# Kernel optimization log

Hardware: AMD Instinct MI355X
Metric: run time of the kernel (lower is better)

The kernel has to match this reference:

```python
"""Hybrid autoregressive decoder trunk: 4 pre-RMSNorm residual layers plus a final RMSNorm.

Even layers: FoX forgetting attention (8 heads) and a Mamba-2 SSD mixer (16 heads, 2 B/C groups)
run as parallel head groups. They share one combined input projection and one output projection,
and their branch outputs are concatenated.
Odd layers: HGRN2 gated linear recurrence with state expansion (16 heads, 128x128 state), using a
learned lower bound on the forget gate that grows with layer index.
Every branch carries a Mamba-style SiLU gate path of its own width. There is no separate channel mixer.
All mixers are causal.

Input  x: (BATCH, SEQ, D_MODEL) float32
Output   : (BATCH, SEQ, D_MODEL)
"""
import jax, jax.numpy as jnp
from jax import lax
import numpy as np

D_MODEL = 1024
BATCH = 4
SEQ = 4096
DEPTH = 4

EXPAND = 2
D_MIX = EXPAND * D_MODEL
NORM_EPS = 1e-5

FOX_WIDTH = D_MIX // 2
FOX_HEAD_DIM = 128
FOX_HEADS = FOX_WIDTH // FOX_HEAD_DIM
FOX_BLOCK = 128

SSD_WIDTH = D_MIX - FOX_WIDTH
SSD_HEAD_DIM = 64
SSD_HEADS = SSD_WIDTH // SSD_HEAD_DIM
SSD_GROUPS = 2
SSD_HPG = SSD_HEADS // SSD_GROUPS
SSD_STATE = 128
SSD_CONV = 4
SSD_CHUNK = 128
SSD_CONV_DIM = SSD_WIDTH + 2 * SSD_GROUPS * SSD_STATE

HGRN_WIDTH = D_MIX
HGRN_KEY_DIM = 128
HGRN_HEADS = HGRN_WIDTH // HGRN_KEY_DIM
HGRN_VAL_DIM = HGRN_WIDTH // HGRN_HEADS
HGRN_CHUNK = 64

N_EVEN = (DEPTH + 1) // 2
N_ODD = DEPTH // 2

EVEN_SIZES = [FOX_WIDTH, FOX_WIDTH, FOX_WIDTH, FOX_WIDTH, FOX_HEADS,
              SSD_WIDTH, SSD_CONV_DIM, SSD_HEADS]
EVEN_IN = sum(EVEN_SIZES)
ODD_SIZES = [HGRN_WIDTH, HGRN_WIDTH, HGRN_WIDTH, HGRN_WIDTH]
ODD_IN = sum(ODD_SIZES)


def _split(y, sizes):
    offs = [int(o) for o in np.cumsum(sizes)[:-1]]
    return jnp.split(y, offs, axis=-1)


def rmsnorm(x, w):
    xf = x.astype(jnp.float32)
    y = xf * lax.rsqrt(jnp.mean(xf * xf, axis=-1, keepdims=True) + NORM_EPS)
    return (y * w.astype(jnp.float32)).astype(x.dtype)


def fox_attention(q, k, v, log_f):
    """q,k,v: (B,T,H,Dh); log_f: (B,T,H) float32 log forget gates.
    logit[t,s] = q_t.k_s/sqrt(Dh) + sum_{s<j<=t} log f_j, causal, swept over 128-query blocks."""
    T, Dh = q.shape[1], q.shape[3]
    scale = Dh ** -0.5
    c = jnp.transpose(jnp.cumsum(log_f, axis=1), (0, 2, 1))
    outs = []
    for blk in range(T // FOX_BLOCK):
        s0 = blk * FOX_BLOCK
        s1 = s0 + FOX_BLOCK
        logits = jnp.einsum('bqhd,bkhd->bhqk', q[:, s0:s1], k[:, :s1]).astype(jnp.float32) * scale
        logits = logits + c[:, :, s0:s1, None] - c[:, :, None, :s1]
        causal = jnp.arange(s1)[None, :] <= jnp.arange(s0, s1)[:, None]
        logits = jnp.where(causal, logits, -jnp.inf)
        p = jax.nn.softmax(logits, axis=-1).astype(v.dtype)
        outs.append(jnp.einsum('bhqk,bkhd->bqhd', p, v[:, :s1]))
    return jnp.concatenate(outs, axis=1)


def causal_depthwise_conv(x, w, b):
    """x: (B,T,C); w: (K,C); b: (C,). out[t] = sum_k w[k] x[t-K+1+k] + b."""
    C = x.shape[-1]
    y = lax.conv_general_dilated(x, w.astype(x.dtype)[:, None, :], window_strides=(1,),
                                 padding=[(SSD_CONV - 1, 0)],
                                 dimension_numbers=('NWC', 'WIO', 'NWC'),
                                 feature_group_count=C)
    return y + b.astype(x.dtype)


def segsum(a):
    """a: (...,L) -> (...,L,L) with out[t,s] = sum_{s<j<=t} a_j for s<=t, -inf otherwise."""
    L = a.shape[-1]
    cs = jnp.cumsum(a, axis=-1)
    diff = cs[..., :, None] - cs[..., None, :]
    return jnp.where(jnp.tril(jnp.ones((L, L), dtype=bool)), diff, -jnp.inf)


def ssd_scan(x, dt, A, Bm, Cm):
    """Chunked SSD. x: (B,T,G,J,P); dt: (B,T,G,J) f32; A: (G,J) f32 (<0); Bm,Cm: (B,T,G,N)."""
    f32 = jnp.float32
    Bsz, T, G, J, P = x.shape
    N = Bm.shape[-1]
    Lc = SSD_CHUNK
    nc = T // Lc
    xd = (x.astype(f32) * dt[..., None]).reshape(Bsz, nc, Lc, G, J, P)
    a = (dt * A).reshape(Bsz, nc, Lc, G, J).transpose(0, 3, 4, 1, 2)
    Bc = Bm.astype(f32).reshape(Bsz, nc, Lc, G, N)
    Cc = Cm.astype(f32).reshape(Bsz, nc, Lc, G, N)
    a_cum = jnp.cumsum(a, axis=-1)
    Ldec = jnp.exp(segsum(a))
    cb = jnp.einsum('bclgn,bcsgn->bgcls', Cc, Bc)
    y_diag = jnp.einsum('bgjcls,bcsgjp->bclgjp', cb[:, :, None] * Ldec, xd)
    decay_states = jnp.exp(a_cum[..., -1:] - a_cum).transpose(0, 3, 4, 1, 2)
    states = jnp.einsum('bclgn,bclgjp->bcgjpn', Bc, xd * decay_states[..., None])
    chunk_a = jnp.pad(a_cum[..., -1], [(0, 0), (0, 0), (0, 0), (1, 0)])
    dec_chunk = jnp.exp(segsum(chunk_a))
    states = jnp.pad(states, [(0, 0), (1, 0), (0, 0), (0, 0), (0, 0), (0, 0)])
    new_states = jnp.einsum('bgjzc,bcgjpn->bzgjpn', dec_chunk, states)
    prev_states = new_states[:, :-1]
    out_decay = jnp.exp(a_cum).transpose(0, 3, 4, 1, 2)
    y_off = jnp.einsum('bclgn,bcgjpn->bclgjp', Cc, prev_states) * out_decay[..., None]
    return (y_diag + y_off).reshape(Bsz, T, G, J, P)


def hgrn2_chunk_scan(q, k, v, g):
    """Chunkwise gated linear recurrence S_t = diag(exp g_t) S_{t-1} + k_t v_t^T, o_t = S_t^T q_t.
    q,k,g: (B,T,H,K) f32 (g <= 0); v: (B,T,H,V) f32. Returns (B,T,H,V)."""
    Bsz, T, H, K = q.shape
    V = v.shape[-1]
    Lc = HGRN_CHUNK
    nc = T // Lc

    def to_chunks(a):
        return a.reshape(Bsz, nc, Lc, H, a.shape[-1]).transpose(1, 0, 3, 2, 4)

    causal = jnp.tril(jnp.ones((Lc, Lc), dtype=bool))[:, :, None]

    def step(S, inp):
        qi, ki, vi, gi = inp
        bcum = jnp.cumsum(gi, axis=2)
        diff = bcum[:, :, :, None, :] - bcum[:, :, None, :, :]
        dec = jnp.exp(jnp.where(causal, diff, -jnp.inf))
        attn = jnp.einsum('bhtsk,bhsk->bhts', qi[:, :, :, None, :] * dec, ki)
        o = (jnp.einsum('bhts,bhsv->bhtv', attn, vi)
             + jnp.einsum('bhtk,bhkv->bhtv', qi * jnp.exp(bcum), S))
        b_last = bcum[:, :, -1:, :]
        S = (S * jnp.exp(b_last[:, :, 0, :])[..., None]
             + jnp.einsum('bhsk,bhsv->bhkv', ki * jnp.exp(b_last - bcum), vi))
        return S, o

    S0 = jnp.zeros((Bsz, H, K, V), jnp.float32)
    _, o = lax.scan(step, S0, (to_chunks(q), to_chunks(k), to_chunks(v), to_chunks(g)))
    return o.transpose(1, 0, 3, 2, 4).reshape(Bsz, T, H, V)


def hgrn_lower_bounds(lb_logits):
    """(N_ODD, W) -> monotone lower bounds: cumsum(softmax over layers) minus the first row."""
    p = jax.nn.softmax(lb_logits.astype(jnp.float32), axis=0)
    cs = jnp.cumsum(p, axis=0)
    return cs - cs[0:1]


def even_layer(u, w_in, w_out, f_bias, conv_w, conv_b, dt_bias, A_log, D_skip, ssd_norm_w):
    f32 = jnp.float32
    Bsz, T, _ = u.shape
    q, k, v, gate_a, f_logit, z, xbc, dt_raw = _split(u @ w_in.astype(u.dtype), EVEN_SIZES)
    hs = (Bsz, T, FOX_HEADS, FOX_HEAD_DIM)
    log_f = jax.nn.log_sigmoid(f_logit.astype(f32) + f_bias.astype(f32))
    o_a = fox_attention(q.reshape(hs), k.reshape(hs), v.reshape(hs), log_f)
    o_a = o_a.reshape(Bsz, T, FOX_WIDTH).astype(u.dtype) * jax.nn.silu(gate_a)
    xbc = jax.nn.silu(causal_depthwise_conv(xbc, conv_w, conv_b))
    xs, Bm, Cm = _split(xbc, [SSD_WIDTH, SSD_GROUPS * SSD_STATE, SSD_GROUPS * SSD_STATE])
    xs = xs.reshape(Bsz, T, SSD_GROUPS, SSD_HPG, SSD_HEAD_DIM)
    Bm = Bm.reshape(Bsz, T, SSD_GROUPS, SSD_STATE)
    Cm = Cm.reshape(Bsz, T, SSD_GROUPS, SSD_STATE)
    dt = jax.nn.softplus(dt_raw.astype(f32) + dt_bias.astype(f32)).reshape(Bsz, T, SSD_GROUPS, SSD_HPG)
    A = -jnp.exp(A_log.astype(f32)).reshape(SSD_GROUPS, SSD_HPG)
    y = ssd_scan(xs, dt, A, Bm, Cm) + D_skip.astype(f32).reshape(SSD_GROUPS, SSD_HPG)[:, :, None] * xs.astype(f32)
    y = y.reshape(Bsz, T, SSD_WIDTH).astype(u.dtype) * jax.nn.silu(z)
    y = rmsnorm(y.reshape(Bsz, T, SSD_GROUPS, SSD_WIDTH // SSD_GROUPS),
                ssd_norm_w.reshape(SSD_GROUPS, SSD_WIDTH // SSD_GROUPS)).reshape(Bsz, T, SSD_WIDTH)
    return jnp.concatenate([o_a, y], axis=-1) @ w_out.astype(u.dtype)


def odd_layer(u, w_in, w_out, lb, norm_w):
    f32 = jnp.float32
    Bsz, T, _ = u.shape
    q, f, i, gate = _split(u @ w_in.astype(u.dtype), ODD_SIZES)
    ks = (Bsz, T, HGRN_HEADS, HGRN_KEY_DIM)
    ff = f.astype(f32)
    log_f = jnp.logaddexp(jnp.log(lb), jnp.log1p(-lb) + jax.nn.log_sigmoid(ff))
    k_in = (1.0 - lb) * jax.nn.sigmoid(-ff)
    qf = jax.nn.silu(q.astype(f32))
    o = hgrn2_chunk_scan(qf.reshape(ks), k_in.reshape(ks), i.astype(f32).reshape(Bsz, T, HGRN_HEADS, HGRN_VAL_DIM),
                         log_f.reshape(ks))
    o = rmsnorm(o, norm_w).reshape(Bsz, T, HGRN_WIDTH).astype(u.dtype) * jax.nn.silu(gate)
    return o @ w_out.astype(u.dtype)


def setup_inputs(seed: int = 0) -> dict:
    key = jax.random.key(seed)
    ks = jax.random.split(key, 20)
    f32 = jnp.float32
    nrm = lambda k, s: jax.random.normal(k, s, f32)
    x = nrm(ks[0], (BATCH, SEQ, D_MODEL))
    norm_w = 1.0 + 0.02 * nrm(ks[1], (DEPTH, D_MODEL))
    final_norm_w = 1.0 + 0.02 * nrm(ks[2], (D_MODEL,))
    even_w_in = nrm(ks[3], (N_EVEN, D_MODEL, EVEN_IN)) * D_MODEL ** -0.5
    even_w_out = nrm(ks[4], (N_EVEN, D_MIX, D_MODEL)) * D_MIX ** -0.5
    fox_f_bias = 2.0 + 0.5 * nrm(ks[5], (N_EVEN, FOX_HEADS))
    ssd_conv_w = nrm(ks[6], (N_EVEN, SSD_CONV, SSD_CONV_DIM)) * SSD_CONV ** -0.5
    ssd_conv_b = 0.02 * nrm(ks[7], (N_EVEN, SSD_CONV_DIM))
    log_dt = jax.random.uniform(ks[8], (N_EVEN, SSD_HEADS), f32, np.log(1e-3), np.log(1e-1))
    dt0 = jnp.exp(log_dt)
    ssd_dt_bias = dt0 + jnp.log(-jnp.expm1(-dt0))
    ssd_A_log = jnp.log(jax.random.uniform(ks[9], (N_EVEN, SSD_HEADS), f32, 1.0, 16.0))
    ssd_D = 1.0 + 0.1 * nrm(ks[10], (N_EVEN, SSD_HEADS))
    ssd_norm_w = 1.0 + 0.02 * nrm(ks[11], (N_EVEN, SSD_WIDTH))
    odd_w_in = nrm(ks[12], (N_ODD, D_MODEL, ODD_IN)) * D_MODEL ** -0.5
    odd_w_out = nrm(ks[13], (N_ODD, HGRN_WIDTH, D_MODEL)) * HGRN_WIDTH ** -0.5
    hgrn_lb_logits = 0.5 * nrm(ks[14], (N_ODD, HGRN_WIDTH))
    hgrn_norm_w = 1.0 + 0.02 * nrm(ks[15], (N_ODD, HGRN_VAL_DIM))
    return {"x": x, "norm_w": norm_w, "final_norm_w": final_norm_w,
            "even_w_in": even_w_in, "even_w_out": even_w_out, "fox_f_bias": fox_f_bias,
            "ssd_conv_w": ssd_conv_w, "ssd_conv_b": ssd_conv_b, "ssd_dt_bias": ssd_dt_bias,
            "ssd_A_log": ssd_A_log, "ssd_D": ssd_D, "ssd_norm_w": ssd_norm_w,
            "odd_w_in": odd_w_in, "odd_w_out": odd_w_out,
            "hgrn_lb_logits": hgrn_lb_logits, "hgrn_norm_w": hgrn_norm_w}


def reference(x, norm_w, final_norm_w, even_w_in, even_w_out, fox_f_bias, ssd_conv_w, ssd_conv_b,
              ssd_dt_bias, ssd_A_log, ssd_D, ssd_norm_w, odd_w_in, odd_w_out, hgrn_lb_logits, hgrn_norm_w):
    lbs = hgrn_lower_bounds(hgrn_lb_logits)
    h = x
    for layer in range(DEPTH):
        u = rmsnorm(h, norm_w[layer])
        if layer % 2 == 0:
            e = layer // 2
            h = h + even_layer(u, even_w_in[e], even_w_out[e], fox_f_bias[e], ssd_conv_w[e], ssd_conv_b[e],
                               ssd_dt_bias[e], ssd_A_log[e], ssd_D[e], ssd_norm_w[e])
        else:
            o = layer // 2
            h = h + odd_layer(u, odd_w_in[o], odd_w_out[o], lbs[o].astype(jnp.float32), hgrn_norm_w[o])
    return rmsnorm(h, final_norm_w)
```

## Files before the change

kernel.hip:

```cpp
#include <hip/hip_runtime.h>
#include <cstdio>
#include <cstdint>
namespace pg8 {
#define PG8_LAS __attribute__((address_space(3)))
typedef unsigned short bf16_t;
typedef short bf16x8 __attribute__((ext_vector_type(8)));
typedef float f32x4 __attribute__((ext_vector_type(4)));
typedef unsigned u32x4 __attribute__((ext_vector_type(4)));
constexpr int BM = 256, BK = 64, HALF = 128, HTB = HALF * BK * 2  , STAGE_BYTES = 8 * HTB, NXCD = 8, WGM = 8, RSL_OFF = STAGE_BYTES + 8192  ;

__host__ __device__ __forceinline__ int lds_byte(int r, int c) { const int st = (r >> 4) * 2 + (c >> 5), rr = r & 15, cc = c & 31, ob = rr * 64 + cc * 2; return st * 1024 + (ob ^ (((ob >> 9) & 1) << 5)); }
__host__ __device__ __forceinline__ void stage_rc(int b, int& R, int& C) { const int st = b / 1024, sb = b % 1024, swz = sb ^ (((sb >> 9) & 1) << 5); R = (st >> 1) * 16 + swz / 64; C = (st & 1) * 32 + (swz % 64) / 2; }
__host__ __device__ __forceinline__ int perm32(int rho) { const int n = rho >> 4, i = rho & 15; return 8 * (i >> 2) + 4 * n + (i & 3); }

struct Unit { int pm, pn; };
struct Gemm { const bf16_t* A; const bf16_t* Bt; int M, N, K, lda; };

struct StaticOrder {
    int nM, nN, nwg, G, c, wv;
    __host__ __device__ void init(int M, int N, int G_, int c_) { nM = M / BM; nN = N / BM; nwg = nM * nN; G = G_; c = c_; }
    __host__ __device__ bool next(int i, Unit& u) const {
        const long L = (long)i * G + c; if (L >= nwg) return false;
        int wgid = (int)L; { const int q = nwg / NXCD, r = nwg % NXCD, xcd = wgid % NXCD, off = wgid / NXCD; wgid = (xcd < r ? xcd * (q + 1) : r * (q + 1) + (xcd - r) * q) + off; }
        const int nig = WGM * nN, gid = wgid / nig, fm = gid * WGM, gsz = (nM - fm) < WGM ? (nM - fm) : WGM;
        u.pm = fm + ((wgid % nig) % gsz); u.pn = (wgid % nig) / gsz; return true;
    }
    __device__ __forceinline__ void a_ready(const Unit&) const {}
    __device__ __forceinline__ void done(const Unit&) const {}
};

__device__ __forceinline__ unsigned cvt_pk_bf16(float lo, float hi) { unsigned r; asm volatile("v_cvt_pk_bf16_f32 %0, %1, %2" : "=v"(r) : "v"(lo), "v"(hi)); return r; }
__device__ __forceinline__ float bf_lo(unsigned w) { return __uint_as_float(w << 16); }
__device__ __forceinline__ float bf_hi(unsigned w) { return __uint_as_float(w & 0xffff0000u); }
typedef unsigned u32x2 __attribute__((ext_vector_type(2)));
__device__ __forceinline__ float lane_xor_f(float v, int mask, int lane) { return __int_as_float(__builtin_amdgcn_ds_bpermute((lane ^ mask) << 2, __float_as_int(v))); }

__device__ __forceinline__ float silu_f(float x) { return x * __builtin_amdgcn_rcpf(1.0f + __expf(-x)); }
struct EpiIn {
    static constexpr bool PERM = true, AFTER_DRAIN = false, RSL = true;
    bf16_t* O; int ldc; const float* RS; float* FDt; int fd_tile; int Mrows;
    PG8_LAS float* NP; float* NRM;
    int g_from; bf16_t* G0; bf16_t* G1; int ldg;
    __device__ __forceinline__ void operator()(const f32x4 (&acc)[2][2][4][2], const Unit& u, int wr, int wc, int fr, int fq, const PG8_LAS float* rsl) const {
        const int row0 = u.pm * BM + wr * 64 + fr;
        float rs[2][4];
#pragma unroll
        for (int ai = 0; ai < 2; ++ai)
#pragma unroll
            for (int m = 0; m < 4; ++m) rs[ai][m] = rsl[wr * 64 + fr + ai * HALF + m * 16];
        if (u.pn == fd_tile) {
            if (wc == 0 && fq < 3) {
#pragma unroll
                for (int ai = 0; ai < 2; ++ai)
#pragma unroll
                    for (int m = 0; m < 4; ++m) { const int r = row0 + ai * HALF + m * 16;
#pragma unroll
                        for (int n = 0; n < 2; ++n)
#pragma unroll
                            for (int j = 0; j < 4; ++j) FDt[(size_t)(8 * fq + 4 * n + j) * Mrows + r] = acc[ai][0][m][n][j] * rs[ai][m]; }
            }
            return;
        }
        if (u.pn >= g_from) {
            const int gi = u.pn - g_from; bf16_t* Gb = (gi < 4 ? G0 : G1) + (gi & 3) * BM + wc * 32 + 8 * fq;
#pragma unroll
            for (int ai = 0; ai < 2; ++ai)
#pragma unroll
                for (int m = 0; m < 4; ++m) { bf16_t* rowp = Gb + (size_t)(row0 + ai * HALF + m * 16) * ldg; const float s = rs[ai][m];
#pragma unroll
                    for (int bj = 0; bj < 2; ++bj) { const f32x4 v0 = acc[ai][bj][m][0] * s, v1 = acc[ai][bj][m][1] * s;
                        u32x4 w; w.x = cvt_pk_bf16(silu_f(v0[0]), silu_f(v0[1])); w.y = cvt_pk_bf16(silu_f(v0[2]), silu_f(v0[3])); w.z = cvt_pk_bf16(silu_f(v1[0]), silu_f(v1[1])); w.w = cvt_pk_bf16(silu_f(v1[2]), silu_f(v1[3]));
                        *(u32x4*)(rowp + bj * HALF) = w; } }
            return;
        }
        const int col0 = u.pn * BM + wc * 32 + 8 * fq;
        const bool nrm = NRM != nullptr && u.pn < 8;
#pragma unroll
        for (int ai = 0; ai < 2; ++ai)
#pragma unroll
            for (int m = 0; m < 4; ++m) { bf16_t* rowp = O + (size_t)(row0 + ai * HALF + m * 16) * ldc + col0; const float s = rs[ai][m];
#pragma unroll
                for (int bj = 0; bj < 2; ++bj) { const f32x4 v0 = acc[ai][bj][m][0] * s, v1 = acc[ai][bj][m][1] * s;
                    u32x4 w; w.x = cvt_pk_bf16(v0[0], v0[1]); w.y = cvt_pk_bf16(v0[2], v0[3]); w.z = cvt_pk_bf16(v1[0], v1[1]); w.w = cvt_pk_bf16(v1[2], v1[3]);
                    *(u32x4*)(rowp + bj * HALF) = w;
                    if (nrm) { float p = ((v0[0] * v0[0] + v0[1] * v0[1]) + (v0[2] * v0[2] + v0[3] * v0[3])) + ((v1[0] * v1[0] + v1[1] * v1[1]) + (v1[2] * v1[2] + v1[3] * v1[3]));
                        p += lane_xor_f(p, 16, fq * 16 + fr); p += lane_xor_f(p, 32, fq * 16 + fr);
                        if (fq == 0) NP[(wc * 256 + wr * 64 + fr + ai * HALF + m * 16) * 2 + bj] = p; } } }
        if (nrm) {
            asm volatile("s_waitcnt lgkmcnt(0)" ::: "memory"); __builtin_amdgcn_s_barrier();
            const int wid = wr * 4 + wc, lane = fq * 16 + fr, bjh = wid >> 2, tq = wid & 3, rl = 64 * tq + lane;
            float sq = (NP[(0 * 256 + rl) * 2 + bjh] + NP[(1 * 256 + rl) * 2 + bjh]) + (NP[(2 * 256 + rl) * 2 + bjh] + NP[(3 * 256 + rl) * 2 + bjh]);
#pragma unroll
            for (int o = 1; o < 64; o <<= 1) sq = fmaxf(sq, lane_xor_f(sq, o, lane));
            if (lane == 0) { const int b = u.pm >> 4, j = (u.pm & 15) * 4 + tq, h = (u.pn & 3) * 2 + bjh, which = u.pn < 4 ? 1 : 0;
                NRM[(size_t)(b * 8 + h) * 128 + which * 64 + j] = sqrtf(sq) * 1.003f; }
        }
    }
};
struct EpiGate {
    static constexpr bool PERM = true, AFTER_DRAIN = false, RSL = true;
    bf16_t* O; int ldc; const float* RS; int Mrows;
    __device__ __forceinline__ void operator()(const f32x4 (&acc)[2][2][4][2], const Unit& u, int wr, int wc, int fr, int fq, const PG8_LAS float* rsl) const {
        const int row0 = u.pm * BM + wr * 64 + fr;
        const int col0 = u.pn * BM + wc * 32 + 8 * fq;
        u32x4 ov[2][4][2]; float rs[2][4];
#pragma unroll
        for (int ai = 0; ai < 2; ++ai)
#pragma unroll
            for (int m = 0; m < 4; ++m) { const int r = row0 + ai * HALF + m * 16; rs[ai][m] = rsl[wr * 64 + fr + ai * HALF + m * 16]; const bf16_t* rowp = O + (size_t)r * ldc + col0;
#pragma unroll
                for (int bj = 0; bj < 2; ++bj) ov[ai][m][bj] = *(const u32x4*)(rowp + bj * HALF); }
        asm volatile("" ::: "memory");
#pragma unroll
        for (int ai = 0; ai < 2; ++ai)
#pragma unroll
            for (int m = 0; m < 4; ++m) { const int r = row0 + ai * HALF + m * 16; const float s = rs[ai][m]; bf16_t* rowp = O + (size_t)r * ldc + col0;
#pragma unroll
                for (int bj = 0; bj < 2; ++bj) { const f32x4 g0 = acc[ai][bj][m][0] * s, g1 = acc[ai][bj][m][1] * s; const u32x4 o = ov[ai][m][bj];
                    u32x4 w;
                    w.x = cvt_pk_bf16(bf_lo(o.x) * silu_f(g0[0]), bf_hi(o.x) * silu_f(g0[1])); w.y = cvt_pk_bf16(bf_lo(o.y) * silu_f(g0[2]), bf_hi(o.y) * silu_f(g0[3]));
                    w.z = cvt_pk_bf16(bf_lo(o.z) * silu_f(g1[0]), bf_hi(o.z) * silu_f(g1[1])); w.w = cvt_pk_bf16(bf_lo(o.w) * silu_f(g1[2]), bf_hi(o.w) * silu_f(g1[3]));
                    *(u32x4*)(rowp + bj * HALF) = w; } }
    }
};
struct EpiOut {
    static constexpr bool PERM = true, AFTER_DRAIN = false, RSL = false;
    bf16_t* hi; float* SS; int Mrows; bf16_t* ho; int ho_pitch;
    __device__ __forceinline__ void operator()(const f32x4 (&acc)[2][2][4][2], const Unit& u, int wr, int wc, int fr, int fq, const PG8_LAS float*) const {
        const int row0 = u.pm * BM + wr * 64 + fr, col0 = u.pn * BM + wc * 32 + 8 * fq;
        u32x4 ah[2][4][2];
#pragma unroll
        for (int ai = 0; ai < 2; ++ai)
#pragma unroll
            for (int m = 0; m < 4; ++m) { const size_t off = (size_t)(row0 + ai * HALF + m * 16) * 1024 + col0;
#pragma unroll
                for (int bj = 0; bj < 2; ++bj) ah[ai][m][bj] = *(const u32x4*)(hi + off + bj * HALF); }
        asm volatile("" ::: "memory");
#pragma unroll
        for (int ai = 0; ai < 2; ++ai)
#pragma unroll
            for (int m = 0; m < 4; ++m) { const int r = row0 + ai * HALF + m * 16; const size_t off = (size_t)r * 1024 + col0; float ssq = 0.f;
#pragma unroll
                for (int bj = 0; bj < 2; ++bj) { const u32x4 a = ah[ai][m][bj]; const f32x4 c0 = acc[ai][bj][m][0], c1 = acc[ai][bj][m][1];
                    const float h0 = bf_lo(a.x) + c0[0], h1 = bf_hi(a.x) + c0[1], h2 = bf_lo(a.y) + c0[2], h3 = bf_hi(a.y) + c0[3];
                    const float h4 = bf_lo(a.z) + c1[0], h5 = bf_hi(a.z) + c1[1], h6 = bf_lo(a.w) + c1[2], h7 = bf_hi(a.w) + c1[3];
                    ssq += ((h0 * h0 + h1 * h1) + (h2 * h2 + h3 * h3)) + ((h4 * h4 + h5 * h5) + (h6 * h6 + h7 * h7));
                    { u32x4 nh; nh.x = cvt_pk_bf16(h0, h1); nh.y = cvt_pk_bf16(h2, h3); nh.z = cvt_pk_bf16(h4, h5); nh.w = cvt_pk_bf16(h6, h7); *(u32x4*)(ho + (size_t)r * ho_pitch + col0 + bj * HALF) = nh; } }
                ssq += lane_xor_f(ssq, 16, fq * 16 + fr); ssq += lane_xor_f(ssq, 32, fq * 16 + fr);
                if (fq == 0) SS[(size_t)(u.pn * 4 + wc) * Mrows + r] = ssq; }
    }
};
template <class Epi, class Sched, bool ALIGN_EPI = false, bool SP2 = false>
__device__ __forceinline__ void gemm_phase(PG8_LAS unsigned char* lds, const Gemm g, const Sched& S, const Epi& E) {
    int l_ = __builtin_amdgcn_mbcnt_hi(~0u, __builtin_amdgcn_mbcnt_lo(~0u, 0u)); asm volatile("" : "+v"(l_)); const int wid = S.wv, tid = wid * 64 + l_, lane = tid & 63, wr = wid >> 2, wc = wid & 3, fr = lane & 15, fq = lane >> 4;
    const int K = g.K, nt = K / BK;
    unsigned voffA[2], voffB[2];
#pragma unroll
    for (int i = 0; i < 2; ++i) { int R, C; stage_rc(tid * 16 + i * 8192, R, C); const int Rb = Epi::PERM ? ((R & ~31) + perm32(R & 31)) : R;
        voffA[i] = (unsigned)(R * g.lda + C) * 2u; voffB[i] = (unsigned)(Rb * K + C) * 2u; }
    const size_t kstep = (size_t)(BK * 2);
    const size_t hstepA = (size_t)HALF * g.lda * 2, hstepB = (size_t)HALF * K * 2;
    const size_t tstepA = 2 * hstepA, tstepB = 2 * hstepB;
    const unsigned ldsw = (unsigned)wid * 1024u;
    const int aoff = lds_byte(wr * 64 + fr, fq * 8), boff = lds_byte(wc * 32 + fr, fq * 8);
#define PG8_SA(b, h) (((b) * 2 + (h)) * HTB)
#define PG8_SB(b, h) ((4 + (b) * 2 + (h)) * HTB)
#define PG8_STAGE(bufoff, gbase, voff) do { _Pragma("unroll") for (int _i = 0; _i < 2; ++_i) \
        __builtin_amdgcn_global_load_lds((const unsigned*)((const char*)(gbase) + (voff)[_i]), (PG8_LAS unsigned*)(lds + (bufoff) + ldsw + _i * 8192), 16, 0, 0); } while (0)
#define PG8_LDA(dst, b, h) do { _Pragma("unroll") for (int m = 0; m < 4; ++m) _Pragma("unroll") for (int k = 0; k < 2; ++k) dst[m][k] = *(const PG8_LAS bf16x8*)(lds + PG8_SA(b, h) + aoff + m * 2048 + k * 1024); } while (0)
#define PG8_LDB(dst, b, h) do { _Pragma("unroll") for (int n = 0; n < 2; ++n) _Pragma("unroll") for (int k = 0; k < 2; ++k) dst[n][k] = *(const PG8_LAS bf16x8*)(lds + PG8_SB(b, h) + boff + n * 2048 + k * 1024); } while (0)
#define PG8_MMA(ai, bj, At, Bt) do { __builtin_amdgcn_s_setprio(1); _Pragma("unroll") for (int m = 0; m < 4; ++m) _Pragma("unroll") for (int n = 0; n < 2; ++n) _Pragma("unroll") for (int k = 0; k < 2; ++k) \
        acc[ai][bj][m][n] = __builtin_amdgcn_mfma_f32_16x16x32_bf16(Bt[n][k], At[m][k], acc[ai][bj][m][n], 0, 0, 0); __builtin_amdgcn_s_setprio(0); } while (0)
#define PG8_WAIT_V(n) asm volatile("s_waitcnt vmcnt(" #n ")" ::: "memory")
#define PG8_WAIT_L(n) asm volatile("s_waitcnt lgkmcnt(" #n ")" ::: "memory")
#define PG8_BAR __builtin_amdgcn_s_barrier()
#define PG8_SCHED __builtin_amdgcn_sched_barrier(0)
    Unit cur, nxt; int ui = 0;
    if (!S.next(0, cur)) return;
    f32x4 acc[2][2][4][2];
#pragma unroll
    for (int a = 0; a < 2; ++a)
#pragma unroll
        for (int b = 0; b < 2; ++b)
#pragma unroll
            for (int m = 0; m < 4; ++m)
#pragma unroll
                for (int n = 0; n < 2; ++n) acc[a][b][m][n] = (f32x4){0.f, 0.f, 0.f, 0.f};
    bf16x8 At[4][2], B0[2][2], B1[2][2];
    const char* cA = (const char*)g.A + (size_t)cur.pm * tstepA; const char* cB = (const char*)g.Bt + (size_t)cur.pn * tstepB;
    S.a_ready(cur);
#define PG8_RS_STAGE(pm_, slot_) do { if (wid < 4) __builtin_amdgcn_global_load_lds((const unsigned*)(E.RS + (size_t)(pm_) * BM + wid * 64 + lane), (PG8_LAS unsigned*)(lds + RSL_OFF + (slot_) * 1024 + wid * 256), 4, 0, 0); } while (0)
    if constexpr (Epi::RSL) PG8_RS_STAGE(cur.pm, 0);
    if constexpr (SP2) {
        PG8_STAGE(PG8_SB(0, 0), cB, voffB); PG8_STAGE(PG8_SB(0, 1), cB + hstepB, voffB); PG8_STAGE(PG8_SA(0, 0), cA, voffA); PG8_STAGE(PG8_SA(0, 1), cA + hstepA, voffA);
        if (wr == 1) PG8_BAR;
        PG8_WAIT_V(2); PG8_BAR;
        PG8_STAGE(PG8_SB(1, 0), cB + kstep, voffB); PG8_STAGE(PG8_SA(1, 0), cA + kstep, voffA); PG8_STAGE(PG8_SB(1, 1), cB + hstepB + kstep, voffB);
        PG8_WAIT_V(6); PG8_BAR;
    } else {
        PG8_STAGE(PG8_SB(0, 0), cB, voffB); PG8_STAGE(PG8_SA(0, 0), cA, voffA); PG8_STAGE(PG8_SB(0, 1), cB + hstepB, voffB); PG8_STAGE(PG8_SA(0, 1), cA + hstepA, voffA);
        if (wr == 1) PG8_BAR;
        PG8_WAIT_V(4); PG8_BAR;
        PG8_STAGE(PG8_SB(1, 0), cB + kstep, voffB); PG8_STAGE(PG8_SA(1, 0), cA + kstep, voffA); PG8_STAGE(PG8_SB(1, 1), cB + hstepB + kstep, voffB);
        PG8_WAIT_V(6); PG8_BAR;
    }
    for (;;) {
        const bool has_next = S.next(ui + 1, nxt);
        const char* nA = has_next ? (const char*)g.A + (size_t)nxt.pm * tstepA : cA; const char* nB = has_next ? (const char*)g.Bt + (size_t)nxt.pn * tstepB : cB;
        for (int t = 0; t < nt; t += 2) {
            const bool last = (t == nt - 2);
            const char* a1 = cA + (size_t)(t + 1) * kstep;
            const char* a2 = last ? nA : cA + (size_t)(t + 2) * kstep; const char* b2 = last ? nB : cB + (size_t)(t + 2) * kstep;
            const char* a3 = a2 + kstep; const char* b3 = b2 + kstep;
            if (last && has_next) { S.a_ready(nxt); if constexpr (Epi::RSL) PG8_RS_STAGE(nxt.pm, (ui + 1) & 1); }
            if constexpr (SP2) {
            PG8_LDB(B0, 0, 0); PG8_LDB(B1, 0, 1); PG8_SCHED; PG8_LDA(At, 0, 0); PG8_STAGE(PG8_SA(1, 1), a1 + hstepA, voffA);
            PG8_WAIT_V(8); PG8_WAIT_L(0); PG8_BAR; PG8_MMA(0, 0, At, B0); PG8_MMA(0, 1, At, B1); PG8_BAR; PG8_SCHED;
            PG8_LDA(At, 0, 1); PG8_STAGE(PG8_SB(0, 0), b2, voffB); PG8_STAGE(PG8_SB(0, 1), b2 + hstepB, voffB); PG8_STAGE(PG8_SA(0, 0), a2, voffA);
            PG8_WAIT_V(8); PG8_WAIT_L(0); PG8_BAR; PG8_MMA(1, 0, At, B0); PG8_MMA(1, 1, At, B1); PG8_BAR; PG8_SCHED;
            PG8_LDB(B0, 1, 0); PG8_LDB(B1, 1, 1); PG8_SCHED; PG8_LDA(At, 1, 0); PG8_STAGE(PG8_SA(0, 1), a2 + hstepA, voffA);
            PG8_WAIT_V(8); PG8_WAIT_L(0); PG8_BAR; PG8_MMA(0, 0, At, B0); PG8_MMA(0, 1, At, B1); PG8_BAR; PG8_SCHED;
            PG8_LDA(At, 1, 1); PG8_STAGE(PG8_SB(1, 0), b3, voffB); PG8_STAGE(PG8_SB(1, 1), b3 + hstepB, voffB); PG8_STAGE(PG8_SA(1, 0), a3, voffA);
            PG8_WAIT_V(8); PG8_WAIT_L(0); PG8_BAR; PG8_MMA(1, 0, At, B0); PG8_MMA(1, 1, At, B1); PG8_BAR; PG8_SCHED;
            } else {
            PG8_LDB(B0, 0, 0); PG8_SCHED; PG8_LDA(At, 0, 0); PG8_STAGE(PG8_SA(1, 1), a1 + hstepA, voffA);
            PG8_WAIT_L(8); PG8_BAR; PG8_WAIT_L(0); PG8_MMA(0, 0, At, B0); PG8_BAR; PG8_SCHED;
            PG8_LDB(B1, 0, 1); PG8_STAGE(PG8_SB(0, 0), b2, voffB);
            PG8_BAR; PG8_WAIT_L(0); PG8_MMA(0, 1, At, B1); PG8_BAR;
            PG8_LDA(At, 0, 1); PG8_STAGE(PG8_SA(0, 0), a2, voffA);
            PG8_BAR; PG8_WAIT_L(0); PG8_MMA(1, 0, At, B0); PG8_BAR; PG8_SCHED;
            PG8_STAGE(PG8_SB(0, 1), b2 + hstepB, voffB);
            PG8_WAIT_V(6); PG8_BAR; PG8_MMA(1, 1, At, B1); PG8_BAR;
            PG8_LDB(B0, 1, 0); PG8_SCHED; PG8_LDA(At, 1, 0); PG8_STAGE(PG8_SA(0, 1), a2 + hstepA, voffA);
            PG8_WAIT_L(8); PG8_BAR; PG8_WAIT_L(0); PG8_MMA(0, 0, At, B0); PG8_BAR; PG8_SCHED;
            PG8_LDB(B1, 1, 1); PG8_STAGE(PG8_SB(1, 0), b3, voffB);
            PG8_BAR; PG8_WAIT_L(0); PG8_MMA(0, 1, At, B1); PG8_BAR;
            PG8_LDA(At, 1, 1); PG8_STAGE(PG8_SA(1, 0), a3, voffA);
            PG8_BAR; PG8_WAIT_L(0); PG8_MMA(1, 0, At, B0); PG8_BAR; PG8_SCHED;
            PG8_STAGE(PG8_SB(1, 1), b3 + hstepB, voffB);
            PG8_WAIT_V(6); PG8_BAR; PG8_MMA(1, 1, At, B1); PG8_BAR;
            }
        }
        if constexpr (ALIGN_EPI) { if (wr == 0) PG8_BAR; }
        if constexpr (!Epi::AFTER_DRAIN) { E(acc, cur, wr, wc, fr, fq, (const PG8_LAS float*)(lds + RSL_OFF + (ui & 1) * 1024)); S.done(cur); }
        if (!has_next) break;
#pragma unroll
        for (int a = 0; a < 2; ++a)
#pragma unroll
            for (int b = 0; b < 2; ++b)
#pragma unroll
                for (int m = 0; m < 4; ++m)
#pragma unroll
                    for (int n = 0; n < 2; ++n) acc[a][b][m][n] = (f32x4){0.f, 0.f, 0.f, 0.f};
        cur = nxt; cA = nA; cB = nB; ++ui;
        if constexpr (ALIGN_EPI) { if (wr == 1) PG8_BAR; }
    }
    PG8_WAIT_V(0);
    if constexpr (!ALIGN_EPI) { if (wr == 0) PG8_BAR; }
    PG8_BAR;
    if constexpr (Epi::AFTER_DRAIN) { E.fused(acc, cur, wr, wc, fr, fq, lds, wid, lane); S.done(cur); }
#undef PG8_RS_STAGE
#undef PG8_SA
#undef PG8_SB
#undef PG8_STAGE
#undef PG8_LDA
#undef PG8_LDB
#undef PG8_MMA
#undef PG8_WAIT_V
#undef PG8_WAIT_L
#undef PG8_BAR
#undef PG8_SCHED
}
}
namespace fa {
typedef unsigned short bf16;
typedef short bf16x8 __attribute__((ext_vector_type(8)));
typedef short s16x4 __attribute__((ext_vector_type(4)));
typedef float f32x16 __attribute__((ext_vector_type(16)));
typedef float f32x4 __attribute__((ext_vector_type(4)));
typedef unsigned u32x4 __attribute__((ext_vector_type(4)));
typedef unsigned u32x2 __attribute__((ext_vector_type(2)));
constexpr int D = 128, NW = 8, QBLK = 32, KVBLK = 64, QB = NW * QBLK, SEQ = 4096;
constexpr int PQ = 4160, PO = 2048;
constexpr int SHM_V = KVBLK * D * 2, SHM_K = KVBLK * D * 2;
constexpr int LDS_WS = 2 * SHM_V + 2 * SHM_K, LDS_CS = LDS_WS + NW * 64 * 4, LDS_Q = LDS_CS + SEQ * 4, LDS_ITEM = LDS_Q + NW * (8 - 7) * 1024, LDS_BYTES = LDS_ITEM + 16 + 256;
constexpr int QREG = 8;
constexpr float SCALE = 0.08838834764831845f, THR = 8.f;
#define KSWZ(row, colB) ((row) * 256 + ((colB) ^ (((row) & 7) << 4)))
#define SBAR() __builtin_amdgcn_sched_barrier(0)
__device__ __forceinline__ int v_st(int k, int c) { const int kk = (k & ~0xC) | ((k & 4) << 1) | ((k & 8) >> 1); return ((kk >> 3) * 4 + (c >> 5)) * 512 + ((kk & 7) * 32 + (c & 31)) * 2; }
__device__ __forceinline__ int v_rd_base(int lane) { return ((lane & 3) << 3) | (((lane >> 2) & 3) << 6) | (((lane >> 4) & 1) << 5) | (((lane >> 5) & 1) << 8); }
constexpr int v_rd_off(int d0, int ks, int half) { return d0 * 512 + ks * 4096 + half * 2048; }
__device__ __forceinline__ int crow(int r, int hi) { return (r & 3) + 8 * (r >> 2) + 4 * hi; }
__device__ __forceinline__ unsigned cvtpk(float lo, float hi) {
    unsigned r; asm volatile("v_cvt_pk_bf16_f32 %0, %1, %2" : "=v"(r) : "v"(lo), "v"(hi)); return r;
}
__device__ __forceinline__ bf16x8 pack8(f32x4 a, f32x4 b) {
    u32x4 w = {cvtpk(a[0], a[1]), cvtpk(a[2], a[3]), cvtpk(b[0], b[1]), cvtpk(b[2], b[3])};
    return *reinterpret_cast<bf16x8*>(&w);
}
__device__ __forceinline__ bf16x8 ld8(const unsigned short* p) { return *reinterpret_cast<const bf16x8*>(p); }
__device__ __forceinline__ void mask_tile(f32x16& p0, f32x16& p1, int dq, unsigned W) {
    const float NEG = -__builtin_inff();
#pragma unroll
    for (int r = 0; r < 16; ++r) {
        const int c = (r & 3) + 8 * (r >> 2);
        if ((unsigned)(dq - c) >= W) p0[r] = NEG;
        if ((unsigned)(dq - c - 32) >= W) p1[r] = NEG;
    }
}
__device__ __forceinline__ void partialSM(f32x16& p0, f32x16& p1, float& m_reg, float& mn, float& alpha) {
    float pmax = p0[0]; for (int r = 1; r < 16; ++r) pmax = fmaxf(pmax, p0[r]); for (int r = 0; r < 16; ++r) pmax = fmaxf(pmax, p1[r]);
    { auto rr = __builtin_amdgcn_permlane32_swap(__float_as_uint(pmax), __float_as_uint(pmax), false, false);
      pmax = fmaxf(__uint_as_float(rr[0]), __uint_as_float(rr[1])); }
    constexpr float C2 = 1.4426950408889634f * SCALE;
    if (__builtin_expect(__all((pmax - m_reg) * SCALE <= THR), 1)) { mn = m_reg; alpha = 1.f; }
    else { mn = fmaxf(m_reg, pmax); alpha = __builtin_amdgcn_exp2f((m_reg - mn) * C2); m_reg = mn; }
    const float mnL = -mn * C2;
    for (int r = 0; r < 16; ++r) p0[r] = fmaf(p0[r], C2, mnL); for (int r = 0; r < 16; ++r) p1[r] = fmaf(p1[r], C2, mnL);
    for (int r = 0; r < 16; ++r) p0[r] = __builtin_amdgcn_exp2f(p0[r]);
}
__device__ __forceinline__ void finishSM(f32x16& p0, f32x16& p1, float alpha, float& l_reg, bf16x8& pa0, bf16x8& pa1, bf16x8& pa2, bf16x8& pa3) {
    for (int r = 0; r < 16; ++r) p1[r] = __builtin_amdgcn_exp2f(p1[r]);
    float ps = 0; for (int r = 0; r < 16; ++r) ps += p0[r]; for (int r = 0; r < 16; ++r) ps += p1[r];
    { auto rr = __builtin_amdgcn_permlane32_swap(__float_as_uint(ps), __float_as_uint(ps), false, false);
      ps = __uint_as_float(rr[0]) + __uint_as_float(rr[1]); }
    l_reg = l_reg * alpha + ps;
#define PK4(P, B_, OUT) do { unsigned a0 = cvtpk(P[B_+0], P[B_+1]), a1 = cvtpk(P[B_+2], P[B_+3]);                          \
        unsigned b0 = cvtpk(P[B_+4], P[B_+5]), b1 = cvtpk(P[B_+6], P[B_+7]);                                             \
        auto r0 = __builtin_amdgcn_permlane32_swap(a0, b0, false, false); auto r1 = __builtin_amdgcn_permlane32_swap(a1, b1, false, false); \
        u32x4 w = {r0[0], r1[0], r0[1], r1[1]}; OUT = *reinterpret_cast<bf16x8*>(&w); } while (0)
    PK4(p0, 0, pa0); PK4(p0, 8, pa1); PK4(p1, 0, pa2); PK4(p1, 8, pa3);
#undef PK4
}
template <int KB>
__device__ __forceinline__ void qkt(f32x16& p0, f32x16& p1, const char* K_lds, const float* nck, int r32, int hi, const bf16x8* qr, const char* q_lds) {
#pragma unroll
    for (int g = 0; g < 4; ++g) { const f32x4 a = *(const f32x4*)(nck + 8 * g + 4 * hi), b = *(const f32x4*)(nck + 32 + 8 * g + 4 * hi);
#pragma unroll
        for (int j = 0; j < 4; ++j) { p0[4 * g + j] = a[j]; p1[4 * g + j] = b[j]; } }
    const char* kb[4];
#pragma unroll
    for (int dd = 0; dd < 4; ++dd) kb[dd] = K_lds + KB * SHM_K + KSWZ(r32, (dd * 16 + hi * 8) * 2);
#pragma unroll
    for (int d0 = 0; d0 < 8; ++d0) { const char* a = kb[d0 & 3] + (d0 >> 2) * 128;
        bf16x8 b0 = *reinterpret_cast<const bf16x8*>(a);
        bf16x8 b1 = *reinterpret_cast<const bf16x8*>(a + 32 * 256);
        const bf16x8 qf = d0 < QREG ? qr[d0] : *reinterpret_cast<const bf16x8*>(q_lds + (d0 - QREG) * 1024);
        p0 = __builtin_amdgcn_mfma_f32_32x32x16_bf16(b0, qf, p0, 0, 0, 0);
        p1 = __builtin_amdgcn_mfma_f32_32x32x16_bf16(b1, qf, p1, 0, 0, 0); }
}
template <int VB, bool SK>
__device__ __forceinline__ void pv_tile(f32x16* o, int vb0, bf16x8 pa0, bf16x8 pa1, bf16x8 pa2, bf16x8 pa3, bool act) {
    if (SK && !act) return;
#define TRRD(dst, off) asm volatile("ds_read_b64_tr_b16 %0, %1 offset:%2" : "=&v"(dst) : "v"(vb0), "i"(off) : "memory")
#define PV_D0(d0) do { s16x4 l0, l1, l2, l3, h0, h1, h2, h3; constexpr int b_ = VB * SHM_V + v_rd_off(d0, 0, 0);     \
        TRRD(l0, b_); TRRD(h0, b_ + 2048); TRRD(l1, b_ + 4096); TRRD(h1, b_ + 6144); TRRD(l2, b_ + 8192); TRRD(h2, b_ + 10240); TRRD(l3, b_ + 12288); TRRD(h3, b_ + 14336); \
        asm volatile("s_waitcnt lgkmcnt(0)" ::: "memory"); SBAR();                 \
        o[d0] = __builtin_amdgcn_mfma_f32_32x32x16_bf16(pa0, (bf16x8){l0[0], l0[1], l0[2], l0[3], h0[0], h0[1], h0[2], h0[3]}, o[d0], 0, 0, 0);   \
        o[d0] = __builtin_amdgcn_mfma_f32_32x32x16_bf16(pa1, (bf16x8){l1[0], l1[1], l1[2], l1[3], h1[0], h1[1], h1[2], h1[3]}, o[d0], 0, 0, 0);   \
        o[d0] = __builtin_amdgcn_mfma_f32_32x32x16_bf16(pa2, (bf16x8){l2[0], l2[1], l2[2], l2[3], h2[0], h2[1], h2[2], h2[3]}, o[d0], 0, 0, 0);   \
        o[d0] = __builtin_amdgcn_mfma_f32_32x32x16_bf16(pa3, (bf16x8){l3[0], l3[1], l3[2], l3[3], h3[0], h3[1], h3[2], h3[3]}, o[d0], 0, 0, 0); } while (0)
    PV_D0(0); PV_D0(1); PV_D0(2); PV_D0(3);
#undef PV_D0
#undef TRRD
}
struct BlockRef { const bf16* Q; const bf16* K; const bf16* V; const bf16* G; bf16* O; int P0; int jlo; int bh; int jw; };
struct Seam { bf16x8 qr[8]; bf16x8 st_v0, st_v1, st_k0, st_k1; };
#define ROW(p, k0, rr) ((p) + (size_t)((k0) + (rr)) * PQ + sc)
#define VMW() asm volatile("s_waitcnt vmcnt(0)" ::: "memory")
#define VMWN(n) asm volatile("s_waitcnt vmcnt(%0)" :: "i"(n) : "memory")
#define SLOAD_H(Kp, Vp, k0) do { S.st_v0 = ld8(ROW(Vp, k0, sr)); S.st_v1 = ld8(ROW(Vp, k0, 32 + sr)); S.st_k0 = ld8(ROW(Kp, k0, sr)); S.st_k1 = ld8(ROW(Kp, k0, 32 + sr)); } while (0)
#define SWRITE_HK(bf) do { *(bf16x8*)(K_lds + (bf) * SHM_K + kws) = S.st_k0; *(bf16x8*)(K_lds + (bf) * SHM_K + kws + 32 * 256) = S.st_k1; } while (0)
#define SWRITE_HV(bf) do { *(bf16x8*)(V_lds + (bf) * SHM_V + vst0) = S.st_v0; *(bf16x8*)(V_lds + (bf) * SHM_V + vst1) = S.st_v1; } while (0)
#define SWRITE_H(bf) do { SWRITE_HV(bf); SWRITE_HK(bf); } while (0)
__device__ __forceinline__ void fox_prime(const BlockRef& cur, char* lds, Seam& S, int tid) {
    const int wid = __builtin_amdgcn_readfirstlane(tid >> 6), lane = tid & 63, r32 = lane & 31, hi = lane >> 5;
    const int sr = tid >> 4, sc = (tid & 15) * 8, kws = KSWZ(sr, sc * 2); char* K_lds = lds + 2 * SHM_V;
#pragma unroll
    for (int d0 = 0; d0 < 8; ++d0) S.qr[d0] = ld8(cur.Q + (size_t)(wid * QBLK + r32) * PQ + d0 * 16 + hi * 8);
    SLOAD_H(cur.K, cur.V, cur.P0 + 3 * KVBLK); VMW(); SWRITE_HK(0);
    __syncthreads();
}
__device__ __forceinline__ void fox_block(const BlockRef& cur, const BlockRef& nxt, char* lds, Seam& S, int tid, const float* ncs_next  ) {
    const int wid = __builtin_amdgcn_readfirstlane(tid >> 6), lane = tid & 63, r32 = lane & 31, hi = lane >> 5;
    const int NT = cur.P0 / KVBLK + 4 - cur.jlo;
    const unsigned W = 1u << 30;
    const int koff = cur.jlo * KVBLK, klo_w = (cur.jw - cur.jlo) * KVBLK;
    const int qlo = cur.P0 - koff + wid * QBLK, qm = qlo + r32 - 4 * hi;
    char* V_lds = lds; char* K_lds = lds + 2 * SHM_V;
    float* ws = (float*)(lds + LDS_WS) + wid * 64; float* li_l = ws, * al_l = ws + 32;
    const float* cs_l = (const float*)(lds + LDS_CS) + koff;
    float m_reg = -1e30f, l_reg = 0; f32x16 o[4] = {};
    const int sr = tid >> 4, sc = (tid & 15) * 8, vst0 = v_st(sr, sc), vst1 = v_st(32 + sr, sc), kws = KSWZ(sr, sc * 2);
    const int vb0 = (int)(uintptr_t)V_lds + v_rd_base(lane);
    char* q_lds = lds + LDS_Q + wid * (8 - QREG) * 1024 + lane * 16;
    const bf16* Kh = cur.K + (size_t)koff * PQ; const bf16* Vh = cur.V + (size_t)koff * PQ;
#define RESC(a) do { if (__any((a) < 1.f)) { if (hi == 0) al_l[r32] = (a); asm volatile("s_waitcnt lgkmcnt(0)" ::: "memory");              \
                     for (int d_ = 0; d_ < 4; ++d_) for (int r = 0; r < 16; ++r) o[d_][r] *= al_l[crow(r, hi)]; } } while (0)
#define KBASE(t) ((NT - 1 - (t)) * KVBLK)
#define ACT(t) (KBASE(t) <= qlo + QBLK - 1 && KBASE(t) >= klo_w)
#define MASKT(P0_, P1_, t) do { const int kb_ = KBASE(t); if (kb_ + KVBLK - 1 > qlo) mask_tile(P0_, P1_, qm - kb_, W); } while (0)
#define SEAM_K0() do { VMWN(8); SWRITE_HK(0); SBAR(); } while (0)
    f32x16 pA0, pA1, pB0, pB1; float mnA, mnB, alA, alB; bf16x8 pa0, pa1, pa2, pa3;
    SWRITE_HV(0);
#pragma unroll
    for (int d0 = QREG; d0 < 8; ++d0) *(bf16x8*)(q_lds + (d0 - QREG) * 1024) = S.qr[d0];
    SBAR();
    if (NT > 1) SLOAD_H(Kh, Vh, KBASE(1));
    SBAR(); if (ACT(0)) { qkt<0>(pA0, pA1, K_lds, cs_l + KBASE(0), r32, hi, S.qr, q_lds);
        MASKT(pA0, pA1, 0); partialSM(pA0, pA1, m_reg, mnA, alA); } else { alA = 1.f; mnA = m_reg; }
    if (NT > 1) { VMW(); SWRITE_H(1); }
    __syncthreads();
#define HALF_STEP(PX0, PX1, mnX, alX, PY0, PY1, alY, t, KB, VB, SB) do {                                                      \
        SBAR(); if ((t) + 1 < NT) { SLOAD_H(Kh, Vh, KBASE((t) + 1)); SBAR(); }     \
        const bool ax_ = ACT(t), ay_ = ACT((t) - 1);                                                                          \
        if (ax_) qkt<KB>(PX0, PX1, K_lds, cs_l + KBASE(t), r32, hi, S.qr, q_lds);                                        \
        if (ay_) finishSM(PY0, PY1, alY, l_reg, pa0, pa1, pa2, pa3); SBAR();                                                  \
        if (ay_) pv_tile<VB, false>(o, vb0, pa0, pa1, pa2, pa3, true);                                                        \
        if (ax_) { MASKT(PX0, PX1, (t)); partialSM(PX0, PX1, m_reg, mnX, alX); } else { alX = 1.f; mnX = m_reg; }             \
        __syncthreads();                                                                                                      \
        if ((t) + 1 < NT) { VMW(); SWRITE_H(SB); }                                                                            \
        RESC(alX); __syncthreads(); } while (0)
    for (int t = 1; t + 1 < NT; t += 2) {
        HALF_STEP(pB0, pB1, mnB, alB, pA0, pA1, alA, t, 1, 0, 0);
        HALF_STEP(pA0, pA1, mnA, alA, pB0, pB1, alB, t + 1, 0, 1, 1);
    }
    const bool even = (NT & 1) == 0;
    const bool aL_ = ACT(NT - 1), aA_ = even ? ACT(NT - 2) : aL_;
    if (even) { SBAR(); if (aL_) qkt<1>(pB0, pB1, K_lds, cs_l + KBASE(NT - 1), r32, hi, S.qr, q_lds); SBAR(); }
    SLOAD_H(nxt.K, nxt.V, nxt.P0 + 3 * KVBLK); SBAR();
#pragma unroll
    for (int d0 = 0; d0 < 8; ++d0) S.qr[d0] = ld8(nxt.Q + (size_t)(wid * QBLK + r32) * PQ + d0 * 16 + hi * 8);
    SBAR();
    if (aA_) finishSM(pA0, pA1, alA, l_reg, pa0, pa1, pa2, pa3); SBAR();
    if (aA_) pv_tile<0, false>(o, vb0, pa0, pa1, pa2, pa3, true);
    if (even) { if (aL_) { MASKT(pB0, pB1, NT - 1); partialSM(pB0, pB1, m_reg, mnB, alB); } else { alB = 1.f; mnB = m_reg; } __syncthreads(); RESC(alB);
        if (aL_) { finishSM(pB0, pB1, alB, l_reg, pa0, pa1, pa2, pa3); SBAR(); pv_tile<1, false>(o, vb0, pa0, pa1, pa2, pa3, true); } }
    SBAR(); SEAM_K0();
    if (ncs_next) { const f32x4* src_ = (const f32x4*)ncs_next; f32x4* dst_ = (f32x4*)(lds + LDS_CS);
        dst_[tid] = src_[tid]; dst_[tid + 512] = src_[tid + 512]; }
    if (hi == 0) li_l[r32] = l_reg; asm volatile("s_waitcnt lgkmcnt(0)" ::: "memory");
    float rli[16];
#pragma unroll
    for (int r = 0; r < 16; ++r) rli[r] = __builtin_amdgcn_rcpf(li_l[crow(r, hi)]);
    typedef float f32x2_t __attribute__((ext_vector_type(2))); typedef __bf16 bf16x2_t __attribute__((ext_vector_type(2)));
#define FA_CVT(lo_, hi_) __builtin_bit_cast(unsigned, __builtin_convertvector((f32x2_t){lo_, hi_}, bf16x2_t))
    { const unsigned selx = (r32 & 1) ? 0x03020706u : 0x05040100u;
      const bool b1 = (r32 & 2) != 0;
      bf16* Ow = cur.O + (size_t)(wid * QBLK + 4 * hi + (r32 & 3)) * PO + (r32 & ~3);
      const bf16* Gw = cur.G + (size_t)(wid * QBLK + 4 * hi + (r32 & 3)) * PQ + (r32 & ~3);
      u32x2 gl[4][4];
#pragma unroll
      for (int g4 = 0; g4 < 4; ++g4)
#pragma unroll
          for (int d0 = 0; d0 < 4; ++d0) gl[g4][d0] = *(const u32x2*)(Gw + (size_t)(8 * g4) * PQ + d0 * 32);
#pragma unroll
      for (int g4 = 0; g4 < 4; ++g4)
#pragma unroll
          for (int d0 = 0; d0 < 4; ++d0) {
              const unsigned w01 = FA_CVT(o[d0][4 * g4] * rli[4 * g4], o[d0][4 * g4 + 1] * rli[4 * g4 + 1]), w23 = FA_CVT(o[d0][4 * g4 + 2] * rli[4 * g4 + 2], o[d0][4 * g4 + 3] * rli[4 * g4 + 3]);
              const unsigned n01 = (unsigned)__builtin_amdgcn_update_dpp(0, (int)w01, 0xB1, 0xF, 0xF, false), n23 = (unsigned)__builtin_amdgcn_update_dpp(0, (int)w23, 0xB1, 0xF, 0xF, false);
              const unsigned a = __builtin_amdgcn_perm(n01, w01, selx), bq = __builtin_amdgcn_perm(n23, w23, selx);
              const unsigned x = b1 ? a : bq;
              const unsigned y = (unsigned)__builtin_amdgcn_update_dpp(0, (int)x, 0x4E, 0xF, 0xF, false);
              const u32x2 ov = b1 ? (u32x2){y, bq} : (u32x2){a, y}; const u32x2 gv = gl[g4][d0];
#define FA_LO(w_) __uint_as_float((w_) << 16)
#define FA_HI(w_) __uint_as_float((w_) & 0xffff0000u)
              const u32x2 og = (u32x2){FA_CVT(FA_LO(ov.x) * FA_LO(gv.x), FA_HI(ov.x) * FA_HI(gv.x)), FA_CVT(FA_LO(ov.y) * FA_LO(gv.y), FA_HI(ov.y) * FA_HI(gv.y))};
#undef FA_LO
#undef FA_HI
              *(u32x2*)(Ow + (size_t)(8 * g4) * PO + d0 * 32) = og; }
    }
#undef FA_CVT
    __syncthreads();
#undef RESC
#undef KBASE
#undef ACT
#undef MASKT
#undef SEAM_K0
#undef HALF_STEP
}
#undef ROW
#undef VMW
#undef VMWN
#undef SLOAD_H
#undef SWRITE_HK
#undef SWRITE_HV
#undef SWRITE_H
__device__ __forceinline__ int fox_jlo(const float* ncs, const float* KN, const float* QN, int qb, int lane, int wid, int& jw) {
    float qn = 0.f, kd = 0.f;
#pragma unroll
    for (int i = 0; i < 4; ++i) { qn = fmaxf(qn, QN[4 * qb + i]); kd = fmaxf(kd, KN[4 * qb + i]); }
    float a_ = qn * (KN[lane] + kd); asm volatile("" : "+v"(a_));
    const float ce = ncs[64 * lane + 63];
    const float bound = SCALE * (a_ + (ce - ncs[qb * QB]));
    const float bound_w = SCALE * (a_ + (ce - ncs[qb * QB + QBLK * wid]));
    const bool need = lane >= 4 * qb || !(bound < -30.0f);
    const bool need_w = lane >= 4 * qb || !(bound_w < -30.0f);
    jw = (int)__builtin_ctzll(__ballot(need_w));
    return (int)__builtin_ctzll(__ballot(need));
}
__device__ __forceinline__ BlockRef fox_ref(int item, int lane, int wid, const int* ord, const bf16* Y2, const float* CSR, const float* NRM, bf16* AO) {
    BlockRef r; int k, qb; const int x = item >> 6, i = item & 63;
    if (i < 48) { k = i / 12; qb = 15 - (i - k * 12); } else { const int j = i - 48; k = j >> 2; qb = 3 - (j & 3); }
    const int rank = k == 0 ? x : k == 1 ? 15 - x : k == 2 ? 16 + x : 31 - x;
    const int bh = __builtin_amdgcn_readfirstlane(ord[rank]), b = bh >> 3, h = bh & 7;
    const bf16* base = Y2 + (size_t)b * SEQ * PQ + h * D;
    int jw_; r.bh = bh; r.P0 = qb * QB; r.jlo = __builtin_amdgcn_readfirstlane(fox_jlo(CSR + (size_t)bh * SEQ, NRM + (size_t)bh * 128, NRM + (size_t)bh * 128 + 64, qb, lane, wid, jw_)); { const int j0_ = __builtin_amdgcn_readfirstlane(jw_); r.jw = j0_ < r.jlo ? r.jlo : j0_; }
    r.Q = base + (size_t)r.P0 * PQ; r.K = base + 1024; r.V = base + 2048; r.G = r.Q + 3072; r.O = AO + ((size_t)b * SEQ + r.P0) * PO + h * D;
    return r;
}
__device__ __forceinline__ int fox_fetch(unsigned* qc  , int x, int lane) {
    unsigned i0 = 0; if (lane == 0) i0 = __hip_atomic_fetch_add(qc + x * 64, 1u, __ATOMIC_RELAXED, __HIP_MEMORY_SCOPE_AGENT);
    i0 = __builtin_amdgcn_readfirstlane(i0);
    if (i0 < 64u) return x * 64 + (int)i0;
    for (int tries = 0; tries < 8; ++tries) {
        unsigned cv = 64u; if (lane < 8) cv = __hip_atomic_load(qc + lane * 64, __ATOMIC_RELAXED, __HIP_MEMORY_SCOPE_AGENT);
        const unsigned m = (unsigned)__builtin_amdgcn_ballot_w64(cv < 64u) & 0xffu;
        if (m == 0u) return -1;
        const unsigned rot = ((m >> x) | (m << (8 - x))) & 0xffu;
        const int y = (x + __builtin_ctz(rot)) & 7;
        unsigned iy = 0; if (lane == 0) iy = __hip_atomic_fetch_add(qc + y * 64, 1u, __ATOMIC_RELAXED, __HIP_MEMORY_SCOPE_AGENT);
        iy = __builtin_amdgcn_readfirstlane(iy);
        if (iy < 64u) return y * 64 + (int)iy;
    }
    return -1;
}
__device__ __forceinline__ void fox_phase(char* lds, int tid, int bid, int G, const bf16* Y2, const float* CSR, const float* NRM, bf16* AO, unsigned* qcnt) {
    (void)bid; (void)G;
    volatile int* slot = (volatile int*)(lds + LDS_ITEM); const int lane = tid & 63;
    const int xcd = (int)(__builtin_amdgcn_s_getreg((3 << 11) | 20) & 7u);
    float* rk = (float*)(lds + LDS_ITEM + 16); int* ord = (int*)(lds + LDS_ITEM + 16 + 128);
    if (tid < 32) rk[tid] = CSR[(size_t)tid * SEQ + SEQ - 1];
    __syncthreads();
    if (tid < 32) { const float r = rk[tid]; int c = 0;
        for (int j = 0; j < 32; ++j) { const float rj = rk[j]; c += (rj < r || (rj == r && j < tid)) ? 1 : 0; }
        ord[c] = tid; }
    if (tid < 64) { const int it_ = fox_fetch(qcnt, xcd, lane); if (lane == 0) slot[0] = it_; }
    __syncthreads();
    const int item0 = __builtin_amdgcn_readfirstlane(slot[0]);
    if (item0 < 0) return;
    BlockRef cur = fox_ref(item0, lane, __builtin_amdgcn_readfirstlane(tid >> 6), ord, Y2, CSR, NRM, AO);
    { const f32x4* src = (const f32x4*)(CSR + (size_t)cur.bh * SEQ); f32x4* dst = (f32x4*)(lds + LDS_CS); dst[tid] = src[tid]; dst[tid + 512] = src[tid + 512]; }
    Seam S;
    fox_prime(cur, lds, S, tid);
    for (;;) {
        if (tid < 64) { const int it_ = fox_fetch(qcnt, xcd, lane); if (lane == 0) slot[1] = it_; }
        __syncthreads();
        const int nitem = __builtin_amdgcn_readfirstlane(slot[1]); const bool last = nitem < 0;
        int tid2 = tid; asm volatile("" : "+v"(tid2));
        const BlockRef nxt = last ? cur : fox_ref(nitem, tid2 & 63, __builtin_amdgcn_readfirstlane(tid2 >> 6), ord, Y2, CSR, NRM, AO);
        fox_block(cur, nxt, lds, S, tid2, (!last && nxt.bh != cur.bh) ? CSR + (size_t)nxt.bh * SEQ : nullptr);
        if (last) break;
        cur = nxt;
    }
}
__device__ __forceinline__ void fox_norms(int gw, int ngw, int lane, const bf16* Y2, float* NRM) {
    for (int task = gw; task < 32 * 2 * 64; task += ngw) {
        const int j = task & 63, which = (task >> 6) & 1, bh = task >> 7, b = bh >> 3, h = bh & 7;
        const bf16* p = Y2 + ((size_t)b * SEQ + 64 * j + lane) * PQ + (which ? 0 : 1024) + h * D;
        float s = 0.f;
#pragma unroll
        for (int i = 0; i < 16; ++i) { const u32x4 v = *(const u32x4*)(p + 8 * i);
            const float a0 = __uint_as_float(v.x << 16), a1 = __uint_as_float(v.x & 0xffff0000u), a2 = __uint_as_float(v.y << 16), a3 = __uint_as_float(v.y & 0xffff0000u),
                        a4 = __uint_as_float(v.z << 16), a5 = __uint_as_float(v.z & 0xffff0000u), a6 = __uint_as_float(v.w << 16), a7 = __uint_as_float(v.w & 0xffff0000u);
            s += (a0 * a0 + a1 * a1) + (a2 * a2 + a3 * a3) + (a4 * a4 + a5 * a5) + (a6 * a6 + a7 * a7); }
#pragma unroll
        for (int o = 1; o < 64; o <<= 1) s = fmaxf(s, __int_as_float(__builtin_amdgcn_ds_bpermute((lane ^ o) << 2, __float_as_int(s))));
        if (lane == 0) NRM[(size_t)bh * 128 + which * 64 + j] = sqrtf(s) * 1.0001f;
    }
}
#undef KSWZ
#undef SBAR
}
namespace hg {
typedef unsigned short bf16;
typedef short bf16x8 __attribute__((ext_vector_type(8)));
typedef float f32x4 __attribute__((ext_vector_type(4)));
typedef unsigned u32x4 __attribute__((ext_vector_type(4)));
typedef unsigned u32x2 __attribute__((ext_vector_type(2)));
typedef float f2 __attribute__((ext_vector_type(2)));
constexpr int T = 4096, NSEG = 4, SEGLEN = T / NSEG, NCH = SEGLEN / 64, PY = 6144;
constexpr int LQ = 136, LS = 72, LO = 132;
constexpr int O_QX = 0, O_KX = O_QX + 64 * LQ * 2, O_KT = O_KX + 64 * LQ * 2, O_VT = O_KT + 128 * LS * 2, O_AM = O_VT + 128 * LS * 2, O_TOT = O_AM + 64 * LS * 2, O_E1 = O_TOT + 4096, O_E2 = O_E1 + 512,
              O_OSTF = O_E2 + 512, O_NW = O_OSTF + 64 * LO * 4, O_OSTF1 = O_NW + 512, LDS_BYTES = O_OSTF1 + 64 * LO * 4;
constexpr float LOG2E = 1.4426950408889634f;
typedef float f32x2_t __attribute__((ext_vector_type(2))); typedef __bf16 bf16x2_t __attribute__((ext_vector_type(2)));
__device__ __forceinline__ unsigned cvtpk(float lo, float hi) { f32x2_t v = {lo, hi}; bf16x2_t b = __builtin_convertvector(v, bf16x2_t); return __builtin_bit_cast(unsigned, b); }
__device__ __forceinline__ f2 ex2(f2 x) { return (f2){__builtin_amdgcn_exp2f(x.x), __builtin_amdgcn_exp2f(x.y)}; }
__device__ __forceinline__ f2 rcp2(f2 x) { return (f2){__builtin_amdgcn_rcpf(x.x), __builtin_amdgcn_rcpf(x.y)}; }
__device__ __forceinline__ f2 lg2(f2 x) { return (f2){__builtin_amdgcn_logf(x.x), __builtin_amdgcn_logf(x.y)}; }
__device__ __forceinline__ f2 max2(f2 a, float b) { return (f2){fmaxf(a.x, b), fmaxf(a.y, b)}; }
__device__ __forceinline__ f2 min2(f2 a, float b) { return (f2){fminf(a.x, b), fminf(a.y, b)}; }
__device__ __forceinline__ f2 clamp2(f2 a, float lim) { return (f2){fminf(fmaxf(a.x, -lim), lim), fminf(fmaxf(a.y, -lim), lim)}; }
__device__ __forceinline__ f2 bf2(unsigned w) { return (f2){__uint_as_float(w << 16), __uint_as_float(w & 0xffff0000u)}; }
__device__ __forceinline__ unsigned pk2(f2 v) { return cvtpk(v.x, v.y); }
#define HG_BAR() __syncthreads()

template <bool STATE_ONLY>
__device__ __forceinline__ void hgrn_stream(char* lds, int tid, int stream, bf16* Y, const float* lbl, int oi, const float* nw, float* SLOC, float* DSEG, const bf16* GA = nullptr, const bf16* GB = nullptr, bf16* Yo = nullptr, int po = PY) {
    const int lane = tid & 63, w = __builtin_amdgcn_readfirstlane(tid >> 6), c = lane & 15, q = lane >> 4;
    const int seg = stream & 3, h = (stream >> 2) & 15, b = stream >> 6;
    if (STATE_ONLY && seg == NSEG - 1) return;
    f2 lbv = (f2){0.f, 0.f};
    if (oi == 1) { const float2 l0 = *(const float2*)(lbl + h * 128 + 2 * lane), l1 = *(const float2*)(lbl + 2048 + h * 128 + 2 * lane);
        lbv = (f2){1.0f / (1.0f + __builtin_amdgcn_exp2f((l0.x - l1.x) * LOG2E)), 1.0f / (1.0f + __builtin_amdgcn_exp2f((l0.y - l1.y) * LOG2E))}; }
    const f2 oml = 1.0f - lbv;
    const size_t row0 = (size_t)b * T + (size_t)seg * SEGLEN;
    bf16* Yq = Y + row0 * PY + h * 128; const bf16* Yf = Yq + 2048; const bf16* Yv = Yq + 4096;
    f32x4 S[8];
#pragma unroll
    for (int i = 0; i < 8; ++i) S[i] = (f32x4){0.f, 0.f, 0.f, 0.f};
    if (!STATE_ONLY && seg > 0) {
        const int s0 = stream - seg;
        float sl[3][32]; f32x4 dd[3][8];
#pragma unroll
        for (int k = 0; k < 3; ++k) { const int sp = seg - 3 + k, spc = sp < 0 ? 0 : sp;
            const float* slp = SLOC + (size_t)(s0 + spc) * 16384 + w * 64 + lane; const float* dg = DSEG + (size_t)(s0 + spc) * 128;
#pragma unroll
            for (int i = 0; i < 8; ++i) { dd[k][i] = *(const f32x4*)(dg + 16 * i + 4 * q);
#pragma unroll
                for (int r = 0; r < 4; ++r) sl[k][i * 4 + r] = slp[(size_t)(i * 4 + r) * 512]; } }
#pragma unroll
        for (int k = 0; k < 3; ++k) { const bool valid = seg - 3 + k >= 0;
#pragma unroll
            for (int i = 0; i < 8; ++i)
#pragma unroll
                for (int r = 0; r < 4; ++r) S[i][r] = S[i][r] * dd[k][i][r] + (valid ? sl[k][i * 4 + r] : 0.f); }
    }
    if (!STATE_ONLY && tid < 128) ((float*)(lds + O_NW))[tid] = nw[tid];
    f2 bseg; { float one_ = 1.f; asm volatile("" : "+v"(one_)); bseg = (f2){one_, one_}; }
    unsigned qraw[8], fraw[8]; u32x4 vraw[2];
    unsigned fraw2[STATE_ONLY ? 8 : 1]; u32x4 vraw2[STATE_ONLY ? 2 : 1];
#define HG_LOADX(cc, FR, VR) do { const size_t r_ = (size_t)(cc) * 64; \
        _Pragma("unroll") for (int j = 0; j < 8; ++j) { FR[j] = *(const unsigned*)(Yf + (r_ + 8 * w + j) * PY + 2 * lane); if (!STATE_ONLY) qraw[j] = *(const unsigned*)(Yq + (r_ + 8 * w + j) * PY + 2 * lane); } \
        _Pragma("unroll") for (int i = 0; i < 2; ++i) VR[i] = *(const u32x4*)(Yv + (r_ + 2 * (tid >> 4) + i) * PY + (tid & 15) * 8); } while (0)
    const bf16* Gu = STATE_ONLY ? nullptr : (h < 8 ? GA : GB) + row0 * 1024 + (h & 7) * 128;
    auto chunk = [&](const int ch, unsigned (&fr)[8], u32x4 (&vr)[2], const int ld_ch) {
        u32x4 gt0, gt1;
        if (!STATE_ONLY) { const bf16* gp = Gu + (size_t)ch * 64 * 1024; const int go = (tid >> 3) * 1024 + (tid & 7) * 16; gt0 = *(const u32x4*)(gp + go); gt1 = *(const u32x4*)(gp + go + 8); }
        f2 fj[8], kin[8], qs[8];
        float* TOT = (float*)(lds + O_TOT);
        { f2 tot;
#pragma unroll
          for (int j = 0; j < 8; ++j) { const f2 e = ex2(min2(bf2(fr[j]) * (-LOG2E), 64.f)), sig = rcp2(1.0f + e);
              fj[j] = lbv + oml * sig; kin[j] = oml - oml * sig; tot = j == 0 ? fj[0] : tot * fj[j];
              if (!STATE_ONLY) { const f2 qq = bf2(qraw[j]); qs[j] = qq * rcp2(1.0f + ex2(min2(qq * (-LOG2E), 64.f))); } }
          *(f2*)(TOT + w * 128 + 2 * lane) = tot; }
        HG_BAR();
        { const int s2 = tid >> 4, v0 = (tid & 15) * 8;
          unsigned* vt = (unsigned*)((bf16*)(lds + O_VT) + v0 * LS + ((((s2 >> 2) ^ (tid & 7)) & 7) << 3) + 2 * (s2 & 3));
          vt[0 * (LS / 2)] = (vr[0].x & 0xffffu) | (vr[1].x << 16); vt[1 * (LS / 2)] = (vr[0].x >> 16) | (vr[1].x & 0xffff0000u);
          vt[2 * (LS / 2)] = (vr[0].y & 0xffffu) | (vr[1].y << 16); vt[3 * (LS / 2)] = (vr[0].y >> 16) | (vr[1].y & 0xffff0000u);
          vt[4 * (LS / 2)] = (vr[0].z & 0xffffu) | (vr[1].z << 16); vt[5 * (LS / 2)] = (vr[0].z >> 16) | (vr[1].z & 0xffff0000u);
          vt[6 * (LS / 2)] = (vr[0].w & 0xffffu) | (vr[1].w << 16); vt[7 * (LS / 2)] = (vr[0].w >> 16) | (vr[1].w & 0xffff0000u); }
        if (ld_ch < NCH) HG_LOADX(ld_ch, fr, vr);
        f2 lo4, hi4, part; { float one_ = 1.f; asm volatile("" : "+v"(one_)); part = (f2){one_, one_}; }
#pragma unroll
        for (int g8 = 0; g8 < 8; ++g8) { const f2 t_ = *(const f2*)(TOT + g8 * 128 + 2 * lane); if (g8 == 0) lo4 = t_; else if (g8 < 4) lo4 *= t_; else if (g8 == 4) hi4 = t_; else hi4 *= t_;
            const bool in_ = STATE_ONLY ? (g8 > w) : (w < 4 ? (g8 > w && g8 < 4) : (g8 >= 4 && g8 < w)); if (in_) part *= t_; }
        if (w == 0) {
            if (STATE_ONLY) { const f2 tt = lo4 * hi4; bseg *= tt; *(f2*)((float*)(lds + O_E1) + 2 * lane) = tt; }
            else { *(f2*)((float*)(lds + O_E1) + 2 * lane) = lo4; *(f2*)((float*)(lds + O_E2) + 2 * lane) = hi4; } }
        { f2 kt[8];
          const float TINY = 7.888609052210118e-31f;
          if (STATE_ONLY) {
              f2 s = part;
#pragma unroll
              for (int j = 7; j >= 0; --j) { kt[j] = kin[j] * s; s *= fj[j]; }
          } else {
              unsigned* QX = (unsigned*)((bf16*)(lds + O_QX) + (8 * w) * LQ + 2 * lane); unsigned* KX = (unsigned*)((bf16*)(lds + O_KX) + (8 * w) * LQ + 2 * lane);
              if (w < 4) { f2 s = part;
#pragma unroll
                  for (int j = 7; j >= 0; --j) { const f2 uc = max2(s, TINY), ed = rcp2(uc); kt[j] = kin[j] * uc; QX[j * (LQ / 2)] = pk2(qs[j] * ed); KX[j * (LQ / 2)] = pk2(kt[j]); s *= fj[j]; }
              } else { f2 p = part;
#pragma unroll
                  for (int j = 0; j < 8; ++j) { p *= fj[j]; const f2 wc = max2(p, TINY); kt[j] = kin[j] * rcp2(wc); QX[j * (LQ / 2)] = pk2(qs[j] * wc); KX[j * (LQ / 2)] = pk2(kt[j]); } }
          }
          u32x4* kd = (u32x4*)((bf16*)(lds + O_KT) + (2 * lane) * LS + 8 * w);
          kd[0] = (u32x4){cvtpk(kt[0].x, kt[1].x), cvtpk(kt[2].x, kt[3].x), cvtpk(kt[4].x, kt[5].x), cvtpk(kt[6].x, kt[7].x)};
          *(u32x4*)((bf16*)kd + LS) = (u32x4){cvtpk(kt[0].y, kt[1].y), cvtpk(kt[2].y, kt[3].y), cvtpk(kt[4].y, kt[5].y), cvtpk(kt[6].y, kt[7].y)}; }
        HG_BAR();
        f32x4 O[4];
        if (!STATE_ONLY) {
            for (int ti = w; ti < 12; ti += 8) {
                int I, J; if (ti < 1) { I = 0; J = 0; } else if (ti < 3) { I = 1; J = ti - 1; } else if (ti < 6) { I = 2; J = ti - 3; } else if (ti < 10) { I = 3; J = ti - 6; } else { I = (ti - 10) * 2; J = I + 1; }
                f32x4 acc = (f32x4){0.f, 0.f, 0.f, 0.f};
                if (ti < 10) {
                    const bf16* Kt = (const bf16*)(lds + O_KX) + (16 * J + c) * LQ + 8 * q; const bf16* Qt = (const bf16*)(lds + O_QX) + (16 * I + c) * LQ + 8 * q;
                    bf16x8 ka[4], qa[4];
#pragma unroll
                    for (int ks = 0; ks < 4; ++ks) { ka[ks] = *(const bf16x8*)(Kt + 32 * ks); qa[ks] = *(const bf16x8*)(Qt + 32 * ks); }
                    __builtin_amdgcn_sched_barrier(0);
#pragma unroll
                    for (int ks = 0; ks < 4; ++ks) acc = __builtin_amdgcn_mfma_f32_16x16x32_bf16(ka[ks], qa[ks], acc, 0, 0, 0);
                    if (I == J) {
#pragma unroll
                        for (int r = 0; r < 4; ++r) if (4 * q + r > c) acc[r] = 0.f; }
                }
                *(u32x2*)((bf16*)(lds + O_AM) + (16 * I + c) * LS + 16 * J + 4 * q) = (u32x2){cvtpk(acc[0], acc[1]), cvtpk(acc[2], acc[3])};
            }
            HG_BAR();
        }
        const bf16* VTw = (const bf16*)(lds + O_VT) + (16 * w + c) * LS; const int vsw = (2 * w + (c >> 3)) & 7;
        const float* E1 = (const float*)(lds + O_E1);
        if (!STATE_ONLY) {
            f32x4 e1[8]; u32x4 qa[4][4];
            const bf16x8 bv0 = *(const bf16x8*)(VTw + 8 * (q ^ vsw)), bv1 = *(const bf16x8*)(VTw + 8 * ((4 + q) ^ vsw));
#pragma unroll
            for (int kt_ = 0; kt_ < 8; ++kt_) e1[kt_] = *(const f32x4*)(E1 + 16 * kt_ + 4 * q);
#pragma unroll
            for (int ks = 0; ks < 4; ++ks)
#pragma unroll
                for (int mt = 0; mt < 4; ++mt) { const bf16* qh = (const bf16*)(lds + O_QX) + (16 * mt + c) * LQ + 32 * ks + 4 * q;
                    const u32x2 a0 = *(const u32x2*)qh, a1 = *(const u32x2*)(qh + 16); qa[ks][mt] = (u32x4){a0.x, a0.y, a1.x, a1.y}; }
            __builtin_amdgcn_sched_barrier(0);
#pragma unroll
            for (int kt_ = 0; kt_ < 8; ++kt_) S[kt_] = S[kt_] * e1[kt_];
#pragma unroll
            for (int mt = 0; mt < 4; ++mt) O[mt] = (f32x4){0.f, 0.f, 0.f, 0.f};
#pragma unroll
            for (int ks = 0; ks < 4; ++ks) {
                const u32x4 sb = (u32x4){cvtpk(S[2 * ks][0], S[2 * ks][1]), cvtpk(S[2 * ks][2], S[2 * ks][3]), cvtpk(S[2 * ks + 1][0], S[2 * ks + 1][1]), cvtpk(S[2 * ks + 1][2], S[2 * ks + 1][3])};
                const bf16x8 bS = __builtin_bit_cast(bf16x8, sb);
#pragma unroll
                for (int mt = 0; mt < 4; ++mt) O[mt] = __builtin_amdgcn_mfma_f32_16x16x32_bf16(__builtin_bit_cast(bf16x8, qa[ks][mt]), bS, O[mt], 0, 0, 0);
            }
            __builtin_amdgcn_sched_barrier(0);
            bf16x8 am[6], kh[8][2]; f32x4 e2[8];
#pragma unroll
            for (int mt = 0; mt < 4; ++mt) { const bf16* amp = (const bf16*)(lds + O_AM) + (16 * mt + c) * LS + 8 * q;
                am[mt] = *(const bf16x8*)amp; if (mt >= 2) am[2 + mt] = *(const bf16x8*)(amp + 32); }
#pragma unroll
            for (int kt_ = 0; kt_ < 4; ++kt_) { const bf16* khp = (const bf16*)(lds + O_KT) + (16 * kt_ + c) * LS + 8 * q; kh[kt_][0] = *(const bf16x8*)khp; kh[kt_][1] = *(const bf16x8*)(khp + 32); }
            __builtin_amdgcn_sched_barrier(0);
#pragma unroll
            for (int mt = 0; mt < 4; ++mt) { O[mt] = __builtin_amdgcn_mfma_f32_16x16x32_bf16(am[mt], bv0, O[mt], 0, 0, 0);
                if (mt >= 2) O[mt] = __builtin_amdgcn_mfma_f32_16x16x32_bf16(am[2 + mt], bv1, O[mt], 0, 0, 0); }
#pragma unroll
            for (int kt_ = 4; kt_ < 8; ++kt_) { const bf16* khp = (const bf16*)(lds + O_KT) + (16 * kt_ + c) * LS + 8 * q; kh[kt_][0] = *(const bf16x8*)khp; kh[kt_][1] = *(const bf16x8*)(khp + 32); }
            { const float* E2 = (const float*)(lds + O_E2);
#pragma unroll
              for (int kt_ = 0; kt_ < 8; ++kt_) e2[kt_] = *(const f32x4*)(E2 + 16 * kt_ + 4 * q); }
            __builtin_amdgcn_sched_barrier(0);
#pragma unroll
            for (int kt_ = 0; kt_ < 8; ++kt_) { S[kt_] = __builtin_amdgcn_mfma_f32_16x16x32_bf16(kh[kt_][0], bv0, S[kt_], 0, 0, 0);
                S[kt_] = __builtin_amdgcn_mfma_f32_16x16x32_bf16(kh[kt_][1], bv1, S[kt_], 0, 0, 0); }
#pragma unroll
            for (int kt_ = 0; kt_ < 8; ++kt_) S[kt_] = S[kt_] * e2[kt_];
        } else {
            const bf16x8 bv0 = *(const bf16x8*)(VTw + 8 * (q ^ vsw)), bv1 = *(const bf16x8*)(VTw + 8 * ((4 + q) ^ vsw));
#pragma unroll
            for (int kt_ = 0; kt_ < 8; ++kt_) S[kt_] = S[kt_] * *(const f32x4*)(E1 + 16 * kt_ + 4 * q);
#pragma unroll
            for (int kt_ = 0; kt_ < 8; ++kt_) { const bf16* khp = (const bf16*)(lds + O_KT) + (16 * kt_ + c) * LS + 8 * q;
                S[kt_] = __builtin_amdgcn_mfma_f32_16x16x32_bf16(*(const bf16x8*)khp, bv0, S[kt_], 0, 0, 0);
                S[kt_] = __builtin_amdgcn_mfma_f32_16x16x32_bf16(*(const bf16x8*)(khp + 32), bv1, S[kt_], 0, 0, 0); }
        }
        if (!STATE_ONLY) {
            float* OS = (float*)(lds + O_OSTF);
#pragma unroll
            for (int mt = 0; mt < 4; ++mt)
#pragma unroll
                for (int r = 0; r < 4; ++r) OS[(16 * mt + 4 * q + r) * LO + 16 * w + c] = O[mt][r];
            HG_BAR();
            const int t = tid >> 3, v0 = (tid & 7) * 16; const float* orow = OS + t * LO + v0;
            f32x4 x[4]; float ss = 0.f;
#pragma unroll
            for (int i = 0; i < 4; ++i) { x[i] = *(const f32x4*)(orow + 4 * i); ss += (x[i][0] * x[i][0] + x[i][1] * x[i][1]) + (x[i][2] * x[i][2] + x[i][3] * x[i][3]); }
            ss += __int_as_float(__builtin_amdgcn_update_dpp(0, __float_as_int(ss), 0xB1, 0xF, 0xF, false));
            ss += __int_as_float(__builtin_amdgcn_update_dpp(0, __float_as_int(ss), 0x4E, 0xF, 0xF, false));
            ss += __int_as_float(__builtin_amdgcn_ds_swizzle(__float_as_int(ss), 0x101F));
            const float rs = rsqrtf(ss * (1.0f / 128.0f) + 1e-5f);
            u32x4 o0, o1; const float* wv = (const float*)(lds + O_NW) + v0;
#define HG_G(w_, i_) ((i_) ? __uint_as_float((w_) & 0xffff0000u) : __uint_as_float((w_) << 16))
            o0.x = cvtpk(x[0][0] * rs * wv[0] * HG_G(gt0.x, 0), x[0][1] * rs * wv[1] * HG_G(gt0.x, 1)); o0.y = cvtpk(x[0][2] * rs * wv[2] * HG_G(gt0.y, 0), x[0][3] * rs * wv[3] * HG_G(gt0.y, 1));
            o0.z = cvtpk(x[1][0] * rs * wv[4] * HG_G(gt0.z, 0), x[1][1] * rs * wv[5] * HG_G(gt0.z, 1)); o0.w = cvtpk(x[1][2] * rs * wv[6] * HG_G(gt0.w, 0), x[1][3] * rs * wv[7] * HG_G(gt0.w, 1));
            o1.x = cvtpk(x[2][0] * rs * wv[8] * HG_G(gt1.x, 0), x[2][1] * rs * wv[9] * HG_G(gt1.x, 1)); o1.y = cvtpk(x[2][2] * rs * wv[10] * HG_G(gt1.y, 0), x[2][3] * rs * wv[11] * HG_G(gt1.y, 1));
            o1.z = cvtpk(x[3][0] * rs * wv[12] * HG_G(gt1.z, 0), x[3][1] * rs * wv[13] * HG_G(gt1.z, 1)); o1.w = cvtpk(x[3][2] * rs * wv[14] * HG_G(gt1.w, 0), x[3][3] * rs * wv[15] * HG_G(gt1.w, 1));
#undef HG_G
            bf16* dst = (Yo ? Yo : Yq) + ((size_t)ch * 64 + t) * po + v0;
            *(u32x4*)dst = o0; *(u32x4*)(dst + 8) = o1;
        }
    };
    if (STATE_ONLY) {
        HG_LOADX(0, fraw, vraw); HG_LOADX(1, fraw2, vraw2);
        for (int ch = 0; ch < NCH; ch += 2) { chunk(ch, fraw, vraw, ch + 2); chunk(ch + 1, (unsigned (&)[8])fraw2, (u32x4 (&)[2])vraw2, ch + 3); }
    } else {
        HG_LOADX(0, fraw, vraw);
        for (int ch = 0; ch < NCH; ++ch) chunk(ch, fraw, vraw, ch + 1);
    }
    if (STATE_ONLY) {
        float* sl = SLOC + (size_t)stream * 16384 + w * 64 + lane;
#pragma unroll
        for (int i = 0; i < 8; ++i)
#pragma unroll
            for (int r = 0; r < 4; ++r) sl[(size_t)(i * 4 + r) * 512] = S[i][r];
        if (w == 0) *(f2*)(DSEG + (size_t)stream * 128 + 2 * lane) = bseg;
    }
#undef HG_LOADX
}

__device__ __forceinline__ void hgrn_state128(char* lds, int tid, int stream, const bf16* Y, const float* lbl, int oi, float* SLOC, float* DSEG) {
    const int lane = tid & 63, w = __builtin_amdgcn_readfirstlane(tid >> 6), c = lane & 15, q = lane >> 4;
    const int seg = stream & 3, h = (stream >> 2) & 15, b = stream >> 6;
    if (seg == NSEG - 1) return;
    constexpr int CH = 128, NC = SEGLEN / CH, L2 = CH + 8, P_KT = 0, P_VT = P_KT + 128 * L2 * 2, P_TOT = P_VT + 128 * L2 * 2, P_E1 = P_TOT + 4096;
    f2 lbv = (f2){0.f, 0.f};
    if (oi == 1) { const float2 l0 = *(const float2*)(lbl + h * 128 + 2 * lane), l1 = *(const float2*)(lbl + 2048 + h * 128 + 2 * lane);
        lbv = (f2){1.0f / (1.0f + __builtin_amdgcn_exp2f((l0.x - l1.x) * LOG2E)), 1.0f / (1.0f + __builtin_amdgcn_exp2f((l0.y - l1.y) * LOG2E))}; }
    const f2 oml = 1.0f - lbv;
    const size_t row0 = (size_t)b * T + (size_t)seg * SEGLEN;
    const bf16* Yf = Y + row0 * PY + h * 128 + 2048; const bf16* Yv = Yf + 2048;
    f32x4 S[8];
#pragma unroll
    for (int i = 0; i < 8; ++i) S[i] = (f32x4){0.f, 0.f, 0.f, 0.f};
    f2 bseg; { float one_ = 1.f; asm volatile("" : "+v"(one_)); bseg = (f2){one_, one_}; }
    unsigned fr[16]; u32x4 vr[4];
#define HA_LOAD(cc) do { const size_t r_ = (size_t)(cc) * CH; \
        _Pragma("unroll") for (int j = 0; j < 16; ++j) fr[j] = *(const unsigned*)(Yf + (r_ + 16 * w + j) * PY + 2 * lane); \
        _Pragma("unroll") for (int i = 0; i < 4; ++i) vr[i] = *(const u32x4*)(Yv + (r_ + 4 * (tid >> 4) + i) * PY + (tid & 15) * 8); } while (0)
    HA_LOAD(0);
    float* TOT = (float*)(lds + P_TOT); float* E1 = (float*)(lds + P_E1);
    for (int ch = 0; ch < NC; ++ch) {
        f2 fj[16], kin[16];
        { f2 tot;
#pragma unroll
          for (int j = 0; j < 16; ++j) { const f2 e = ex2(bf2(fr[j]) * (-LOG2E)), sig = rcp2(1.0f + e);
              fj[j] = lbv + oml * sig; kin[j] = oml - oml * sig; tot = j == 0 ? fj[0] : tot * fj[j]; }
          *(f2*)(TOT + w * 128 + 2 * lane) = tot; }
        __syncthreads();
        { const int s4 = tid >> 4, v0 = (tid & 15) * 8;
          bf16* vt = (bf16*)(lds + P_VT) + v0 * L2 + ((((s4 >> 1) ^ (tid & 7)) & 15) << 3) + 4 * (s4 & 1);
#define HA_VW(i_, comp, hi_) *(u32x2*)(vt + (i_) * L2) = (hi_) ? (u32x2){(vr[0].comp >> 16) | (vr[1].comp & 0xffff0000u), (vr[2].comp >> 16) | (vr[3].comp & 0xffff0000u)} \
                                                              : (u32x2){(vr[0].comp & 0xffffu) | (vr[1].comp << 16), (vr[2].comp & 0xffffu) | (vr[3].comp << 16)}
          HA_VW(0, x, 0); HA_VW(1, x, 1); HA_VW(2, y, 0); HA_VW(3, y, 1); HA_VW(4, z, 0); HA_VW(5, z, 1); HA_VW(6, w, 0); HA_VW(7, w, 1);
#undef HA_VW
        }
        if (ch + 1 < NC) HA_LOAD(ch + 1);
        f2 tt, part; { float one_ = 1.f; asm volatile("" : "+v"(one_)); part = (f2){one_, one_}; }
#pragma unroll
        for (int g8 = 0; g8 < 8; ++g8) { const f2 t_ = *(const f2*)(TOT + g8 * 128 + 2 * lane); tt = g8 == 0 ? t_ : tt * t_; if (g8 > w) part *= t_; }
        if (w == 0) { bseg *= tt; *(f2*)(E1 + 2 * lane) = tt; }
        { f2 kt[16]; f2 s = part;
#pragma unroll
          for (int j = 15; j >= 0; --j) { kt[j] = kin[j] * s; s *= fj[j]; }
          u32x4* kd = (u32x4*)((bf16*)(lds + P_KT) + (2 * lane) * L2 + 16 * w);
          kd[0] = (u32x4){cvtpk(kt[0].x, kt[1].x), cvtpk(kt[2].x, kt[3].x), cvtpk(kt[4].x, kt[5].x), cvtpk(kt[6].x, kt[7].x)};
          kd[1] = (u32x4){cvtpk(kt[8].x, kt[9].x), cvtpk(kt[10].x, kt[11].x), cvtpk(kt[12].x, kt[13].x), cvtpk(kt[14].x, kt[15].x)};
          u32x4* kd1 = (u32x4*)((bf16*)kd + L2);
          kd1[0] = (u32x4){cvtpk(kt[0].y, kt[1].y), cvtpk(kt[2].y, kt[3].y), cvtpk(kt[4].y, kt[5].y), cvtpk(kt[6].y, kt[7].y)};
          kd1[1] = (u32x4){cvtpk(kt[8].y, kt[9].y), cvtpk(kt[10].y, kt[11].y), cvtpk(kt[12].y, kt[13].y), cvtpk(kt[14].y, kt[15].y)}; }
        __syncthreads();
        { const int kh = w >> 2, vq = w & 3;
          bf16x8 bv[2][4];
#pragma unroll
          for (int nt = 0; nt < 2; ++nt) { const bf16* VTw = (const bf16*)(lds + P_VT) + (32 * vq + 16 * nt + c) * L2; const int vsw = (4 * vq + 2 * nt + (c >> 3)) & 7;
#pragma unroll
              for (int ks = 0; ks < 4; ++ks) bv[nt][ks] = *(const bf16x8*)(VTw + 8 * ((4 * ks + q) ^ vsw)); }
#pragma unroll
          for (int kt = 0; kt < 4; ++kt) { const f32x4 e = *(const f32x4*)(E1 + 64 * kh + 16 * kt + 4 * q); S[kt * 2] = S[kt * 2] * e; S[kt * 2 + 1] = S[kt * 2 + 1] * e; }
#pragma unroll
          for (int g2 = 0; g2 < 2; ++g2) {
              bf16x8 kf[2][4];
#pragma unroll
              for (int kk = 0; kk < 2; ++kk) { const bf16* khp = (const bf16*)(lds + P_KT) + (16 * (4 * kh + 2 * g2 + kk) + c) * L2 + 8 * q;
#pragma unroll
                  for (int ks = 0; ks < 4; ++ks) kf[kk][ks] = *(const bf16x8*)(khp + 32 * ks); }
              __builtin_amdgcn_sched_barrier(0);
#pragma unroll
              for (int kk = 0; kk < 2; ++kk)
#pragma unroll
                  for (int nt = 0; nt < 2; ++nt)
#pragma unroll
                      for (int ks = 0; ks < 4; ++ks) S[(2 * g2 + kk) * 2 + nt] = __builtin_amdgcn_mfma_f32_16x16x32_bf16(kf[kk][ks], bv[nt][ks], S[(2 * g2 + kk) * 2 + nt], 0, 0, 0);
              __builtin_amdgcn_sched_barrier(0);
          }
        }
    }
#undef HA_LOAD
    { const int kh = w >> 2, vq = w & 3;
      float* sl = SLOC + (size_t)stream * 16384 + lane;
#pragma unroll
      for (int kt = 0; kt < 4; ++kt)
#pragma unroll
          for (int nt = 0; nt < 2; ++nt)
#pragma unroll
              for (int r = 0; r < 4; ++r) sl[(size_t)((4 * kh + kt) * 4 + r) * 512 + (2 * vq + nt) * 64] = S[kt * 2 + nt][r]; }
    if (w == 0) *(f2*)(DSEG + (size_t)stream * 128 + 2 * lane) = bseg;
}

__device__ __forceinline__ void hgrn_passB(char* lds, int tid, int stream, bf16* Y, const float* lbl, int oi, const float* nw, const float* SLOC, const float* DSEG, const bf16* GA, const bf16* GB) {
    const int lane = tid & 63, w = __builtin_amdgcn_readfirstlane(tid >> 6), c = lane & 15, q = lane >> 4, kh = w >> 2, vq = w & 3;
    const int seg = stream & 3, h = (stream >> 2) & 15, b = stream >> 6;
    f2 lbv = (f2){0.f, 0.f};
    if (oi == 1) { const float2 l0 = *(const float2*)(lbl + h * 128 + 2 * lane), l1 = *(const float2*)(lbl + 2048 + h * 128 + 2 * lane);
        lbv = (f2){1.0f / (1.0f + __builtin_amdgcn_exp2f((l0.x - l1.x) * LOG2E)), 1.0f / (1.0f + __builtin_amdgcn_exp2f((l0.y - l1.y) * LOG2E))}; }
    const f2 oml = 1.0f - lbv;
    const size_t row0 = (size_t)b * T + (size_t)seg * SEGLEN;
    bf16* Yq = Y + row0 * PY + h * 128; const bf16* Yf = Yq + 2048; const bf16* Yv = Yq + 4096;
    f32x4 S[8];
#pragma unroll
    for (int i = 0; i < 8; ++i) S[i] = (f32x4){0.f, 0.f, 0.f, 0.f};
    if (seg > 0) {
        const int s0 = stream - seg;
        float sl[3][32]; f32x4 dd[3][4];
#pragma unroll
        for (int k = 0; k < 3; ++k) { const int sp = seg - 3 + k, spc = sp < 0 ? 0 : sp;
            const float* slp = SLOC + (size_t)(s0 + spc) * 16384 + lane; const float* dg = DSEG + (size_t)(s0 + spc) * 128 + 64 * kh;
#pragma unroll
            for (int kt = 0; kt < 4; ++kt) { dd[k][kt] = *(const f32x4*)(dg + 16 * kt + 4 * q);
#pragma unroll
                for (int nt = 0; nt < 2; ++nt)
#pragma unroll
                    for (int r = 0; r < 4; ++r) sl[k][(kt * 2 + nt) * 4 + r] = slp[(size_t)((4 * kh + kt) * 4 + r) * 512 + (2 * vq + nt) * 64]; } }
#pragma unroll
        for (int k = 0; k < 3; ++k) { const bool valid = seg - 3 + k >= 0;
#pragma unroll
            for (int kt = 0; kt < 4; ++kt)
#pragma unroll
                for (int nt = 0; nt < 2; ++nt)
#pragma unroll
                    for (int r = 0; r < 4; ++r) S[kt * 2 + nt][r] = S[kt * 2 + nt][r] * dd[k][kt][r] + (valid ? sl[k][(kt * 2 + nt) * 4 + r] : 0.f); }
    }
    __builtin_amdgcn_sched_barrier(0);
    if (tid < 128) ((float*)(lds + O_NW))[tid] = nw[tid];
    unsigned qraw[8], fr[8]; u32x4 vr[2];
    const unsigned lo_f = (unsigned)lane * 4u, lo_v = (unsigned)((2 * (tid >> 4)) * PY + (tid & 15) * 8) * 2u, lo_o = (unsigned)((tid >> 3) * PY + (tid & 7) * 16) * 2u, lo_g = (unsigned)((tid >> 3) * 1024 + (tid & 7) * 16) * 2u;
#define HB_LOAD(cc) do { const size_t r_ = (size_t)(cc) * 64; \
        _Pragma("unroll") for (int j = 0; j < 8; ++j) { fr[j] = *(const unsigned*)((const char*)(Yf + (r_ + 8 * w + j) * PY) + lo_f); qraw[j] = *(const unsigned*)((const char*)(Yq + (r_ + 8 * w + j) * PY) + lo_f); } \
        _Pragma("unroll") for (int i = 0; i < 2; ++i) vr[i] = *(const u32x4*)((const char*)(Yv + (r_ + i) * PY) + lo_v); } while (0)
    const bf16* Gu = (h < 8 ? GA : GB) + row0 * 1024 + (h & 7) * 128;
    float* TOT = (float*)(lds + O_TOT);
    f2 fj[8], kin[8], qs[8];
#define HB_P2() do { f2 tot; \
        _Pragma("unroll") for (int j = 0; j < 8; ++j) { const f2 e = ex2(bf2(fr[j]) * (-LOG2E)), sig = rcp2(1.0f + e); \
            fj[j] = lbv + oml * sig; kin[j] = oml - oml * sig; tot = j == 0 ? fj[0] : tot * fj[j]; \
            const f2 qq = bf2(qraw[j]); qs[j] = qq * rcp2(1.0f + ex2(qq * (-LOG2E))); } \
        *(f2*)(TOT + w * 128 + 2 * lane) = tot; } while (0)
#define HB_PREP(ld_ch) do { \
        { const int s2 = tid >> 4, v0 = (tid & 15) * 8; \
          unsigned* vt = (unsigned*)((bf16*)(lds + O_VT) + v0 * LS + ((((s2 >> 2) ^ (tid & 7)) & 7) << 3) + 2 * (s2 & 3)); \
          vt[0 * (LS / 2)] = (vr[0].x & 0xffffu) | (vr[1].x << 16); vt[1 * (LS / 2)] = (vr[0].x >> 16) | (vr[1].x & 0xffff0000u); \
          vt[2 * (LS / 2)] = (vr[0].y & 0xffffu) | (vr[1].y << 16); vt[3 * (LS / 2)] = (vr[0].y >> 16) | (vr[1].y & 0xffff0000u); \
          vt[4 * (LS / 2)] = (vr[0].z & 0xffffu) | (vr[1].z << 16); vt[5 * (LS / 2)] = (vr[0].z >> 16) | (vr[1].z & 0xffff0000u); \
          vt[6 * (LS / 2)] = (vr[0].w & 0xffffu) | (vr[1].w << 16); vt[7 * (LS / 2)] = (vr[0].w >> 16) | (vr[1].w & 0xffff0000u); } \
        if ((ld_ch) < NCH) HB_LOAD(ld_ch); \
        f2 lo4, hi4, part; { float one_ = 1.f; asm volatile("" : "+v"(one_)); part = (f2){one_, one_}; } \
        _Pragma("unroll") for (int g8 = 0; g8 < 8; ++g8) { const f2 t_ = *(const f2*)(TOT + g8 * 128 + 2 * lane); if (g8 == 0) lo4 = t_; else if (g8 < 4) lo4 *= t_; else if (g8 == 4) hi4 = t_; else hi4 *= t_; \
            const bool in_ = w < 4 ? (g8 > w && g8 < 4) : (g8 >= 4 && g8 < w); if (in_) part *= t_; } \
        if (w == 0) { *(f2*)((float*)(lds + O_E1) + 2 * lane) = lo4; *(f2*)((float*)(lds + O_E2) + 2 * lane) = hi4; } \
        { f2 kt[8]; const float TINY = 7.888609052210118e-31f; \
          unsigned* QX = (unsigned*)((bf16*)(lds + O_QX) + (8 * w) * LQ + 2 * lane); unsigned* KX = (unsigned*)((bf16*)(lds + O_KX) + (8 * w) * LQ + 2 * lane); \
          if (w < 4) { f2 s = part; \
              _Pragma("unroll") for (int j = 7; j >= 0; --j) { const f2 uc = max2(s, TINY), ed = rcp2(uc); kt[j] = kin[j] * uc; QX[j * (LQ / 2)] = pk2(qs[j] * ed); KX[j * (LQ / 2)] = pk2(kt[j]); s *= fj[j]; } \
          } else { f2 p = part; \
              _Pragma("unroll") for (int j = 0; j < 8; ++j) { p *= fj[j]; const f2 wc = max2(p, TINY); kt[j] = kin[j] * rcp2(wc); QX[j * (LQ / 2)] = pk2(qs[j] * wc); KX[j * (LQ / 2)] = pk2(kt[j]); } } \
          u32x4* kd = (u32x4*)((bf16*)(lds + O_KT) + (2 * lane) * LS + 8 * w); \
          kd[0] = (u32x4){cvtpk(kt[0].x, kt[1].x), cvtpk(kt[2].x, kt[3].x), cvtpk(kt[4].x, kt[5].x), cvtpk(kt[6].x, kt[7].x)}; \
          *(u32x4*)((bf16*)kd + LS) = (u32x4){cvtpk(kt[0].y, kt[1].y), cvtpk(kt[2].y, kt[3].y), cvtpk(kt[4].y, kt[5].y), cvtpk(kt[6].y, kt[7].y)}; } } while (0)
#define HB_P6() do { \
        for (int ti = w; ti < 12; ti += 8) { \
            int I, J; if (ti < 1) { I = 0; J = 0; } else if (ti < 3) { I = 1; J = ti - 1; } else if (ti < 6) { I = 2; J = ti - 3; } else if (ti < 10) { I = 3; J = ti - 6; } else { I = (ti - 10) * 2; J = I + 1; } \
            f32x4 acc = (f32x4){0.f, 0.f, 0.f, 0.f}; \
            if (ti < 10) { \
                const bf16* Kt = (const bf16*)(lds + O_KX) + (16 * J + c) * LQ + 8 * q; const bf16* Qt = (const bf16*)(lds + O_QX) + (16 * I + c) * LQ + 8 * q; \
                bf16x8 ka[4], qa[4]; \
                _Pragma("unroll") for (int ks = 0; ks < 4; ++ks) { ka[ks] = *(const bf16x8*)(Kt + 32 * ks); qa[ks] = *(const bf16x8*)(Qt + 32 * ks); } \
                __builtin_amdgcn_sched_barrier(0); \
                _Pragma("unroll") for (int ks = 0; ks < 4; ++ks) acc = __builtin_amdgcn_mfma_f32_16x16x32_bf16(ka[ks], qa[ks], acc, 0, 0, 0); \
                if (I == J) { _Pragma("unroll") for (int r = 0; r < 4; ++r) if (4 * q + r > c) acc[r] = 0.f; } \
            } \
            *(u32x2*)((bf16*)(lds + O_AM) + (16 * I + c) * LS + 16 * J + 4 * q) = (u32x2){cvtpk(acc[0], acc[1]), cvtpk(acc[2], acc[3])}; \
        } } while (0)
    HB_LOAD(0);
    HB_P2();
    __syncthreads();
    HB_PREP(1);
    __syncthreads();
    HB_P6();
    __syncthreads();
    for (int ch = 0; ch < NCH; ++ch) {
        u32x4 gt0, gt1;
        { const char* gp = (const char*)(Gu + (size_t)ch * 64 * 1024); gt0 = *(const u32x4*)(gp + lo_g); gt1 = *(const u32x4*)(gp + lo_g + 16); }
        f32x4 O[8];
        { const float* E1 = (const float*)(lds + O_E1) + 64 * kh;
          bf16x8 bv[2][2];
#pragma unroll
          for (int nt = 0; nt < 2; ++nt) { const bf16* VTw = (const bf16*)(lds + O_VT) + (32 * vq + 16 * nt + c) * LS; const int vsw = (4 * vq + 2 * nt + (c >> 3)) & 7;
              bv[nt][0] = *(const bf16x8*)(VTw + 8 * (q ^ vsw)); bv[nt][1] = *(const bf16x8*)(VTw + 8 * ((4 + q) ^ vsw)); }
#pragma unroll
          for (int kt = 0; kt < 4; ++kt) { const f32x4 e = *(const f32x4*)(E1 + 16 * kt + 4 * q); S[kt * 2] = S[kt * 2] * e; S[kt * 2 + 1] = S[kt * 2 + 1] * e; }
#pragma unroll
          for (int i = 0; i < 8; ++i) O[i] = (f32x4){0.f, 0.f, 0.f, 0.f};
#pragma unroll
          for (int ks = 0; ks < 2; ++ks) {
              u32x4 qa[4];
#pragma unroll
              for (int mt = 0; mt < 4; ++mt) { const bf16* qh = (const bf16*)(lds + O_QX) + (16 * mt + c) * LQ + 64 * kh + 32 * ks + 4 * q;
                  const u32x2 a0 = *(const u32x2*)qh, a1 = *(const u32x2*)(qh + 16); qa[mt] = (u32x4){a0.x, a0.y, a1.x, a1.y}; }
              __builtin_amdgcn_sched_barrier(0);
#pragma unroll
              for (int nt = 0; nt < 2; ++nt) { const f32x4 s0_ = S[(2 * ks) * 2 + nt], s1_ = S[(2 * ks + 1) * 2 + nt];
                  const u32x4 sb = (u32x4){cvtpk(s0_[0], s0_[1]), cvtpk(s0_[2], s0_[3]), cvtpk(s1_[0], s1_[1]), cvtpk(s1_[2], s1_[3])};
                  const bf16x8 bS = __builtin_bit_cast(bf16x8, sb);
#pragma unroll
                  for (int mt = 0; mt < 4; ++mt) O[mt * 2 + nt] = __builtin_amdgcn_mfma_f32_16x16x32_bf16(__builtin_bit_cast(bf16x8, qa[mt]), bS, O[mt * 2 + nt], 0, 0, 0); }
              __builtin_amdgcn_sched_barrier(0); }
          { bf16x8 am[4];
#pragma unroll
            for (int mt = 0; mt < 4; ++mt) if (mt >= 2 * kh) am[mt] = *(const bf16x8*)((const bf16*)(lds + O_AM) + (16 * mt + c) * LS + 8 * q + 32 * kh);
            __builtin_amdgcn_sched_barrier(0);
#pragma unroll
            for (int mt = 0; mt < 4; ++mt) if (mt >= 2 * kh) {
#pragma unroll
                for (int nt = 0; nt < 2; ++nt) O[mt * 2 + nt] = __builtin_amdgcn_mfma_f32_16x16x32_bf16(am[mt], kh ? bv[nt][1] : bv[nt][0], O[mt * 2 + nt], 0, 0, 0); }
            __builtin_amdgcn_sched_barrier(0); }
#pragma unroll
          for (int g2 = 0; g2 < 2; ++g2) {
              bf16x8 kf[2][2];
#pragma unroll
              for (int kk = 0; kk < 2; ++kk) { const bf16* khp = (const bf16*)(lds + O_KT) + (16 * (4 * kh + 2 * g2 + kk) + c) * LS + 8 * q; kf[kk][0] = *(const bf16x8*)khp; kf[kk][1] = *(const bf16x8*)(khp + 32); }
              __builtin_amdgcn_sched_barrier(0);
#pragma unroll
              for (int kk = 0; kk < 2; ++kk)
#pragma unroll
                  for (int nt = 0; nt < 2; ++nt) { const int si = (2 * g2 + kk) * 2 + nt;
                      S[si] = __builtin_amdgcn_mfma_f32_16x16x32_bf16(kf[kk][0], bv[nt][0], S[si], 0, 0, 0);
                      S[si] = __builtin_amdgcn_mfma_f32_16x16x32_bf16(kf[kk][1], bv[nt][1], S[si], 0, 0, 0); }
              __builtin_amdgcn_sched_barrier(0);
          }
          { const float* E2 = (const float*)(lds + O_E2) + 64 * kh;
#pragma unroll
            for (int kt = 0; kt < 4; ++kt) { const f32x4 e = *(const f32x4*)(E2 + 16 * kt + 4 * q); S[kt * 2] = S[kt * 2] * e; S[kt * 2 + 1] = S[kt * 2 + 1] * e; } }
        }
        { float* OS = (float*)(lds + (kh ? O_OSTF1 : O_OSTF));
#pragma unroll
          for (int mt = 0; mt < 4; ++mt)
#pragma unroll
              for (int nt = 0; nt < 2; ++nt)
#pragma unroll
                  for (int r = 0; r < 4; ++r) OS[(16 * mt + 4 * q + r) * LO + 32 * vq + 16 * nt + c] = O[mt * 2 + nt][r]; }
        if (ch + 1 < NCH) HB_P2();
        __syncthreads();
        { const float* OS = (const float*)(lds + O_OSTF);
          const int t = tid >> 3, v0 = (tid & 7) * 16; const float* orow = OS + t * LO + v0;
          f32x4 x[4]; float ss = 0.f;
#pragma unroll
          for (int i = 0; i < 4; ++i) { x[i] = *(const f32x4*)(orow + 4 * i) + *(const f32x4*)(orow + (O_OSTF1 - O_OSTF) / 4 + 4 * i); ss += (x[i][0] * x[i][0] + x[i][1] * x[i][1]) + (x[i][2] * x[i][2] + x[i][3] * x[i][3]); }
          ss += __int_as_float(__builtin_amdgcn_update_dpp(0, __float_as_int(ss), 0xB1, 0xF, 0xF, false));
          ss += __int_as_float(__builtin_amdgcn_update_dpp(0, __float_as_int(ss), 0x4E, 0xF, 0xF, false));
          ss += __int_as_float(__builtin_amdgcn_ds_swizzle(__float_as_int(ss), 0x101F));
          const float rs = rsqrtf(ss * (1.0f / 128.0f) + 1e-5f);
          u32x4 o0, o1; const float* wv = (const float*)(lds + O_NW) + v0;
#define HG_G(w_, i_) ((i_) ? __uint_as_float((w_) & 0xffff0000u) : __uint_as_float((w_) << 16))
          o0.x = cvtpk(x[0][0] * rs * wv[0] * HG_G(gt0.x, 0), x[0][1] * rs * wv[1] * HG_G(gt0.x, 1)); o0.y = cvtpk(x[0][2] * rs * wv[2] * HG_G(gt0.y, 0), x[0][3] * rs * wv[3] * HG_G(gt0.y, 1));
          o0.z = cvtpk(x[1][0] * rs * wv[4] * HG_G(gt0.z, 0), x[1][1] * rs * wv[5] * HG_G(gt0.z, 1)); o0.w = cvtpk(x[1][2] * rs * wv[6] * HG_G(gt0.w, 0), x[1][3] * rs * wv[7] * HG_G(gt0.w, 1));
          o1.x = cvtpk(x[2][0] * rs * wv[8] * HG_G(gt1.x, 0), x[2][1] * rs * wv[9] * HG_G(gt1.x, 1)); o1.y = cvtpk(x[2][2] * rs * wv[10] * HG_G(gt1.y, 0), x[2][3] * rs * wv[11] * HG_G(gt1.y, 1));
          o1.z = cvtpk(x[3][0] * rs * wv[12] * HG_G(gt1.z, 0), x[3][1] * rs * wv[13] * HG_G(gt1.z, 1)); o1.w = cvtpk(x[3][2] * rs * wv[14] * HG_G(gt1.w, 0), x[3][3] * rs * wv[15] * HG_G(gt1.w, 1));
#undef HG_G
          char* dst = (char*)(Yq + (size_t)ch * 64 * PY) + lo_o;
          *(u32x4*)dst = o0; *(u32x4*)(dst + 16) = o1; }
        if (ch + 1 < NCH) HB_PREP(ch + 2);
        __syncthreads();
        if (ch + 1 < NCH) HB_P6();
        __syncthreads();
    }
#undef HB_LOAD
#undef HB_P2
#undef HB_PREP
#undef HB_P6
}
#undef HG_BAR
}
namespace sd {
typedef unsigned short bf16;
typedef short bf16x8 __attribute__((ext_vector_type(8)));
typedef float f32x4 __attribute__((ext_vector_type(4)));
typedef unsigned u32x4 __attribute__((ext_vector_type(4)));
typedef unsigned u32x2 __attribute__((ext_vector_type(2)));
constexpr int T = 4096, M = 4 * T, PY1 = 2816, PAO = 2048, LB = 136, LT = 72;
constexpr int O_BM = 0, O_CM = O_BM + 64 * LB * 2, O_BT = O_CM + 64 * LB * 2, O_XT = O_BT + 128 * LT * 2, O_DT = O_XT + 8 * 64 * LT * 2, O_AC = O_DT + 2048, LDS_BYTES = O_AC + 2048;
__device__ __forceinline__ float bf2f(unsigned v) { return __uint_as_float(v << 16); }
__device__ __forceinline__ float bflo(unsigned w) { return __uint_as_float(w << 16); }
__device__ __forceinline__ float bfhi(unsigned w) { return __uint_as_float(w & 0xffff0000u); }
typedef float f32x2_t __attribute__((ext_vector_type(2))); typedef __bf16 bf16x2_t __attribute__((ext_vector_type(2)));
__device__ __forceinline__ unsigned cvtpk(float lo, float hi) { f32x2_t v = {lo, hi}; bf16x2_t b = __builtin_convertvector(v, bf16x2_t); return __builtin_bit_cast(unsigned, b); }
__device__ __forceinline__ float fexp(float x) { return __builtin_amdgcn_exp2f(x * 1.4426950408889634f); }
__device__ __forceinline__ float silu(float x) { return x * __builtin_amdgcn_rcpf(1.0f + fexp(-x)); }
__device__ __forceinline__ float lget(float v, int src) { return __int_as_float(__builtin_amdgcn_ds_bpermute(src << 2, __float_as_int(v))); }

template <bool STATE_ONLY>
__device__ __forceinline__ void ssd_stage(char* lds, int tid, int g, size_t m0, int tg0, const bf16* Y1, const float* cw, const float* cb) {
    u32x2 rawA[11], rawB[11];
#define SD_SRC(cq_) ((cq_) < 128 ? g * 512 + (cq_) * 4 : (cq_) < 160 ? 1024 + g * 128 + ((cq_) - 128) * 4 : 1280 + g * 128 + ((cq_) - 160) * 4)
#define SD_LOAD(RAW, t_) do { const int cq_ = (t_) % 192, l0_ = ((t_) / 192) * 8; const bf16* yp_ = Y1 + (m0 + l0_) * PY1 + 1024 + SD_SRC(cq_); \
        _Pragma("unroll") for (int r = 0; r < 11; ++r) { RAW[r] = (u32x2){0u, 0u}; if (!(STATE_ONLY && cq_ >= 160) && tg0 + l0_ + r - 3 >= 0) RAW[r] = *(const u32x2*)(yp_ + (ptrdiff_t)(r - 3) * PY1); } } while (0)
#define SD_TASK(RAW, t_) do { const int tk_ = (t_); const int cq = tk_ % 192, l0 = (tk_ / 192) * 8; \
        if (!(STATE_ONLY && cq >= 160)) {                                           \
        const int src = SD_SRC(cq); \
        const f32x4 w0 = *(const f32x4*)(cw + src), w1 = *(const f32x4*)(cw + 1536 + src), w2 = *(const f32x4*)(cw + 3072 + src), w3 = *(const f32x4*)(cw + 4608 + src), bb = *(const f32x4*)(cb + src); \
          \
        bf16* tdst = cq < 128 ? (bf16*)(lds + O_XT) + ((cq >> 4) * 64 + (cq & 15) * 4) * LT + l0 : (bf16*)(lds + O_BT) + ((cq - 128) & 31) * 4 * LT + l0; \
        bf16* rdst = (cq < 160 ? (bf16*)(lds + O_BM) + (cq - 128) * 4 : (bf16*)(lds + O_CM) + (cq - 160) * 4) + l0 * LB; \
        unsigned tp[4][4];                                                           \
        _Pragma("unroll") for (int r = 0; r < 8; r += 2) { \
            const f32x4 x0 = (f32x4){bflo(RAW[r].x), bfhi(RAW[r].x), bflo(RAW[r].y), bfhi(RAW[r].y)}, x1 = (f32x4){bflo(RAW[r + 1].x), bfhi(RAW[r + 1].x), bflo(RAW[r + 1].y), bfhi(RAW[r + 1].y)}, \
                        x2 = (f32x4){bflo(RAW[r + 2].x), bfhi(RAW[r + 2].x), bflo(RAW[r + 2].y), bfhi(RAW[r + 2].y)}, x3 = (f32x4){bflo(RAW[r + 3].x), bfhi(RAW[r + 3].x), bflo(RAW[r + 3].y), bfhi(RAW[r + 3].y)}, \
                        x4 = (f32x4){bflo(RAW[r + 4].x), bfhi(RAW[r + 4].x), bflo(RAW[r + 4].y), bfhi(RAW[r + 4].y)}; \
            const f32x4 a = bb + w0 * x0 + w1 * x1 + w2 * x2 + w3 * x3, b_ = bb + w0 * x1 + w1 * x2 + w2 * x3 + w3 * x4; \
            const f32x4 oa = (f32x4){silu(a[0]), silu(a[1]), silu(a[2]), silu(a[3])}, ob = (f32x4){silu(b_[0]), silu(b_[1]), silu(b_[2]), silu(b_[3])}; \
            _Pragma("unroll") for (int i = 0; i < 4; ++i) tp[i][r >> 1] = cvtpk(oa[i], ob[i]); \
            if (cq >= 128 && (!STATE_ONLY || cq >= 160)) { *(u32x2*)(rdst + r * LB) = (u32x2){cvtpk(oa[0], oa[1]), cvtpk(oa[2], oa[3])}; *(u32x2*)(rdst + (r + 1) * LB) = (u32x2){cvtpk(ob[0], ob[1]), cvtpk(ob[2], ob[3])}; } \
        } \
        if (cq < 160) { _Pragma("unroll") for (int i = 0; i < 4; ++i) *(u32x4*)(tdst + i * LT) = (u32x4){tp[i][0], tp[i][1], tp[i][2], tp[i][3]}; } \
        } } while (0)
    if (STATE_ONLY) {
#pragma unroll 1
        for (int t = tid; t < 192 * 8; t += 512) { SD_LOAD(rawA, t); SD_TASK(rawA, t); }
    } else {
        SD_LOAD(rawA, tid); SD_LOAD(rawB, tid + 512);
        SD_TASK(rawA, tid);
        SD_LOAD(rawA, tid + 1024);
        SD_TASK(rawB, tid + 512);
        SD_TASK(rawA, tid + 1024);
    }
#undef SD_SRC
#undef SD_LOAD
#undef SD_TASK
}

template <bool STATE_ONLY>
__device__ __forceinline__ void ssd_unit(char* lds, int tid, int u, const bf16* Y1, const float* FDt, const float* cw, const float* cb, const float* dt_bias, const float* A_log, const float* Dsk,
                                         const float* nw, u32x4* STL, float* DEC, bf16* AO) {
    const int lane = tid & 63, w = __builtin_amdgcn_readfirstlane(tid >> 6), c = lane & 15, q = lane >> 4;
    const int g = u & 1, cidx = (u >> 1) & 31, b = u >> 6, h = 8 * g + w;
    const size_t mc = (size_t)b * T + (size_t)cidx * 128;
    const float Ah = -fexp(A_log[h]), dtb = dt_bias[h], Dh = Dsk[h];
    f32x4 st[STATE_ONLY ? 32 : 1];
    u32x4 bS[STATE_ONLY ? 1 : 16];
    if (STATE_ONLY) {
#pragma unroll
        for (int i = 0; i < 32; ++i) st[i] = (f32x4){0.f, 0.f, 0.f, 0.f};
    } else {
        const u32x4* sl = STL + (size_t)u * 8192 + w * 64 + lane;
#pragma unroll
        for (int i = 0; i < 16; ++i) bS[i] = sl[(size_t)i * 512];
    }
    float fdv = FDt[(size_t)(8 + h) * M + mc + lane];
    ssd_stage<STATE_ONLY>(lds, tid, g, mc, cidx * 128, Y1, cw, cb);
    float atot_chunk = 0.f;
    bf16* XTw = (bf16*)(lds + O_XT) + w * 64 * LT;
    float* DTl = (float*)(lds + O_DT) + w * 64; float* ACl = (float*)(lds + O_AC) + w * 64;
#pragma unroll
    for (int sub = 0; sub < 2; ++sub) {
        const size_t m0 = mc + sub * 64; const int tg0 = cidx * 128 + sub * 64;
        int lane_s = tid & 63; asm volatile("" : "+v"(lane_s));
        const int lane = lane_s, c = lane & 15, q = lane >> 4; (void)tg0;
        float atot;
        { const float xx = fdv + dtb; const float u_ = fexp(-fabsf(xx)); const float dt = fmaxf(xx, 0.f) + (u_ < 1e-4f ? u_ * (1.0f - 0.5f * u_) : __builtin_amdgcn_logf(1.0f + u_) * 0.6931471805599453f);
          float ac = dt * Ah;
#pragma unroll
          for (int o_ = 1; o_ < 64; o_ <<= 1) { const float v = lget(ac, lane - o_); if (lane >= o_) ac += v; }
          DTl[lane] = dt; ACl[lane] = ac; atot = __int_as_float(__builtin_amdgcn_readlane(__float_as_int(ac), 63)); }
        atot_chunk += atot;
        __syncthreads();
        u32x4 z0, z1, z2; f32x4 n0, n1; int lo_ = 0;
        if (STATE_ONLY) {
            const float ea = fexp(atot);
#pragma unroll
            for (int i = 0; i < 32; ++i) st[i] = st[i] * ea;
#pragma unroll
            for (int ks2 = 0; ks2 < 2; ++ks2) {
                bf16x8 xw[4];
                { const f32x4 d0 = *(const f32x4*)(DTl + 32 * ks2 + 8 * q), d1 = *(const f32x4*)(DTl + 32 * ks2 + 8 * q + 4), a0 = *(const f32x4*)(ACl + 32 * ks2 + 8 * q), a1 = *(const f32x4*)(ACl + 32 * ks2 + 8 * q + 4);
                  float wl[8];
#pragma unroll
                  for (int j = 0; j < 4; ++j) { wl[j] = d0[j] * fexp(fminf(atot - a0[j], 0.f)); wl[4 + j] = d1[j] * fexp(fminf(atot - a1[j], 0.f)); }
#pragma unroll
                  for (int pt = 0; pt < 4; ++pt) { const u32x4 xv = *(const u32x4*)(XTw + (16 * pt + c) * LT + 32 * ks2 + 8 * q);
                      const u32x4 t_ = (u32x4){cvtpk(bflo(xv.x) * wl[0], bfhi(xv.x) * wl[1]), cvtpk(bflo(xv.y) * wl[2], bfhi(xv.y) * wl[3]), cvtpk(bflo(xv.z) * wl[4], bfhi(xv.z) * wl[5]), cvtpk(bflo(xv.w) * wl[6], bfhi(xv.w) * wl[7])};
                      xw[pt] = __builtin_bit_cast(bf16x8, t_); } }
#pragma unroll
                for (int nt = 0; nt < 8; ++nt) { const bf16x8 af = *(const bf16x8*)((const bf16*)(lds + O_BT) + (16 * nt + c) * LT + 32 * ks2 + 8 * q);
#pragma unroll
                    for (int pt = 0; pt < 4; ++pt) st[nt * 4 + pt] = __builtin_amdgcn_mfma_f32_16x16x32_bf16(af, xw[pt], st[nt * 4 + pt], 0, 0, 0); }
            }
        } else {
            u32x4 xw[8];
            if (sub == 0) {
#pragma unroll
                for (int ks2 = 0; ks2 < 2; ++ks2) {
                    const f32x4 d0 = *(const f32x4*)(DTl + 32 * ks2 + 8 * q), d1 = *(const f32x4*)(DTl + 32 * ks2 + 8 * q + 4), a0 = *(const f32x4*)(ACl + 32 * ks2 + 8 * q), a1 = *(const f32x4*)(ACl + 32 * ks2 + 8 * q + 4);
                    float wl[8];
#pragma unroll
                    for (int j = 0; j < 4; ++j) { wl[j] = d0[j] * fexp(fminf(atot - a0[j], 0.f)); wl[4 + j] = d1[j] * fexp(fminf(atot - a1[j], 0.f)); }
#pragma unroll
                    for (int pt = 0; pt < 4; ++pt) { const u32x4 xv = *(const u32x4*)(XTw + (16 * pt + c) * LT + 32 * ks2 + 8 * q);
                        xw[ks2 * 4 + pt] = (u32x4){cvtpk(bflo(xv.x) * wl[0], bfhi(xv.x) * wl[1]), cvtpk(bflo(xv.y) * wl[2], bfhi(xv.y) * wl[3]), cvtpk(bflo(xv.z) * wl[4], bfhi(xv.z) * wl[5]), cvtpk(bflo(xv.w) * wl[6], bfhi(xv.w) * wl[7])}; }
                }
            }
#pragma unroll
            for (int Ii = 0; Ii < 4; ++Ii) { const int I = 3 - Ii;
                f32x4 y[4];
#pragma unroll
                for (int pt = 0; pt < 4; ++pt) y[pt] = (f32x4){0.f, 0.f, 0.f, 0.f};
                u32x4 cfr[4]; bf16x8 cst[4], bfr[2][4];
#pragma unroll
                for (int ks = 0; ks < 4; ++ks) { const bf16* cp = (const bf16*)(lds + O_CM) + (16 * I + c) * LB + 32 * ks + 4 * q;
                    const u32x2 a0 = *(const u32x2*)cp, a1 = *(const u32x2*)(cp + 16); cfr[ks] = (u32x4){a0.x, a0.y, a1.x, a1.y}; }
                const f32x4 ac4 = *(const f32x4*)(ACl + 16 * I + 4 * q); const float acl = ACl[16 * I + c];
#pragma unroll
                for (int ks = 0; ks < 4; ++ks) { cst[ks] = *(const bf16x8*)((const bf16*)(lds + O_CM) + (16 * I + c) * LB + 8 * q + 32 * ks); bfr[0][ks] = *(const bf16x8*)((const bf16*)(lds + O_BM) + c * LB + 8 * q + 32 * ks); }
                __builtin_amdgcn_sched_barrier(0);
#pragma unroll
                for (int ks = 0; ks < 4; ++ks)
#pragma unroll
                    for (int pt = 0; pt < 4; ++pt) y[pt] = __builtin_amdgcn_mfma_f32_16x16x32_bf16(__builtin_bit_cast(bf16x8, cfr[ks]), __builtin_bit_cast(bf16x8, bS[ks * 4 + pt]), y[pt], 0, 0, 0);
                { const f32x4 e = (f32x4){fexp(ac4[0]), fexp(ac4[1]), fexp(ac4[2]), fexp(ac4[3])};
#pragma unroll
                  for (int pt = 0; pt < 4; ++pt) y[pt] = y[pt] * e; }
                u32x2 xp[4];
#pragma unroll
                for (int J = 0; J < 4; ++J) {
                    if (J > I) { xp[J] = (u32x2){0u, 0u}; continue; }
                    if (J + 1 <= I) {
#pragma unroll
                        for (int ks = 0; ks < 4; ++ks) bfr[(J + 1) & 1][ks] = *(const bf16x8*)((const bf16*)(lds + O_BM) + (16 * (J + 1) + c) * LB + 8 * q + 32 * ks); }
                    const f32x4 acs = *(const f32x4*)(ACl + 16 * J + 4 * q), dts = *(const f32x4*)(DTl + 16 * J + 4 * q);
                    __builtin_amdgcn_sched_barrier(0);
                    f32x4 acc = (f32x4){0.f, 0.f, 0.f, 0.f};
#pragma unroll
                    for (int ks = 0; ks < 4; ++ks) acc = __builtin_amdgcn_mfma_f32_16x16x32_bf16(bfr[J & 1][ks], cst[ks], acc, 0, 0, 0);
                    float v[4];
#pragma unroll
                    for (int r = 0; r < 4; ++r) { v[r] = acc[r] * fexp(fminf(acl - acs[r], 0.f)) * dts[r]; if (J == I && 4 * q + r > c) v[r] = 0.f; }
                    xp[J] = (u32x2){cvtpk(v[0], v[1]), cvtpk(v[2], v[3])};
                }
                { u32x4 xfr[2][4];
#pragma unroll
                  for (int ks2 = 0; ks2 < 2; ++ks2) {
                      if (ks2 == 1 && I < 2) continue;
#pragma unroll
                      for (int pt = 0; pt < 4; ++pt) { const bf16* xq = XTw + (16 * pt + c) * LT + 32 * ks2 + 4 * q;
                          const u32x2 b0 = *(const u32x2*)xq, b1 = *(const u32x2*)(xq + 16); xfr[ks2][pt] = (u32x4){b0.x, b0.y, b1.x, b1.y}; } }
                  __builtin_amdgcn_sched_barrier(0);
#pragma unroll
                  for (int ks2 = 0; ks2 < 2; ++ks2) {
                      if (ks2 == 1 && I < 2) continue;
                      const u32x4 aa = (u32x4){xp[2 * ks2].x, xp[2 * ks2].y, xp[2 * ks2 + 1].x, xp[2 * ks2 + 1].y}; const bf16x8 af = __builtin_bit_cast(bf16x8, aa);
#pragma unroll
                      for (int pt = 0; pt < 4; ++pt) y[pt] = __builtin_amdgcn_mfma_f32_16x16x32_bf16(af, __builtin_bit_cast(bf16x8, xfr[ks2][pt]), y[pt], 0, 0, 0); } }
                u32x2 xv[4];
#pragma unroll
                for (int pt = 0; pt < 4; ++pt) xv[pt] = *(const u32x2*)(XTw + (16 * pt + c) * LT + 16 * I + 4 * q);
#pragma unroll
                for (int pt = 0; pt < 4; ++pt) {
                    const float y0 = y[pt][0] + Dh * bflo(xv[pt].x), y1 = y[pt][1] + Dh * bfhi(xv[pt].x), y2 = y[pt][2] + Dh * bflo(xv[pt].y), y3 = y[pt][3] + Dh * bfhi(xv[pt].y);
                    *(u32x2*)(XTw + (8 * (c & 7) + 2 * pt + (c >> 3)) * LT + 16 * I + 4 * (q ^ (w & 3))) = (u32x2){cvtpk(y0, y1), cvtpk(y2, y3)}; }
            }
            if (sub == 0) {
                const float ea = fexp(atot);
#pragma unroll
                for (int ks = 0; ks < 4; ++ks) {
                    const bf16x8 a00 = *(const bf16x8*)((const bf16*)(lds + O_BT) + (16 * (2 * ks) + c) * LT + 8 * q), a01 = *(const bf16x8*)((const bf16*)(lds + O_BT) + (16 * (2 * ks) + c) * LT + 32 + 8 * q);
                    const bf16x8 a10 = *(const bf16x8*)((const bf16*)(lds + O_BT) + (16 * (2 * ks + 1) + c) * LT + 8 * q), a11 = *(const bf16x8*)((const bf16*)(lds + O_BT) + (16 * (2 * ks + 1) + c) * LT + 32 + 8 * q);
#pragma unroll
                    for (int pt = 0; pt < 4; ++pt) { const u32x4 p_ = bS[ks * 4 + pt];
                        f32x4 t0 = (f32x4){bflo(p_.x) * ea, bfhi(p_.x) * ea, bflo(p_.y) * ea, bfhi(p_.y) * ea}, t1 = (f32x4){bflo(p_.z) * ea, bfhi(p_.z) * ea, bflo(p_.w) * ea, bfhi(p_.w) * ea};
                        t0 = __builtin_amdgcn_mfma_f32_16x16x32_bf16(a00, __builtin_bit_cast(bf16x8, xw[pt]), t0, 0, 0, 0); t0 = __builtin_amdgcn_mfma_f32_16x16x32_bf16(a01, __builtin_bit_cast(bf16x8, xw[4 + pt]), t0, 0, 0, 0);
                        t1 = __builtin_amdgcn_mfma_f32_16x16x32_bf16(a10, __builtin_bit_cast(bf16x8, xw[pt]), t1, 0, 0, 0); t1 = __builtin_amdgcn_mfma_f32_16x16x32_bf16(a11, __builtin_bit_cast(bf16x8, xw[4 + pt]), t1, 0, 0, 0);
                        bS[ks * 4 + pt] = (u32x4){cvtpk(t0[0], t0[1]), cvtpk(t0[2], t0[3]), cvtpk(t1[0], t1[1]), cvtpk(t1[2], t1[3])}; }
                }
            }
            lo_ = lane; asm volatile("" : "+v"(lo_));
            { const bf16* zp = Y1 + (m0 + w) * PY1 + g * 512 + lo_ * 8; z0 = *(const u32x4*)zp; z1 = *(const u32x4*)(zp + (size_t)8 * PY1); z2 = *(const u32x4*)(zp + (size_t)16 * PY1); }
            { const float* nwp = nw + g * 512 + lo_ * 8; n0 = *(const f32x4*)nwp; n1 = *(const f32x4*)(nwp + 4); }
        }
        __syncthreads();
        if (!STATE_ONLY) {
            const bf16* ysl = (const bf16*)(lds + O_XT) + ((lo_ >> 3) * 64 + (lo_ & 7)) * LT;
            const int ysw = (lo_ >> 3) & 3;
            const bf16* zp = Y1 + (m0 + w) * PY1 + g * 512 + lo_ * 8; bf16* op = AO + (m0 + w) * PAO + 1024 + g * 512 + lo_ * 8;
#pragma unroll 1
            for (int i = 0; i < 8; ++i) { const int l = w + 8 * i; const u32x4 zv = z0; z0 = z1; z1 = z2;
                if (i + 3 < 8) z2 = *(const u32x4*)(zp + (size_t)(8 * (i + 3)) * PY1);
                const int lc = (l & ~15) | ((((l >> 2) & 3) ^ ysw) << 2) | (l & 3);
                u32x4 yv; yv.x = (unsigned)ysl[lc] | ((unsigned)ysl[8 * LT + lc] << 16); yv.y = (unsigned)ysl[16 * LT + lc] | ((unsigned)ysl[24 * LT + lc] << 16);
                yv.z = (unsigned)ysl[32 * LT + lc] | ((unsigned)ysl[40 * LT + lc] << 16); yv.w = (unsigned)ysl[48 * LT + lc] | ((unsigned)ysl[56 * LT + lc] << 16);
                float v[8] = {bflo(yv.x) * silu(bflo(zv.x)), bfhi(yv.x) * silu(bfhi(zv.x)), bflo(yv.y) * silu(bflo(zv.y)), bfhi(yv.y) * silu(bfhi(zv.y)),
                              bflo(yv.z) * silu(bflo(zv.z)), bfhi(yv.z) * silu(bfhi(zv.z)), bflo(yv.w) * silu(bflo(zv.w)), bfhi(yv.w) * silu(bfhi(zv.w))};
                float ss = 0.f;
#pragma unroll
                for (int j = 0; j < 8; ++j) ss += v[j] * v[j];
                ss += __int_as_float(__builtin_amdgcn_update_dpp(0, __float_as_int(ss), 0xB1, 0xF, 0xF, false));
                ss += __int_as_float(__builtin_amdgcn_update_dpp(0, __float_as_int(ss), 0x4E, 0xF, 0xF, false));
                ss += __int_as_float(__builtin_amdgcn_update_dpp(0, __float_as_int(ss), 0x141, 0xF, 0xF, false));
                ss += __int_as_float(__builtin_amdgcn_update_dpp(0, __float_as_int(ss), 0x140, 0xF, 0xF, false));
                ss = (__int_as_float(__builtin_amdgcn_readlane(__float_as_int(ss), 0)) + __int_as_float(__builtin_amdgcn_readlane(__float_as_int(ss), 16)))
                   + (__int_as_float(__builtin_amdgcn_readlane(__float_as_int(ss), 32)) + __int_as_float(__builtin_amdgcn_readlane(__float_as_int(ss), 48)));
                const float rs = rsqrtf(ss * (1.0f / 512.0f) + 1e-5f);
                const u32x4 ov = (u32x4){cvtpk(v[0] * rs * n0[0], v[1] * rs * n0[1]), cvtpk(v[2] * rs * n0[2], v[3] * rs * n0[3]), cvtpk(v[4] * rs * n1[0], v[5] * rs * n1[1]), cvtpk(v[6] * rs * n1[2], v[7] * rs * n1[3])};
                *(u32x4*)(op + (size_t)(8 * i) * PAO) = ov; }
            __syncthreads();
        }
        if (sub == 0) { fdv = FDt[(size_t)(8 + h) * M + mc + 64 + lane]; ssd_stage<STATE_ONLY>(lds, tid, g, mc + 64, cidx * 128 + 64, Y1, cw, cb); }
    }
    if (STATE_ONLY) {
        u32x4* sl = STL + (size_t)u * 8192 + w * 64 + lane;
#pragma unroll
        for (int ks = 0; ks < 4; ++ks)
#pragma unroll
            for (int pt = 0; pt < 4; ++pt) { const f32x4 s0 = st[(2 * ks) * 4 + pt], s1 = st[(2 * ks + 1) * 4 + pt];
                sl[(size_t)(ks * 4 + pt) * 512] = (u32x4){cvtpk(s0[0], s0[1]), cvtpk(s0[2], s0[3]), cvtpk(s1[0], s1[1]), cvtpk(s1[2], s1[3])}; }
        if (lane == 0) DEC[(size_t)(b * 32 + cidx) * 16 + h] = fexp(atot_chunk);
    }
}
__device__ __forceinline__ void ssd_scan(size_t gtid, size_t gsz, u32x4* STL, const float* DEC) {
    for (size_t col = gtid; col < (size_t)8 * 16384; col += gsz) {
        const int bg = (int)(col >> 14), e2 = (int)(col & 16383), b = bg >> 1, g = bg & 1, wv = (e2 >> 7) & 7;
        u32x2 v[32]; float d[32];
#pragma unroll
        for (int cc = 0; cc < 32; ++cc) { v[cc] = *((const u32x2*)(STL + (size_t)((b * 32 + cc) * 2 + g) * 8192) + e2); d[cc] = DEC[(size_t)(b * 32 + cc) * 16 + g * 8 + wv]; }
        float z_ = 0.f; asm volatile("" : "+v"(z_)); f32x4 run = (f32x4){z_, z_, z_, z_};
#pragma unroll
        for (int cc = 0; cc < 32; ++cc) { u32x2* p = (u32x2*)(STL + (size_t)((b * 32 + cc) * 2 + g) * 8192) + e2;
            *p = (u32x2){cvtpk(run[0], run[1]), cvtpk(run[2], run[3])};
            run = run * d[cc] + (f32x4){bflo(v[cc].x), bfhi(v[cc].x), bflo(v[cc].y), bfhi(v[cc].y)}; }
    }
}
}
#define LAS __attribute__((address_space(3)))
#define XB_TMO      128
#define XB_XCNT(j)  (256  + 64 * (j))
#define XB_XSUB(j)  (1280 + 64 * (j))
#define XB_XGEN(j)  (2304 + 64 * (j))
#define XB_TOP      3328
#define XB_TOPGEN   3392
#define XCD_BAR_WORDS 3456
#define XB_SPIN_CAP (1u << 18)

__device__ __forceinline__ unsigned xb_ld(unsigned* p)              { return __hip_atomic_load(p, __ATOMIC_RELAXED, __HIP_MEMORY_SCOPE_AGENT); }
__device__ __forceinline__ unsigned xb_add(unsigned* p, unsigned v) { return __hip_atomic_fetch_add(p, v, __ATOMIC_RELAXED, __HIP_MEMORY_SCOPE_AGENT); }
__device__ __forceinline__ unsigned xb_xcc_id() { return (unsigned)__builtin_amdgcn_s_getreg((3 << 11) | 20) & 0xFu; }
#define XB_SPIN(cond, bar) do { unsigned _sp = 0; while (cond) { __builtin_amdgcn_s_sleep(1); \
    if ((++_sp & 255u) == 0u) { if (xb_ld(&(bar)[XB_TMO])) break; if (_sp > XB_SPIN_CAP) { atomicAdd(&(bar)[XB_TMO], 1u); break; } } } } while (0)

struct XcdBarrier {
    unsigned* bar; unsigned x;
    volatile LAS unsigned* st;
};

__device__ __forceinline__ XcdBarrier xcd_barrier_post(unsigned* bar, volatile LAS unsigned* st) {
    XcdBarrier b; b.bar = bar; b.x = xb_xcc_id(); b.st = st;
    if (threadIdx.x == 0) (void)xb_add(&bar[XB_XCNT(b.x)], 1u);
    return b;
}
__device__ __forceinline__ void xcd_barrier_complete(unsigned* bar, unsigned x, unsigned& nloc, unsigned& nx) {
    const unsigned G = gridDim.x * gridDim.y * gridDim.z;
    unsigned sum, cnt, mine, sp = 0u;
    for (;;) {
        sum = 0u; cnt = 0u; mine = 0u;
#pragma unroll
        for (unsigned j = 0; j < 16; ++j) { const unsigned c = xb_ld(&bar[XB_XCNT(j)]); sum += c; cnt += (c > 0u) ? 1u : 0u; mine = (j == x) ? c : mine; }
        if (sum == G) break;
        __builtin_amdgcn_s_sleep(1);
        if ((++sp & 255u) == 0u) { if (xb_ld(&bar[XB_TMO])) break; if (sp > XB_SPIN_CAP) { atomicAdd(&bar[XB_TMO], 1u); break; } }
    }
    nloc = mine > 0u ? mine : 1u; nx = cnt > 0u ? cnt : 1u;
}

__device__ __forceinline__ void xcd_barrier(const XcdBarrier& b, const bool leader  ) {
    asm volatile("s_waitcnt vmcnt(0)" ::: "memory");
    __syncthreads();
    if (leader) {
        unsigned* bar = b.bar;
        __builtin_amdgcn_s_waitcnt(0);
        unsigned nloc = b.st[0], nx = b.st[1];
        if (nloc == 0u) { xcd_barrier_complete(bar, b.x, nloc, nx); b.st[0] = nloc; b.st[1] = nx; }
        const unsigned old = xb_add(&bar[XB_XSUB(b.x)], 1u);
        const unsigned gen = old / nloc;
        if (old + 1u == (gen + 1u) * nloc) {
            __builtin_amdgcn_fence(__ATOMIC_RELEASE, "agent");
            asm volatile("s_waitcnt vmcnt(0)" ::: "memory");
            const unsigned og = xb_add(&bar[XB_TOP], 1u);
            const unsigned tg = og / nx;
            if (og + 1u == (tg + 1u) * nx) xb_add(&bar[XB_TOPGEN], 1u);
            else XB_SPIN(xb_ld(&bar[XB_TOPGEN]) == tg, bar);
            __builtin_amdgcn_fence(__ATOMIC_ACQUIRE, "agent");
            xb_add(&bar[XB_XGEN(b.x)], 1u);
            asm volatile("s_waitcnt vmcnt(0)" ::: "memory");
        } else {
            XB_SPIN(xb_ld(&bar[XB_XGEN(b.x)]) == gen, bar);
            __builtin_amdgcn_fence(__ATOMIC_ACQUIRE, "agent");
            asm volatile("s_waitcnt vmcnt(0)" ::: "memory");
        }
    }
    __syncthreads();
}
namespace hy {
typedef unsigned short bf16;
constexpr int B = 4, T = 4096, D = 1024, M = B * T;
constexpr int EVEN_IN = 6680, ODD_IN = 8192;
constexpr int NE = 6912;
constexpr int NE1 = 2816, NE2 = 3072;
constexpr int NO1 = 6144, NO2 = 2048;
constexpr size_t MiB = 1u << 20;
constexpr size_t WS_CTL = 0, CTL_ZERO_BYTES = 64 * 1024;
constexpr size_t WS_RS = 512 * 1024, WS_FDT = 1 * MiB, WS_SS = 3 * MiB, WS_CS = 4 * MiB, WS_WA = 5 * MiB, WS_WB = 21 * MiB, WS_AO = 25 * MiB, WS_Y = 89 * MiB, WS_YODD = 25 * MiB;
constexpr size_t WS_NRM = WS_CS + 640 * 1024;
constexpr size_t WS_STL = WS_Y + 88 * MiB, WS_DEC = WS_CS + 512 * 1024;
constexpr size_t WS_SLOC = WS_WA, WS_GB = WS_YODD + 192 * MiB, WS_DSEG = WS_GB + 32 * MiB;
constexpr int CW_QCNT = 8192;
constexpr int CW_BAR = 4096;
constexpr int RING_BYTES = 155648, MISC_OFF = RING_BYTES + 320, LDS_BYTES = 157696;
constexpr int NT = 512, NWV = 8;

__device__ __forceinline__ unsigned f2bf(float f) { unsigned u = __float_as_uint(f); return (u + 0x7fffu + ((u >> 16) & 1u)) >> 16; }
__device__ __forceinline__ float bf2f(bf16 v) { return __uint_as_float((unsigned)v << 16); }
__device__ __forceinline__ float lx(float v, int mask, int lane) { return __int_as_float(__builtin_amdgcn_ds_bpermute((lane ^ mask) << 2, __float_as_int(v))); }
__device__ __forceinline__ float lget(float v, int src) { return __int_as_float(__builtin_amdgcn_ds_bpermute(src << 2, __float_as_int(v))); }
__device__ __forceinline__ float wave_sum(float v, int lane) {
#pragma unroll
    for (int o = 1; o < 64; o <<= 1) v += lx(v, o, lane);
    return v;
}
__device__ __forceinline__ float sigmoid_f(float x) { return 1.0f / (1.0f + __expf(-x)); }
__device__ __forceinline__ float silu_f(float x) { return x / (1.0f + __expf(-x)); }
__device__ __forceinline__ float log1p_fast(float u) { return u < 1e-4f ? u * (1.0f - 0.5f * u) : __builtin_amdgcn_logf(1.0f + u) * 0.6931471805599453f; }
__device__ __forceinline__ float log_sigmoid_f(float x) { return fminf(x, 0.f) - log1p_fast(__expf(-fabsf(x))); }
__device__ __forceinline__ float softplus_f(float x) { return fmaxf(x, 0.f) + log1p_fast(__expf(-fabsf(x))); }

__device__ __forceinline__ void ph_prologue(int gw, int ngw, int lane, const float* __restrict__ x, bf16* __restrict__ hi, float* __restrict__ RS) {
    for (int m0 = gw; m0 < M; m0 += 4 * ngw) {
        float4 v[4][4];
#pragma unroll
        for (int r = 0; r < 4; ++r)
#pragma unroll
            for (int j = 0; j < 4; ++j) v[r][j] = m0 + r * ngw < M ? *(const float4*)(x + (size_t)(m0 + r * ngw) * D + j * 256 + lane * 4) : make_float4(0.f, 0.f, 0.f, 0.f);
#pragma unroll
        for (int r = 0; r < 4; ++r) { const int m = m0 + r * ngw; float s = 0.f; if (m >= M) break;
#pragma unroll
            for (int j = 0; j < 4; ++j) { const float4 a = v[r][j]; s += (a.x * a.x + a.y * a.y) + (a.z * a.z + a.w * a.w);
                *(uint2*)(hi + (size_t)m * D + j * 256 + lane * 4) = make_uint2(f2bf(a.x) | (f2bf(a.y) << 16), f2bf(a.z) | (f2bf(a.w) << 16)); }
            s = wave_sum(s, lane);
            if (lane == 0) RS[m] = rsqrtf(s * (1.0f / 1024.0f) + 1e-5f); }
    }
}
__device__ __forceinline__ int even_map(int n) {
    if (n < 4096) return n;
    if (n < 5120) return 4104 + (n - 4096);
    if (n < 6656) return 5128 + (n - 5120);
    if (n < 6664) return 4096 + (n - 6656);
    if (n < 6680) return 6664 + (n - 6664);
    return -1;
}
template <int MAP, bool HAS_NW>
__device__ __forceinline__ void ph_convert_w(LAS float* tile_, int bid, int nb_grid, int tid, const float* __restrict__ W, int K, int Nsrc, int Ndst, const float* __restrict__ nw, bf16* __restrict__ Wt) {
    LAS unsigned char* tile = (LAS unsigned char*)tile_;
    const int l32 = tid & 31, kp = tid >> 5;
    const int nb = Ndst / 128, kb = K / 64, ntile = nb * kb;
    float4 v[2][2]; float wk[2][2];
#define CV_LOAD(it_) do { const int n0_ = ((it_) % nb) * 128, k0_ = ((it_) / nb) * 64; const int n_ = n0_ + 4 * l32; const int sc_ = MAP == 1 ? even_map(n_) : n_; \
        _Pragma("unroll") for (int p_ = 0; p_ < 2; ++p_) _Pragma("unroll") for (int e_ = 0; e_ < 2; ++e_) { const int k_ = k0_ + 2 * (kp + 16 * p_) + e_; \
            v[p_][e_] = sc_ >= 0 ? *(const float4*)(W + (size_t)k_ * Nsrc + sc_) : make_float4(0.f, 0.f, 0.f, 0.f); wk[p_][e_] = HAS_NW ? nw[k_] : 1.f; } } while (0)
    int it = bid;
    if (it < ntile) CV_LOAD(it);
    for (; it < ntile; it += nb_grid) {
        const int n0 = (it % nb) * 128, k0 = (it / nb) * 64;
#pragma unroll
        for (int p = 0; p < 2; ++p) { const float4 a = v[p][0], b = v[p][1]; const float wa = wk[p][0], wb = wk[p][1];
            LAS unsigned char* dst = tile + (4 * l32) * 132 + (kp + 16 * p) * 4;
            *(LAS unsigned*)(dst) = f2bf(a.x * wa) | (f2bf(b.x * wb) << 16); *(LAS unsigned*)(dst + 132) = f2bf(a.y * wa) | (f2bf(b.y * wb) << 16);
            *(LAS unsigned*)(dst + 264) = f2bf(a.z * wa) | (f2bf(b.z * wb) << 16); *(LAS unsigned*)(dst + 396) = f2bf(a.w * wa) | (f2bf(b.w * wb) << 16); }
        __syncthreads();
        if (it + nb_grid < ntile) CV_LOAD(it + nb_grid);
#pragma unroll
        for (int r = 0; r < 2; ++r) { const int c = tid + 512 * r, n = c >> 3, j = c & 7; const LAS unsigned* src = (const LAS unsigned*)(tile + n * 132 + j * 16);
            uint4 o; o.x = src[0]; o.y = src[1]; o.z = src[2]; o.w = src[3];
            *(uint4*)(Wt + (size_t)(n0 + n) * K + k0 + 8 * j) = o; }
        __syncthreads();
    }
#undef CV_LOAD
}

__device__ __forceinline__ void ph_rstd(size_t gtid, size_t gsz, const float* __restrict__ SS, float* __restrict__ RS) {
    for (size_t m = gtid; m < (size_t)M; m += gsz) { float s = 0.f;
#pragma unroll
        for (int p = 0; p < 16; ++p) s += SS[(size_t)p * M + m];
        RS[m] = rsqrtf(s * (1.0f / 1024.0f) + 1e-5f); }
}
__device__ __forceinline__ void ph_fox_cumsum(LAS float* red  , int bid, int tid, int lane, int wv, const float* __restrict__ FDt, const float* __restrict__ f_bias, float* __restrict__ CS) {
    if (bid >= 32) return;
    const int b = bid >> 3, h = bid & 7; const float fb = f_bias[h];
    const float4* src = (const float4*)(FDt + (size_t)h * M + (size_t)b * T) + tid * 2;
    const float4 x0 = src[0], x1 = src[1];
    float v[8] = {log_sigmoid_f(x0.x + fb), log_sigmoid_f(x0.y + fb), log_sigmoid_f(x0.z + fb), log_sigmoid_f(x0.w + fb), log_sigmoid_f(x1.x + fb), log_sigmoid_f(x1.y + fb), log_sigmoid_f(x1.z + fb), log_sigmoid_f(x1.w + fb)};
#pragma unroll
    for (int j = 1; j < 8; ++j) v[j] += v[j - 1];
    float inc = v[7];
#pragma unroll
    for (int o = 1; o < 64; o <<= 1) { const float u = lget(inc, lane - o); if (lane >= o) inc += u; }
    if (lane == 63) red[wv] = inc;
    __syncthreads();
    float pre = inc - v[7];
    for (int j = 0; j < wv; ++j) pre += red[j];
    const float sc = -11.313708498984761f;
    float4* dst = (float4*)(CS + (size_t)bid * T) + tid * 2;
    dst[0] = make_float4((pre + v[0]) * sc, (pre + v[1]) * sc, (pre + v[2]) * sc, (pre + v[3]) * sc);
    dst[1] = make_float4((pre + v[4]) * sc, (pre + v[5]) * sc, (pre + v[6]) * sc, (pre + v[7]) * sc);
    __syncthreads();
}
__device__ __forceinline__ void ph_fox_attn(LAS float* qsb  , int gw, int ngw, int wv, int lane, const bf16* __restrict__ Y2, const float* __restrict__ CS, bf16* __restrict__ AO) {
    LAS float* qs = qsb + wv * 128;
    for (int rr = gw; rr < B * 8 * T; rr += ngw) {
        const int bh = rr / T, tt = rr % T, t = (bh & 1) ? (T - 1 - tt) : tt, b = bh >> 3, h = bh & 7;
        const size_t mq = (size_t)b * T + t;
        const bf16* qp = Y2 + mq * NE2 + h * 128;
        const float scale = 0.08838834764831845f;
        __syncthreads();
        qs[lane] = bf2f(qp[lane]) * scale; qs[lane + 64] = bf2f(qp[lane + 64]) * scale;
        __syncthreads();
        const float* cs = CS + (size_t)bh * T; const float ct = cs[t];
        float mrun = -1e30f, l = 0.f, o0 = 0.f, o1 = 0.f;
        for (int j0 = 0; j0 <= t; j0 += 64) {
            const int j = j0 + lane; float s = -INFINITY;
            if (j <= t) {
                const bf16* kp = Y2 + ((size_t)b * T + j) * NE2 + 1024 + h * 128; float a = 0.f;
#pragma unroll 4
                for (int d = 0; d < 128; d += 8) { const uint4 kk = *(const uint4*)(kp + d);
                    a += qs[d + 0] * __uint_as_float(kk.x << 16) + qs[d + 1] * __uint_as_float(kk.x & 0xffff0000u) + qs[d + 2] * __uint_as_float(kk.y << 16) + qs[d + 3] * __uint_as_float(kk.y & 0xffff0000u)
                       + qs[d + 4] * __uint_as_float(kk.z << 16) + qs[d + 5] * __uint_as_float(kk.z & 0xffff0000u) + qs[d + 6] * __uint_as_float(kk.w << 16) + qs[d + 7] * __uint_as_float(kk.w & 0xffff0000u); }
                s = a + (ct - cs[j]);
            }
            float tm = s;
#pragma unroll
            for (int o = 1; o < 64; o <<= 1) tm = fmaxf(tm, lx(tm, o, lane));
            const float mn = fmaxf(mrun, tm), alpha = __expf(mrun - mn); const float p = __expf(s - mn);
            l = l * alpha + wave_sum(p, lane); o0 *= alpha; o1 *= alpha; mrun = mn;
            const int nk = min(64, t - j0 + 1);
            const bf16* vp = Y2 + ((size_t)b * T + j0) * NE2 + 2048 + h * 128;
            for (int jj = 0; jj < nk; ++jj) { const float pj = __int_as_float(__builtin_amdgcn_readlane(__float_as_int(p), jj)); o0 += pj * bf2f(vp[(size_t)jj * NE2 + lane]); o1 += pj * bf2f(vp[(size_t)jj * NE2 + lane + 64]); }
        }
        const float inv = 1.0f / l; const bf16* gp = Y2 + mq * NE2 + 3072 + h * 128;
        AO[mq * 2048 + h * 128 + lane] = (bf16)f2bf(o0 * inv * silu_f(bf2f(gp[lane])));
        AO[mq * 2048 + h * 128 + lane + 64] = (bf16)f2bf(o1 * inv * silu_f(bf2f(gp[lane + 64])));
    }
}

__device__ __forceinline__ void ph_ssd_conv(size_t gtid, size_t gsz, const bf16* __restrict__ Y1, const float* __restrict__ cw, const float* __restrict__ cb, bf16* __restrict__ XC) {
    const size_t total = (size_t)M * 1536;
    for (size_t i = gtid; i < total; i += gsz) {
        const int m = (int)(i / 1536), ch = (int)(i % 1536), t = m % T; float a = cb[ch];
#pragma unroll
        for (int k = 0; k < 4; ++k) { const int tt = t - 3 + k; if (tt >= 0) a += cw[k * 1536 + ch] * bf2f(Y1[(size_t)(m - 3 + k) * NE1 + 1024 + ch]); }
        XC[i] = (bf16)f2bf(silu_f(a));
    }
}
__device__ __forceinline__ void ph_ssd_scan(int gw, int ngw, int lane, const bf16* __restrict__ Y1, const bf16* __restrict__ XC, const float* __restrict__ FDt, const float* __restrict__ dt_bias,
                                            const float* __restrict__ A_log, const float* __restrict__ Dsk, bf16* __restrict__ AO) {
    for (int w = gw; w < B * 16 * 64; w += ngw) {
        const int p = w & 63, h = (w >> 6) & 15, b = w >> 10, g = h >> 3;
        const float A = -__expf(A_log[h]), dtb = dt_bias[h], Dh = Dsk[h];
        float s0 = 0.f, s1 = 0.f;
        for (int t = 0; t < T; ++t) {
            const size_t m = (size_t)b * T + t;
            const float dt = softplus_f(FDt[(size_t)(8 + h) * M + m] + dtb);
            const float xv = bf2f(XC[m * 1536 + h * 64 + p]);
            const float dec = __expf(dt * A), dx = dt * xv;
            const bf16* bp = XC + m * 1536 + 1024 + g * 128; const bf16* cp = XC + m * 1536 + 1280 + g * 128;
            s0 = dec * s0 + dx * bf2f(bp[lane]); s1 = dec * s1 + dx * bf2f(bp[lane + 64]);
            float y = wave_sum(bf2f(cp[lane]) * s0 + bf2f(cp[lane + 64]) * s1, lane);
            if (lane == 0) { y = (y + Dh * xv) * silu_f(bf2f(Y1[m * NE1 + h * 64 + p])); AO[m * 2048 + 1024 + h * 64 + p] = (bf16)f2bf(y); }
        }
    }
}
__device__ __forceinline__ void ph_ssd_norm(int gw, int ngw, int lane, bf16* __restrict__ AO, const float* __restrict__ nw) {
    for (int w = gw; w < M * 2; w += ngw) {
        const int g = w & 1; const size_t m = w >> 1;
        bf16* p = AO + m * 2048 + 1024 + g * 512 + lane * 8;
        const uint4 v = *(const uint4*)p; float f[8] = {__uint_as_float(v.x << 16), __uint_as_float(v.x & 0xffff0000u), __uint_as_float(v.y << 16), __uint_as_float(v.y & 0xffff0000u),
                                                       __uint_as_float(v.z << 16), __uint_as_float(v.z & 0xffff0000u), __uint_as_float(v.w << 16), __uint_as_float(v.w & 0xffff0000u)};
        float s = 0.f;
#pragma unroll
        for (int i = 0; i < 8; ++i) s += f[i] * f[i];
        s = wave_sum(s, lane); const float r = rsqrtf(s * (1.0f / 512.0f) + 1e-5f); const float* wp = nw + g * 512 + lane * 8;
        uint4 o; o.x = f2bf(f[0] * r * wp[0]) | (f2bf(f[1] * r * wp[1]) << 16); o.y = f2bf(f[2] * r * wp[2]) | (f2bf(f[3] * r * wp[3]) << 16);
        o.z = f2bf(f[4] * r * wp[4]) | (f2bf(f[5] * r * wp[5]) << 16); o.w = f2bf(f[6] * r * wp[6]) | (f2bf(f[7] * r * wp[7]) << 16);
        *(uint4*)p = o;
    }
}

__device__ __forceinline__ void ph_hgrn_scan(int gw, int ngw, int lane, const bf16* __restrict__ Y, const float* __restrict__ lbl, int oi, int h0, bf16* __restrict__ ORAW) {
    for (int w = gw; w < B * 8 * 128; w += ngw) {
        const int v = w & 127, hh = (w >> 7) & 7, b = w >> 10, h = h0 + hh;
        float lb0 = 0.f, lb1 = 0.f;
        if (oi == 1) { const int c0 = h * 128 + lane, c1 = c0 + 64; lb0 = sigmoid_f(lbl[2048 + c0] - lbl[c0]); lb1 = sigmoid_f(lbl[2048 + c1] - lbl[c1]); }
        float s0 = 0.f, s1 = 0.f;
        for (int t = 0; t < T; ++t) {
            const size_t m = (size_t)b * T + t; const bf16* yp = Y + m * NO1;
            const float q0 = silu_f(bf2f(yp[h * 128 + lane])), q1 = silu_f(bf2f(yp[h * 128 + lane + 64]));
            const float f0 = bf2f(yp[2048 + h * 128 + lane]), f1 = bf2f(yp[2048 + h * 128 + lane + 64]);
            const float iv = bf2f(yp[4096 + h * 128 + v]);
            const float g0 = lb0 + (1.f - lb0) * sigmoid_f(f0), g1 = lb1 + (1.f - lb1) * sigmoid_f(f1);
            const float k0 = (1.f - lb0) * sigmoid_f(-f0), k1 = (1.f - lb1) * sigmoid_f(-f1);
            s0 = g0 * s0 + k0 * iv; s1 = g1 * s1 + k1 * iv;
            const float o = wave_sum(q0 * s0 + q1 * s1, lane);
            if (lane == 0) ORAW[m * 1024 + hh * 128 + v] = (bf16)f2bf(o);
        }
    }
}
__device__ __forceinline__ void ph_hgrn_norm(int gw, int ngw, int lane, const bf16* __restrict__ ORAW, const float* __restrict__ nw, int h0, bf16* __restrict__ Y) {
    for (int w = gw; w < M * 8; w += ngw) {
        const int hh = w & 7; const size_t m = w >> 3;
        const unsigned v = *(const unsigned*)(ORAW + m * 1024 + hh * 128 + lane * 2);
        const float a = __uint_as_float(v << 16), c = __uint_as_float(v & 0xffff0000u);
        const float s = wave_sum(a * a + c * c, lane), r = rsqrtf(s * (1.0f / 128.0f) + 1e-5f);
        *(unsigned*)(Y + m * NO1 + (h0 + hh) * 128 + lane * 2) = f2bf(a * r * nw[lane * 2]) | (f2bf(c * r * nw[lane * 2 + 1]) << 16);
    }
}
__device__ __forceinline__ void ph_final(int gw, int ngw, int lane, const bf16* __restrict__ hf, const float* __restrict__ SS, const float* __restrict__ fw, float* __restrict__ out) {
    float4 wv[4];
#pragma unroll
    for (int j = 0; j < 4; ++j) wv[j] = *(const float4*)(fw + j * 256 + lane * 4);
    for (int m0 = gw; m0 < M; m0 += 4 * ngw) {
        uint2 a[4][4]; float s[4];
#pragma unroll
        for (int r = 0; r < 4; ++r) { const int m = min(m0 + r * ngw, M - 1); s[r] = lane < 16 ? SS[(size_t)lane * M + m] : 0.f;
#pragma unroll
            for (int j = 0; j < 4; ++j) a[r][j] = *(const uint2*)(hf + (size_t)m * NO1 + j * 256 + lane * 4); }
#pragma unroll
        for (int r = 0; r < 4; ++r) { const int m = m0 + r * ngw; if (m >= M) break;
            const float rr = rsqrtf(wave_sum(s[r], lane) * (1.0f / 1024.0f) + 1e-5f);
#pragma unroll
            for (int j = 0; j < 4; ++j) { const uint2 q = a[r][j];
                *(float4*)(out + (size_t)m * D + j * 256 + lane * 4) = make_float4(__uint_as_float(q.x << 16) * rr * wv[j].x, __uint_as_float(q.x & 0xffff0000u) * rr * wv[j].y, __uint_as_float(q.y << 16) * rr * wv[j].z, __uint_as_float(q.y & 0xffff0000u) * rr * wv[j].w); } }
    }
}
struct Params {
    const float* x; const float* norm_w; const float* final_w; const float* even_w_in; const float* even_w_out; const float* fox_f_bias;
    const float* conv_w; const float* conv_b; const float* dt_bias; const float* A_log; const float* ssd_D; const float* ssd_nw;
    const float* odd_w_in; const float* odd_w_out; const float* lb_logits; const float* hgrn_nw;
    float* out; unsigned char* ws;
};

typedef const __attribute__((address_space(4))) Params* ParamsK;
__device__ __forceinline__ ParamsK kargs() { ParamsK p = (ParamsK)__builtin_amdgcn_kernarg_segment_ptr(); asm volatile("" : "+s"(p)); return p; }
__device__ __forceinline__ int tid_fresh(int wv0) { int l = __builtin_amdgcn_mbcnt_hi(~0u, __builtin_amdgcn_mbcnt_lo(~0u, 0u)); asm volatile("" : "+v"(l)); return wv0 * 64 + l; }
#define PH_IDS() const int tid = tid_fresh(wv0), lane = tid & 63, wv = wv0; int G_ = gridDim.x, bid_ = blockIdx.x; asm volatile("" : "+s"(G_), "+s"(bid_)); const int G = G_, bid = bid_, gw = bid * NWV + wv, ngw = G * NWV; \
    const size_t gtid = (size_t)bid * NT + tid, gsz = (size_t)G * NT; (void)lane; (void)gw; (void)ngw; (void)gtid; (void)gsz; (void)wv
#define GP(T, p) ((T*)(__attribute__((address_space(1))) T*)(p))
#define PH_PTRS() ParamsK P = kargs(); unsigned char* ws = GP(unsigned char, P->ws); bf16* hi = GP(bf16, P->out); bf16* lo = hi + (size_t)M * D; \
    float* FDt = (float*)(ws + WS_FDT); float* SS = (float*)(ws + WS_SS); float* CS = (float*)(ws + WS_CS); float* RS = (float*)(ws + WS_RS); (void)RS; \
    bf16* WA = (bf16*)(ws + WS_WA); bf16* WB = (bf16*)(ws + WS_WB); bf16* AO = (bf16*)(ws + WS_AO); \
    bf16* Y = (bf16*)(ws + WS_Y); sd::u32x4* STL = (sd::u32x4*)(ws + WS_STL); float* DEC = (float*)(ws + WS_DEC); bf16* YO = (bf16*)(ws + WS_YODD); float* SLOC = (float*)(ws + WS_SLOC); float* DSEG = (float*)(ws + WS_DSEG); bf16* HFB = (bf16*)(ws + WS_YODD) + 2048; float* NRM = (float*)(ws + WS_NRM); \
    (void)hi; (void)lo; (void)FDt; (void)SS; (void)CS; (void)WA; (void)WB; (void)AO; (void)Y; (void)STL; (void)DEC; (void)YO; (void)SLOC; (void)DSEG; (void)HFB; (void)NRM
#define PF(field) GP(const float, P->field)
#define GRID_BAR() do { ParamsK Pb = kargs(); XcdBarrier bar_; bar_.bar = (unsigned*)(GP(unsigned char, Pb->ws) + WS_CTL) + CW_BAR; bar_.x = xb_xcc_id(); \
    bar_.st = (volatile LAS unsigned*)((LAS unsigned char*)lds + MISC_OFF) + 8; xcd_barrier(bar_, tid_fresh(wv0) == 0); } while (0)

__global__ void __launch_bounds__(512, 2) mega_fwd(Params Pval) {
    extern __shared__ __attribute__((aligned(16))) unsigned char lds[];
#define LL ((LAS unsigned char*)lds)
#define SCR ((LAS float*)lds)
    const int wv0 = __builtin_amdgcn_readfirstlane((int)threadIdx.x >> 6);
    { const int tid0 = threadIdx.x;
      for (int u = tid0; u < (LDS_BYTES - RING_BYTES) / 4; u += NT) ((LAS unsigned*)(LL + RING_BYTES))[u] = 0u;
      __syncthreads();
      ParamsK Pb = kargs(); (void)xcd_barrier_post((unsigned*)(GP(unsigned char, Pb->ws) + WS_CTL) + CW_BAR, (volatile LAS unsigned*)(LL + MISC_OFF) + 8); }
    for (int li = 0; li < 2; ++li) {
        { PH_IDS(); PH_PTRS();
          ph_convert_w<1, true>(SCR, bid, G, tid, PF(even_w_in) + (size_t)li * D * EVEN_IN, D, EVEN_IN, NE, PF(norm_w) + (size_t)(2 * li) * D, WA);
          ph_convert_w<0, false>(SCR, bid, G, tid, PF(even_w_out) + (size_t)li * 2048 * D, 2048, D, D, nullptr, WB);
          if (li == 0) ph_prologue(gw, ngw, lane, PF(x), hi, RS); else ph_rstd(gtid, gsz, SS, RS); }
        GRID_BAR();
        { PH_PTRS(); int G_ = gridDim.x, bid_ = blockIdx.x; asm volatile("" : "+s"(G_), "+s"(bid_)); const int G = G_, bid = bid_;
          pg8::Gemm g{hi, WA + (size_t)4096 * D, M, NE1, D, D}; pg8::EpiIn E{Y, NE1, RS, FDt, 10, M, nullptr, nullptr, 1 << 30, nullptr, nullptr, 0}; pg8::StaticOrder S; S.init(M, NE1, G, bid); S.wv = wv0;
          pg8::gemm_phase<pg8::EpiIn, pg8::StaticOrder, true, true>(LL, g, S, E); }
        GRID_BAR();
        { PH_IDS(); PH_PTRS();
          if (bid < 256) sd::ssd_unit<true>((char*)lds, tid, bid, Y, FDt, PF(conv_w) + (size_t)li * 4 * 1536, PF(conv_b) + (size_t)li * 1536, PF(dt_bias) + li * 16, PF(A_log) + li * 16, PF(ssd_D) + li * 16,
                                            PF(ssd_nw) + (size_t)li * 1024, STL, DEC, AO);
          ph_fox_cumsum(SCR, bid, tid, lane, wv, FDt, PF(fox_f_bias) + li * 8, CS); }
        GRID_BAR();
        { PH_IDS(); PH_PTRS(); sd::ssd_scan(gtid, gsz, STL, DEC); }
        GRID_BAR();
        { PH_IDS(); PH_PTRS();
          if (bid < 256) sd::ssd_unit<false>((char*)lds, tid, bid, Y, FDt, PF(conv_w) + (size_t)li * 4 * 1536, PF(conv_b) + (size_t)li * 1536, PF(dt_bias) + li * 16, PF(A_log) + li * 16, PF(ssd_D) + li * 16,
                                             PF(ssd_nw) + (size_t)li * 1024, STL, DEC, AO); }
        GRID_BAR();
        { PH_PTRS(); int G_ = gridDim.x, bid_ = blockIdx.x; asm volatile("" : "+s"(G_), "+s"(bid_)); const int G = G_, bid = bid_;
          pg8::Gemm g{hi, WA, M, 4096, D, D}; pg8::EpiIn E{Y, 4160, RS, nullptr, -1, M, (LAS float*)(LL + pg8::STAGE_BYTES), NRM, 12, Y + 3072, nullptr, 4160};     pg8::StaticOrder S; S.init(M, 4096, G, bid); S.wv = wv0;
          pg8::gemm_phase<pg8::EpiIn, pg8::StaticOrder, true, true>(LL, g, S, E); }
        GRID_BAR();
        { PH_IDS(); PH_PTRS(); fa::fox_phase((char*)lds, tid, bid, G, Y, CS, NRM, AO, (unsigned*)(ws + WS_CTL) + CW_QCNT + 512 * li); }
        GRID_BAR();
        { PH_PTRS(); int G_ = gridDim.x, bid_ = blockIdx.x; asm volatile("" : "+s"(G_), "+s"(bid_)); const int G = G_, bid = bid_;
          pg8::Gemm g{AO, WB, M, D, 2048, 2048}; pg8::EpiOut E{hi, SS, M, hi, 1024}; pg8::StaticOrder S; S.init(M, D, G, bid); S.wv = wv0;
          pg8::gemm_phase<pg8::EpiOut, pg8::StaticOrder, true, true>(LL, g, S, E); }
        GRID_BAR();
        { PH_IDS(); PH_PTRS();
          ph_convert_w<0, true>(SCR, bid, G, tid, PF(odd_w_in) + (size_t)li * D * ODD_IN, D, ODD_IN, ODD_IN, PF(norm_w) + (size_t)(2 * li + 1) * D, WA);
          ph_convert_w<0, false>(SCR, bid, G, tid, PF(odd_w_out) + (size_t)li * 2048 * D, 2048, D, D, nullptr, WB); ph_rstd(gtid, gsz, SS, RS); }
        GRID_BAR();
        { PH_PTRS(); int G_ = gridDim.x, bid_ = blockIdx.x; asm volatile("" : "+s"(G_), "+s"(bid_)); const int G = G_, bid = bid_;
          pg8::Gemm g{hi, WA, M, ODD_IN, D, D}; pg8::EpiIn E{YO, NO1, RS, nullptr, -1, M, nullptr, nullptr, NO1 / 256, lo, (bf16*)(ws + WS_GB), 1024}; pg8::StaticOrder S; S.init(M, ODD_IN, G, bid); S.wv = wv0;
          pg8::gemm_phase<pg8::EpiIn, pg8::StaticOrder, true, true>(LL, g, S, E); }
        GRID_BAR();
        { PH_IDS(); PH_PTRS(); if (bid < 256) hg::hgrn_state128((char*)lds, tid, bid, YO, PF(lb_logits), li, SLOC, DSEG); }
        GRID_BAR();
        { PH_IDS(); PH_PTRS(); if (bid < 256) hg::hgrn_passB((char*)lds, tid, bid, YO, PF(lb_logits), li, PF(hgrn_nw) + (size_t)li * 128, SLOC, DSEG, lo, (const bf16*)(ws + WS_GB)); }
        GRID_BAR();
        { PH_PTRS(); int G_ = gridDim.x, bid_ = blockIdx.x; asm volatile("" : "+s"(G_), "+s"(bid_)); const int G = G_, bid = bid_;
          pg8::Gemm g{YO, WB, M, D, 2048, NO1}; pg8::EpiOut E{hi, SS, M, li == 1 ? HFB : hi, li == 1 ? NO1 : 1024}; pg8::StaticOrder S; S.init(M, D, G, bid); S.wv = wv0;
          pg8::gemm_phase<pg8::EpiOut, pg8::StaticOrder, true, true>(LL, g, S, E); }
        GRID_BAR();
    }
    { PH_IDS(); PH_PTRS(); ph_final(gw, ngw, lane, HFB, SS, PF(final_w), GP(float, P->out)); }
}
}

extern "C" void kernel_launch(void* const* d_in, const int* in_sizes, int n_in, void* d_out, int out_size, void* d_ws, size_t ws_size, hipStream_t stream) {
    using namespace hy;
    static int grid = 0;
    if (grid == 0) {
        int dev = 0, cus = 0;
        if (hipGetDevice(&dev) != hipSuccess || hipDeviceGetAttribute(&cus, hipDeviceAttributeMultiprocessorCount, dev) != hipSuccess || cus <= 0) cus = 256;
        (void)hipFuncSetAttribute((const void*)mega_fwd, hipFuncAttributeMaxDynamicSharedMemorySize, LDS_BYTES);
        (void)hipGetLastError();
        grid = cus;
    }
    (void)hipMemsetAsync((char*)d_ws + WS_CTL, 0, CTL_ZERO_BYTES, stream);
    Params p{};
    p.x = (const float*)d_in[0]; p.norm_w = (const float*)d_in[1]; p.final_w = (const float*)d_in[2]; p.even_w_in = (const float*)d_in[3]; p.even_w_out = (const float*)d_in[4];
    p.fox_f_bias = (const float*)d_in[5]; p.conv_w = (const float*)d_in[6]; p.conv_b = (const float*)d_in[7]; p.dt_bias = (const float*)d_in[8]; p.A_log = (const float*)d_in[9];
    p.ssd_D = (const float*)d_in[10]; p.ssd_nw = (const float*)d_in[11]; p.odd_w_in = (const float*)d_in[12]; p.odd_w_out = (const float*)d_in[13]; p.lb_logits = (const float*)d_in[14];
    p.hgrn_nw = (const float*)d_in[15]; p.out = (float*)d_out; p.ws = (unsigned char*)d_ws;
    hipLaunchKernelGGL(mega_fwd, dim3(grid), dim3(NT), LDS_BYTES, stream, p);
}
```

Before: 1.888 ms.

## Fold activations into GEMM epilogues and fuse weight conversion with neighboring phases

The input-projection GEMM epilogue now applies SiLU to the q/k columns and exp(-x) to the forget-gate columns, and the HGRN and SSD consumers drop their own exponentials and SiLU. The per-row rstd is computed by the last of four output-GEMM tiles per row block, using an atomic counter. This lets several grid barriers go away, and the weight conversions are folded into the GEMM, HGRN state and output-GEMM phases. Smaller changes lower QREG, unroll one loop by 2, and move an atomic increment ahead of a fence. These carry extra epilogue branching and memory-ordering risk from the relaxed atomics.

```diff
diff --git a/kernel.hip b/kernel.hip
--- a/kernel.hip
+++ b/kernel.hip
@@ -35,11 +35,14 @@
 typedef unsigned u32x2 __attribute__((ext_vector_type(2)));
 __device__ __forceinline__ float lane_xor_f(float v, int mask, int lane) { return __int_as_float(__builtin_amdgcn_ds_bpermute((lane ^ mask) << 2, __float_as_int(v))); }
 
+__device__ __forceinline__ float act_f(float x, bool ex) { const float t = __expf(-x); return ex ? t : x * __builtin_amdgcn_rcpf(1.0f + t); }
 __device__ __forceinline__ float silu_f(float x) { return x * __builtin_amdgcn_rcpf(1.0f + __expf(-x)); }
 struct EpiIn {
     static constexpr bool PERM = true, AFTER_DRAIN = false, RSL = true;
     bf16_t* O; int ldc; const float* RS; float* FDt; int fd_tile; int Mrows;
     PG8_LAS float* NP; float* NRM;
+    int ex_from, ex_to;
+    int qsil;
     int g_from; bf16_t* G0; bf16_t* G1; int ldg;
     __device__ __forceinline__ void operator()(const f32x4 (&acc)[2][2][4][2], const Unit& u, int wr, int wc, int fr, int fq, const PG8_LAS float* rsl) const {
         const int row0 = u.pm * BM + wr * 64 + fr;
@@ -74,6 +77,20 @@
             return;
         }
         const int col0 = u.pn * BM + wc * 32 + 8 * fq;
+        const bool isex = u.pn >= ex_from && u.pn < ex_to;
+        if (u.pn < qsil || isex) {
+#define EPI_ACT(x_) act_f((x_), isex)
+#pragma unroll
+            for (int ai = 0; ai < 2; ++ai)
+#pragma unroll
+                for (int m = 0; m < 4; ++m) { bf16_t* rowp = O + (size_t)(row0 + ai * HALF + m * 16) * ldc + col0; const float s = rs[ai][m];
+#pragma unroll
+                    for (int bj = 0; bj < 2; ++bj) { const f32x4 v0 = acc[ai][bj][m][0] * s, v1 = acc[ai][bj][m][1] * s;
+                        u32x4 w; w.x = cvt_pk_bf16(EPI_ACT(v0[0]), EPI_ACT(v0[1])); w.y = cvt_pk_bf16(EPI_ACT(v0[2]), EPI_ACT(v0[3])); w.z = cvt_pk_bf16(EPI_ACT(v1[0]), EPI_ACT(v1[1])); w.w = cvt_pk_bf16(EPI_ACT(v1[2]), EPI_ACT(v1[3]));
+                        *(u32x4*)(rowp + bj * HALF) = w; } }
+#undef EPI_ACT
+            return;
+        }
         const bool nrm = NRM != nullptr && u.pn < 8;
 #pragma unroll
         for (int ai = 0; ai < 2; ++ai)
@@ -147,7 +164,7 @@
                     ssq += ((h0 * h0 + h1 * h1) + (h2 * h2 + h3 * h3)) + ((h4 * h4 + h5 * h5) + (h6 * h6 + h7 * h7));
                     { u32x4 nh; nh.x = cvt_pk_bf16(h0, h1); nh.y = cvt_pk_bf16(h2, h3); nh.z = cvt_pk_bf16(h4, h5); nh.w = cvt_pk_bf16(h6, h7); *(u32x4*)(ho + (size_t)r * ho_pitch + col0 + bj * HALF) = nh; } }
                 ssq += lane_xor_f(ssq, 16, fq * 16 + fr); ssq += lane_xor_f(ssq, 32, fq * 16 + fr);
-                if (fq == 0) SS[(size_t)(u.pn * 4 + wc) * Mrows + r] = ssq; }
+                if (fq == 0) __hip_atomic_store(SS + (size_t)(u.pn * 4 + wc) * Mrows + r, ssq, __ATOMIC_RELAXED, __HIP_MEMORY_SCOPE_AGENT); }
     }
 };
 template <class Epi, class Sched, bool ALIGN_EPI = false, bool SP2 = false>
@@ -284,7 +301,7 @@
 constexpr int PQ = 4160, PO = 2048;
 constexpr int SHM_V = KVBLK * D * 2, SHM_K = KVBLK * D * 2;
 constexpr int LDS_WS = 2 * SHM_V + 2 * SHM_K, LDS_CS = LDS_WS + NW * 64 * 4, LDS_Q = LDS_CS + SEQ * 4, LDS_ITEM = LDS_Q + NW * (8 - 7) * 1024, LDS_BYTES = LDS_ITEM + 16 + 256;
-constexpr int QREG = 8;
+constexpr int QREG = 7;
 constexpr float SCALE = 0.08838834764831845f, THR = 8.f;
 #define KSWZ(row, colB) ((row) * 256 + ((colB) ^ (((row) & 7) << 4)))
 #define SBAR() __builtin_amdgcn_sched_barrier(0)
@@ -827,7 +844,7 @@
         f2 fj[16], kin[16];
         { f2 tot;
 #pragma unroll
-          for (int j = 0; j < 16; ++j) { const f2 e = ex2(bf2(fr[j]) * (-LOG2E)), sig = rcp2(1.0f + e);
+          for (int j = 0; j < 16; ++j) { const f2 e = bf2(fr[j]), sig = rcp2(1.0f + e);
               fj[j] = lbv + oml * sig; kin[j] = oml - oml * sig; tot = j == 0 ? fj[0] : tot * fj[j]; }
           *(f2*)(TOT + w * 128 + 2 * lane) = tot; }
         __syncthreads();
@@ -935,9 +952,9 @@
     float* TOT = (float*)(lds + O_TOT);
     f2 fj[8], kin[8], qs[8];
 #define HB_P2() do { f2 tot; \
-        _Pragma("unroll") for (int j = 0; j < 8; ++j) { const f2 e = ex2(bf2(fr[j]) * (-LOG2E)), sig = rcp2(1.0f + e); \
+        _Pragma("unroll") for (int j = 0; j < 8; ++j) { const f2 e = bf2(fr[j]), sig = rcp2(1.0f + e);   \
             fj[j] = lbv + oml * sig; kin[j] = oml - oml * sig; tot = j == 0 ? fj[0] : tot * fj[j]; \
-            const f2 qq = bf2(qraw[j]); qs[j] = qq * rcp2(1.0f + ex2(qq * (-LOG2E))); } \
+            qs[j] = bf2(qraw[j]); }   \
         *(f2*)(TOT + w * 128 + 2 * lane) = tot; } while (0)
 #define HB_PREP(ld_ch) do { \
         { const int s2 = tid >> 4, v0 = (tid & 15) * 8; \
@@ -1283,14 +1300,14 @@
             const bf16* ysl = (const bf16*)(lds + O_XT) + ((lo_ >> 3) * 64 + (lo_ & 7)) * LT;
             const int ysw = (lo_ >> 3) & 3;
             const bf16* zp = Y1 + (m0 + w) * PY1 + g * 512 + lo_ * 8; bf16* op = AO + (m0 + w) * PAO + 1024 + g * 512 + lo_ * 8;
-#pragma unroll 1
+#pragma unroll 2
             for (int i = 0; i < 8; ++i) { const int l = w + 8 * i; const u32x4 zv = z0; z0 = z1; z1 = z2;
                 if (i + 3 < 8) z2 = *(const u32x4*)(zp + (size_t)(8 * (i + 3)) * PY1);
                 const int lc = (l & ~15) | ((((l >> 2) & 3) ^ ysw) << 2) | (l & 3);
                 u32x4 yv; yv.x = (unsigned)ysl[lc] | ((unsigned)ysl[8 * LT + lc] << 16); yv.y = (unsigned)ysl[16 * LT + lc] | ((unsigned)ysl[24 * LT + lc] << 16);
                 yv.z = (unsigned)ysl[32 * LT + lc] | ((unsigned)ysl[40 * LT + lc] << 16); yv.w = (unsigned)ysl[48 * LT + lc] | ((unsigned)ysl[56 * LT + lc] << 16);
-                float v[8] = {bflo(yv.x) * silu(bflo(zv.x)), bfhi(yv.x) * silu(bfhi(zv.x)), bflo(yv.y) * silu(bflo(zv.y)), bfhi(yv.y) * silu(bfhi(zv.y)),
-                              bflo(yv.z) * silu(bflo(zv.z)), bfhi(yv.z) * silu(bfhi(zv.z)), bflo(yv.w) * silu(bflo(zv.w)), bfhi(yv.w) * silu(bfhi(zv.w))};
+                float v[8] = {bflo(yv.x) * bflo(zv.x), bfhi(yv.x) * bfhi(zv.x), bflo(yv.y) * bflo(zv.y), bfhi(yv.y) * bfhi(zv.y),
+                              bflo(yv.z) * bflo(zv.z), bfhi(yv.z) * bfhi(zv.z), bflo(yv.w) * bflo(zv.w), bfhi(yv.w) * bfhi(zv.w)};
                 float ss = 0.f;
 #pragma unroll
                 for (int j = 0; j < 8; ++j) ss += v[j] * v[j];
@@ -1388,8 +1405,8 @@
             const unsigned tg = og / nx;
             if (og + 1u == (tg + 1u) * nx) xb_add(&bar[XB_TOPGEN], 1u);
             else XB_SPIN(xb_ld(&bar[XB_TOPGEN]) == tg, bar);
+            xb_add(&bar[XB_XGEN(b.x)], 1u);
             __builtin_amdgcn_fence(__ATOMIC_ACQUIRE, "agent");
-            xb_add(&bar[XB_XGEN(b.x)], 1u);
             asm volatile("s_waitcnt vmcnt(0)" ::: "memory");
         } else {
             XB_SPIN(xb_ld(&bar[XB_XGEN(b.x)]) == gen, bar);
@@ -1413,6 +1430,7 @@
 constexpr size_t WS_STL = WS_Y + 88 * MiB, WS_DEC = WS_CS + 512 * 1024;
 constexpr size_t WS_SLOC = WS_WA, WS_GB = WS_YODD + 192 * MiB, WS_DSEG = WS_GB + 32 * MiB;
 constexpr int CW_QCNT = 8192;
+constexpr int CW_RSC = 10496;
 constexpr int CW_BAR = 4096;
 constexpr int RING_BYTES = 155648, MISC_OFF = RING_BYTES + 320, LDS_BYTES = 157696;
 constexpr int NT = 512, NWV = 8;
@@ -1490,6 +1508,24 @@
 #pragma unroll
         for (int p = 0; p < 16; ++p) s += SS[(size_t)p * M + m];
         RS[m] = rsqrtf(s * (1.0f / 1024.0f) + 1e-5f); }
+}
+__device__ __forceinline__ int op_tile_pm(int c) {
+    constexpr int nM = M / pg8::BM, nN = D / pg8::BM, nwg = nM * nN, q = nwg / pg8::NXCD, r = nwg % pg8::NXCD;
+    const int xcd = c % pg8::NXCD, off = c / pg8::NXCD; const int wgid = (xcd < r ? xcd * (q + 1) : r * (q + 1) + (xcd - r) * q) + off;
+    const int nig = pg8::WGM * nN, gid = wgid / nig, fm = gid * pg8::WGM, gsz = (nM - fm) < pg8::WGM ? (nM - fm) : pg8::WGM;
+    return fm + ((wgid % nig) % gsz);
+}
+__device__ __forceinline__ void ph_rstd_last(volatile LAS int* slot, unsigned* cnt, int pm, int tid, const float* SS, float* __restrict__ RS) {
+    asm volatile("s_waitcnt vmcnt(0)" ::: "memory");
+    __syncthreads();
+    if (tid == 0) slot[0] = (int)__hip_atomic_fetch_add(cnt + pm, 1u, __ATOMIC_RELAXED, __HIP_MEMORY_SCOPE_AGENT);
+    __syncthreads();
+    const int old = __builtin_amdgcn_readfirstlane(slot[0]);
+    if (old == 3 && tid < 256) { const size_t r = (size_t)pm * 256 + tid; float s = 0.f;
+#pragma unroll
+        for (int p = 0; p < 16; ++p) s += __hip_atomic_load(SS + (size_t)p * M + r, __ATOMIC_RELAXED, __HIP_MEMORY_SCOPE_AGENT);
+        RS[r] = rsqrtf(s * (1.0f / 1024.0f) + 1e-5f); }
+    __syncthreads();
 }
 __device__ __forceinline__ void ph_fox_cumsum(LAS float* red  , int bid, int tid, int lane, int wv, const float* __restrict__ FDt, const float* __restrict__ f_bias, float* __restrict__ CS) {
     if (bid >= 32) return;
@@ -1670,14 +1706,16 @@
       __syncthreads();
       ParamsK Pb = kargs(); (void)xcd_barrier_post((unsigned*)(GP(unsigned char, Pb->ws) + WS_CTL) + CW_BAR, (volatile LAS unsigned*)(LL + MISC_OFF) + 8); }
     for (int li = 0; li < 2; ++li) {
+        if (li == 0) {
+          { PH_IDS(); PH_PTRS();
+            ph_convert_w<1, true>(SCR, bid, G, tid, PF(even_w_in), D, EVEN_IN, NE, PF(norm_w), WA);
+            ph_prologue(gw, ngw, lane, PF(x), hi, RS); }
+          GRID_BAR(); }
+        { PH_PTRS(); int G_ = gridDim.x, bid_ = blockIdx.x; asm volatile("" : "+s"(G_), "+s"(bid_)); const int G = G_, bid = bid_;
+          pg8::Gemm g{hi, WA + (size_t)4096 * D, M, NE1, D, D}; pg8::EpiIn E{Y, NE1, RS, FDt, 10, M, nullptr, nullptr, 0, 0, 4, 1 << 30, nullptr, nullptr, 0};     pg8::StaticOrder S; S.init(M, NE1, G, bid); S.wv = wv0;
+          pg8::gemm_phase<pg8::EpiIn, pg8::StaticOrder, true, true>(LL, g, S, E); }
         { PH_IDS(); PH_PTRS();
-          ph_convert_w<1, true>(SCR, bid, G, tid, PF(even_w_in) + (size_t)li * D * EVEN_IN, D, EVEN_IN, NE, PF(norm_w) + (size_t)(2 * li) * D, WA);
-          ph_convert_w<0, false>(SCR, bid, G, tid, PF(even_w_out) + (size_t)li * 2048 * D, 2048, D, D, nullptr, WB);
-          if (li == 0) ph_prologue(gw, ngw, lane, PF(x), hi, RS); else ph_rstd(gtid, gsz, SS, RS); }
-        GRID_BAR();
-        { PH_PTRS(); int G_ = gridDim.x, bid_ = blockIdx.x; asm volatile("" : "+s"(G_), "+s"(bid_)); const int G = G_, bid = bid_;
-          pg8::Gemm g{hi, WA + (size_t)4096 * D, M, NE1, D, D}; pg8::EpiIn E{Y, NE1, RS, FDt, 10, M, nullptr, nullptr, 1 << 30, nullptr, nullptr, 0}; pg8::StaticOrder S; S.init(M, NE1, G, bid); S.wv = wv0;
-          pg8::gemm_phase<pg8::EpiIn, pg8::StaticOrder, true, true>(LL, g, S, E); }
+          if (bid >= 192 && bid < 256) { asm volatile("s_waitcnt vmcnt(0)" ::: "memory"); __syncthreads(); ph_convert_w<0, false>(SCR, bid - 192, 64, tid, PF(even_w_out) + (size_t)li * 2048 * D, 2048, D, D, nullptr, WB); } }
         GRID_BAR();
         { PH_IDS(); PH_PTRS();
           if (bid < 256) sd::ssd_unit<true>((char*)lds, tid, bid, Y, FDt, PF(conv_w) + (size_t)li * 4 * 1536, PF(conv_b) + (size_t)li * 1536, PF(dt_bias) + li * 16, PF(A_log) + li * 16, PF(ssd_D) + li * 16,
@@ -1691,7 +1729,7 @@
                                              PF(ssd_nw) + (size_t)li * 1024, STL, DEC, AO); }
         GRID_BAR();
         { PH_PTRS(); int G_ = gridDim.x, bid_ = blockIdx.x; asm volatile("" : "+s"(G_), "+s"(bid_)); const int G = G_, bid = bid_;
-          pg8::Gemm g{hi, WA, M, 4096, D, D}; pg8::EpiIn E{Y, 4160, RS, nullptr, -1, M, (LAS float*)(LL + pg8::STAGE_BYTES), NRM, 12, Y + 3072, nullptr, 4160};     pg8::StaticOrder S; S.init(M, 4096, G, bid); S.wv = wv0;
+          pg8::Gemm g{hi, WA, M, 4096, D, D}; pg8::EpiIn E{Y, 4160, RS, nullptr, -1, M, (LAS float*)(LL + pg8::STAGE_BYTES), NRM, 0, 0, 0, 12, Y + 3072, nullptr, 4160};     pg8::StaticOrder S; S.init(M, 4096, G, bid); S.wv = wv0;
           pg8::gemm_phase<pg8::EpiIn, pg8::StaticOrder, true, true>(LL, g, S, E); }
         GRID_BAR();
         { PH_IDS(); PH_PTRS(); fa::fox_phase((char*)lds, tid, bid, G, Y, CS, NRM, AO, (unsigned*)(ws + WS_CTL) + CW_QCNT + 512 * li); }
@@ -1699,22 +1737,27 @@
         { PH_PTRS(); int G_ = gridDim.x, bid_ = blockIdx.x; asm volatile("" : "+s"(G_), "+s"(bid_)); const int G = G_, bid = bid_;
           pg8::Gemm g{AO, WB, M, D, 2048, 2048}; pg8::EpiOut E{hi, SS, M, hi, 1024}; pg8::StaticOrder S; S.init(M, D, G, bid); S.wv = wv0;
           pg8::gemm_phase<pg8::EpiOut, pg8::StaticOrder, true, true>(LL, g, S, E); }
-        GRID_BAR();
         { PH_IDS(); PH_PTRS();
-          ph_convert_w<0, true>(SCR, bid, G, tid, PF(odd_w_in) + (size_t)li * D * ODD_IN, D, ODD_IN, ODD_IN, PF(norm_w) + (size_t)(2 * li + 1) * D, WA);
-          ph_convert_w<0, false>(SCR, bid, G, tid, PF(odd_w_out) + (size_t)li * 2048 * D, 2048, D, D, nullptr, WB); ph_rstd(gtid, gsz, SS, RS); }
+          if (bid < 256) { pg8::Unit u; u.pm = op_tile_pm(bid);
+            ph_rstd_last((volatile LAS int*)(LL + 65536), (unsigned*)(ws + WS_CTL) + CW_RSC + 128 * li, u.pm, tid, SS, RS); }
+          ph_convert_w<0, true>(SCR, bid, G, tid, PF(odd_w_in) + (size_t)li * D * ODD_IN, D, ODD_IN, ODD_IN, PF(norm_w) + (size_t)(2 * li + 1) * D, WA); }
         GRID_BAR();
         { PH_PTRS(); int G_ = gridDim.x, bid_ = blockIdx.x; asm volatile("" : "+s"(G_), "+s"(bid_)); const int G = G_, bid = bid_;
-          pg8::Gemm g{hi, WA, M, ODD_IN, D, D}; pg8::EpiIn E{YO, NO1, RS, nullptr, -1, M, nullptr, nullptr, NO1 / 256, lo, (bf16*)(ws + WS_GB), 1024}; pg8::StaticOrder S; S.init(M, ODD_IN, G, bid); S.wv = wv0;
+          pg8::Gemm g{hi, WA, M, ODD_IN, D, D}; pg8::EpiIn E{YO, NO1, RS, nullptr, -1, M, nullptr, nullptr, 8, 16, 8, NO1 / 256, lo, (bf16*)(ws + WS_GB), 1024}; pg8::StaticOrder S; S.init(M, ODD_IN, G, bid); S.wv = wv0;
           pg8::gemm_phase<pg8::EpiIn, pg8::StaticOrder, true, true>(LL, g, S, E); }
         GRID_BAR();
-        { PH_IDS(); PH_PTRS(); if (bid < 256) hg::hgrn_state128((char*)lds, tid, bid, YO, PF(lb_logits), li, SLOC, DSEG); }
+        { PH_IDS(); PH_PTRS(); if (bid < 256) hg::hgrn_state128((char*)lds, tid, bid, YO, PF(lb_logits), li, SLOC, DSEG);
+          if (bid < 256 && (bid & 3) == 3) ph_convert_w<0, false>(SCR, bid >> 2, 64, tid, PF(odd_w_out) + (size_t)li * 2048 * D, 2048, D, D, nullptr, WB); }
         GRID_BAR();
         { PH_IDS(); PH_PTRS(); if (bid < 256) hg::hgrn_passB((char*)lds, tid, bid, YO, PF(lb_logits), li, PF(hgrn_nw) + (size_t)li * 128, SLOC, DSEG, lo, (const bf16*)(ws + WS_GB)); }
         GRID_BAR();
         { PH_PTRS(); int G_ = gridDim.x, bid_ = blockIdx.x; asm volatile("" : "+s"(G_), "+s"(bid_)); const int G = G_, bid = bid_;
           pg8::Gemm g{YO, WB, M, D, 2048, NO1}; pg8::EpiOut E{hi, SS, M, li == 1 ? HFB : hi, li == 1 ? NO1 : 1024}; pg8::StaticOrder S; S.init(M, D, G, bid); S.wv = wv0;
           pg8::gemm_phase<pg8::EpiOut, pg8::StaticOrder, true, true>(LL, g, S, E); }
+        if (li == 0) { PH_IDS(); PH_PTRS();
+          if (bid < 256) { pg8::Unit u; u.pm = op_tile_pm(bid);
+            ph_rstd_last((volatile LAS int*)(LL + 65536), (unsigned*)(ws + WS_CTL) + CW_RSC + 64, u.pm, tid, SS, RS); }
+          ph_convert_w<1, true>(SCR, bid, G, tid, PF(even_w_in) + (size_t)D * EVEN_IN, D, EVEN_IN, NE, PF(norm_w) + (size_t)2 * D, WA); }
         GRID_BAR();
     }
     { PH_IDS(); PH_PTRS(); ph_final(gw, ngw, lane, HFB, SS, PF(final_w), GP(float, P->out)); }
```

After: 1.851 ms. About the same (-2.0%).
